# Kernel optimization log

Measured on AMD Instinct MI355X. Metric: run time of the kernel, lower is better.

The kernel has to match this reference:

```python
"""Two consecutive layers of a causal hybrid decoder trunk.

Per layer, with h = RMSNorm(x):
  z = h @ W_in   (one combined projection; columns partitioned among all mixers and the merge gates)
  A = RWKV-7 time mixing (8 heads x 64, generalised delta-rule matrix state, data-dependent decay)
  B = Griffin recurrent branch (width-4 causal depthwise conv -> RG-LRU) * gelu(gate branch)
  C = dilated sliding-window attention, head groups (window, dilation) = (128,1), (512,4), (2048,16),
      QK-norm + shared T5 relative-position bias, groups combined by softmax denominators
  x = x + W_out( sum_b sigmoid(z_gate_b) * P_b(y_b) )
  x = x + W_down( relu(W_up RMSNorm(x))^2 )

Inputs:  x (BATCH, SEQ, D_MODEL); rel_bias (N_BUCKETS, ATTN_HEADS) shared by all layers;
         all other weights stacked on a leading DEPTH axis.
Output:  (BATCH, SEQ, D_MODEL)
"""
import math
import jax
import jax.numpy as jnp
from jax import lax

D_MODEL = 1024
BATCH = 2
SEQ = 8192
DEPTH = 2

RWKV_HEADS = 8
RWKV_HEAD_DIM = 64
RWKV_WIDTH = RWKV_HEADS * RWKV_HEAD_DIM
DECAY_LORA = 64
AAA_LORA = 64
GATE_LORA = 160
RWKV_SIZES = (RWKV_WIDTH, RWKV_WIDTH, RWKV_WIDTH, DECAY_LORA, AAA_LORA, GATE_LORA)
RWKV_COLS = sum(RWKV_SIZES)
RWKV_GN_EPS = 64e-5
LRU_WIDTH = 512
LRU_BLOCKS = 8
LRU_BLOCK_DIM = LRU_WIDTH // LRU_BLOCKS
CONV_WIDTH = 4
LRU_C = 8.0
ATTN_HEAD_DIM = 64
DILATION_PAIRS = ((128, 1), (512, 4), (2048, 16))
N_GROUPS = len(DILATION_PAIRS)
HEADS_PER_GROUP = 4
ATTN_HEADS = N_GROUPS * HEADS_PER_GROUP
ATTN_WIDTH = ATTN_HEADS * ATTN_HEAD_DIM
ATTN_OUT_WIDTH = HEADS_PER_GROUP * ATTN_HEAD_DIM
BLK = 128
N_BUCKETS = 32
MAX_DISTANCE = 2048
NEG_INF = -1e30
N_BRANCHES = 3
D_FF = 4 * D_MODEL
RMS_EPS = 1e-6
IN_SIZES = (RWKV_COLS, LRU_WIDTH, LRU_WIDTH, ATTN_WIDTH, ATTN_WIDTH, ATTN_WIDTH, N_BRANCHES * D_MODEL)
D_IN = sum(IN_SIZES)


def split_cols(z, sizes):
    parts, off = [], 0
    for s in sizes:
        parts.append(z[..., off:off + s])
        off += s
    return parts


def rms_norm(x, g):
    xf = x.astype(jnp.float32)
    y = xf * lax.rsqrt(jnp.mean(xf * xf, axis=-1, keepdims=True) + RMS_EPS)
    return (y * g.astype(jnp.float32)).astype(x.dtype)


def token_shift(t):
    return jnp.pad(t, ((0, 0), (1, 0), (0, 0)))[:, :-1]


def rwkv7_scan(r, decay, k, v, a, b):
    bsz, _, nh, n = r.shape

    def step(state, inp):
        r_t, w_t, k_t, v_t, a_t, b_t = inp
        sa = jnp.einsum('bhij,bhj->bhi', state, a_t)
        state = (state * w_t[:, :, None, :] + sa[..., None] * b_t[:, :, None, :]
                 + v_t[..., None] * k_t[:, :, None, :])
        return state, jnp.einsum('bhij,bhj->bhi', state, r_t)

    seq_major = tuple(jnp.swapaxes(t, 0, 1) for t in (r, decay, k, v, a, b))
    _, y = lax.scan(step, jnp.zeros((bsz, nh, n, n), jnp.float32), seq_major)
    return jnp.swapaxes(y, 0, 1)


def rwkv7_mixer(feats, mu, w0, w_up, a0, a_up, g_up, k_k, k_a, r_k, ln_g, ln_b):
    f32 = jnp.float32
    f = feats.astype(f32)
    f = f + (token_shift(f) - f) * mu.astype(f32)
    r, k, v, xw, xa, xg = split_cols(f, RWKV_SIZES)
    bsz, seq, _ = r.shape
    w = -jax.nn.softplus(-(w0.astype(f32) + jnp.tanh(xw) @ w_up.astype(f32))) - 0.5
    decay = jnp.exp(-jnp.exp(w))
    a = jax.nn.sigmoid(a0.astype(f32) + xa @ a_up.astype(f32))
    g = jax.nn.sigmoid(xg) @ g_up.astype(f32)
    heads = lambda t: t.reshape(bsz, seq, RWKV_HEADS, RWKV_HEAD_DIM)
    kk = heads(k * k_k.astype(f32))
    kk = kk / jnp.maximum(jnp.sqrt(jnp.sum(kk * kk, axis=-1, keepdims=True)), 1e-12)
    k = k * (1.0 + (a - 1.0) * k_a.astype(f32))
    r_h, k_h, v_h, w_h, a_h = heads(r), heads(k), heads(v), heads(decay), heads(a)
    y = rwkv7_scan(r_h, w_h, k_h, v_h, -kk, kk * a_h)
    mean = jnp.mean(y, axis=-1, keepdims=True)
    var = jnp.mean(jnp.square(y - mean), axis=-1, keepdims=True)
    y = ((y - mean) * lax.rsqrt(var + RWKV_GN_EPS)).reshape(bsz, seq, RWKV_WIDTH)
    y = y * ln_g.astype(f32) + ln_b.astype(f32)
    bonus = jnp.sum(r_h * k_h * r_k.astype(f32), axis=-1, keepdims=True) * v_h
    return (y + bonus.reshape(bsz, seq, RWKV_WIDTH)) * g


def linear_scan(a, b):
    def combine(left, right):
        a_l, b_l = left
        a_r, b_r = right
        return a_l * a_r, a_r * b_l + b_r
    _, h = lax.associative_scan(combine, (a, b), axis=1)
    return h


def rglru_mixer(xb, yb, conv_w, conv_b, wa, ba, wx, bx, lam):
    f32 = jnp.float32
    xb = xb.astype(f32)
    bsz, seq, _ = xb.shape
    xc = lax.conv_general_dilated(xb, conv_w.astype(f32)[:, None, :], window_strides=(1,),
                                  padding=((CONV_WIDTH - 1, 0),),
                                  dimension_numbers=('NWC', 'WIO', 'NWC'),
                                  feature_group_count=LRU_WIDTH) + conv_b.astype(f32)
    xblk = xc.reshape(bsz, seq, LRU_BLOCKS, LRU_BLOCK_DIM)
    gate_a = jax.nn.sigmoid(jnp.einsum('bsni,nij->bsnj', xblk, wa.astype(f32)).reshape(bsz, seq, LRU_WIDTH) + ba.astype(f32))
    gate_x = jax.nn.sigmoid(jnp.einsum('bsni,nij->bsnj', xblk, wx.astype(f32)).reshape(bsz, seq, LRU_WIDTH) + bx.astype(f32))
    log_a = -LRU_C * gate_a * jax.nn.softplus(-lam.astype(f32))
    a = jnp.exp(log_a)
    mult = jnp.sqrt(jnp.maximum(-jnp.expm1(2.0 * log_a), 0.0))
    mult = jnp.where((jnp.arange(seq) == 0)[None, :, None], 1.0, mult)
    h = linear_scan(a, xc * gate_x * mult)
    return h * jax.nn.gelu(yb.astype(f32), approximate=True)


def t5_bucket(dist):
    max_exact = N_BUCKETS // 2
    d = jnp.maximum(dist, 0)
    large = max_exact + (jnp.log(jnp.maximum(d, 1).astype(jnp.float32) / max_exact)
                         / math.log(MAX_DISTANCE / max_exact) * (N_BUCKETS - max_exact)).astype(jnp.int32)
    large = jnp.minimum(large, N_BUCKETS - 1)
    return jnp.where(d < max_exact, d, large)


def dilated_group_attention(q, k, v, bias_table, window, dilation):
    bsz, seq, hg, dh = q.shape
    span = dilation * BLK
    s_pad = -(-seq // span) * span
    nb = s_pad // span

    def to_sub(t):
        t = jnp.pad(t, ((0, 0), (0, s_pad - seq), (0, 0), (0, 0)))
        return t.reshape(bsz, nb, BLK, dilation, hg, dh).transpose(0, 3, 1, 2, 4, 5)

    def with_prev(t):
        prev = jnp.pad(t, ((0, 0), (0, 0), (1, 0), (0, 0), (0, 0), (0, 0)))[:, :, :-1]
        return jnp.concatenate([prev, t], axis=3)

    qs = to_sub(q)
    kb, vb = with_prev(to_sub(k)), with_prev(to_sub(v))
    n_keys = window // dilation
    kj = jnp.arange(2 * BLK)[None, :]
    rel = (jnp.arange(BLK)[:, None] + BLK) - kj
    band = (rel >= 0) & (rel <= n_keys)
    valid = band[None] & ((jnp.arange(nb)[:, None, None] > 0) | (kj >= BLK)[None])
    bias = jnp.moveaxis(bias_table.astype(jnp.float32)[t5_bucket(rel * dilation)], -1, 0)
    logits = jnp.einsum('brnqhe,brnkhe->brnhqk', qs, kb) + bias
    logits = jnp.where(valid[None, None, :, None], logits, NEG_INF)
    m = jnp.max(logits, axis=-1, keepdims=True)
    p = jnp.exp(logits - m)
    l = jnp.sum(p, axis=-1)
    o = jnp.einsum('brnhqk,brnkhe->brnqhe', p, vb) / jnp.swapaxes(l, -1, -2)[..., None]
    lse = jnp.swapaxes(m[..., 0] + jnp.log(l), -1, -2)

    def from_sub(t):
        t = jnp.moveaxis(t, 1, 3)
        return t.reshape((bsz, s_pad) + t.shape[4:])[:, :seq]

    return from_sub(o), from_sub(lse)


def dilated_attention_mixer(zq, zk, zv, q_g, k_g, rel_bias):
    f32 = jnp.float32
    bsz, seq, _ = zq.shape
    shp = (bsz, seq, ATTN_HEADS, ATTN_HEAD_DIM)
    q = rms_norm(zq.astype(f32).reshape(shp), q_g) * (ATTN_HEAD_DIM ** -0.5)
    k = rms_norm(zk.astype(f32).reshape(shp), k_g)
    v = zv.astype(f32).reshape(shp)
    outs, lses = [], []
    for gi, (window, dil) in enumerate(DILATION_PAIRS):
        hs = slice(gi * HEADS_PER_GROUP, (gi + 1) * HEADS_PER_GROUP)
        o, lse = dilated_group_attention(q[:, :, hs], k[:, :, hs], v[:, :, hs], rel_bias[:, hs], window, dil)
        outs.append(o)
        lses.append(lse)
    wts = jax.nn.softmax(jnp.stack(lses, axis=0), axis=0)
    o = jnp.sum(jnp.stack(outs, axis=0) * wts[..., None], axis=0)
    return o.reshape(bsz, seq, ATTN_OUT_WIDTH)


def setup_inputs(seed: int = 0) -> dict:
    key = jax.random.key(seed)
    ks = jax.random.split(key, 32)
    L = DEPTH
    nrm = lambda kk, shape, s: jax.random.normal(kk, shape, jnp.float32) * s
    u = jax.random.uniform(ks[22], (L, LRU_WIDTH), jnp.float32, 0.9, 0.999)
    s = u ** (1.0 / LRU_C)
    return {
        'x': nrm(ks[0], (BATCH, SEQ, D_MODEL), 1.0),
        'rel_bias': nrm(ks[1], (N_BUCKETS, ATTN_HEADS), 0.5),
        'norm_mix_g': 1.0 + nrm(ks[2], (L, D_MODEL), 0.02),
        'w_in': nrm(ks[3], (L, D_MODEL, D_IN), D_MODEL ** -0.5),
        'rwkv_mu': jax.random.uniform(ks[4], (L, RWKV_COLS), jnp.float32),
        'rwkv_w0': jax.random.uniform(ks[5], (L, RWKV_WIDTH), jnp.float32, -6.0, -1.0),
        'rwkv_w_up': nrm(ks[6], (L, DECAY_LORA, RWKV_WIDTH), 0.1 * DECAY_LORA ** -0.5),
        'rwkv_a0': nrm(ks[7], (L, RWKV_WIDTH), 0.1),
        'rwkv_a_up': nrm(ks[8], (L, AAA_LORA, RWKV_WIDTH), AAA_LORA ** -0.5),
        'rwkv_g_up': nrm(ks[9], (L, GATE_LORA, RWKV_WIDTH), GATE_LORA ** -0.5),
        'rwkv_k_k': 0.85 + nrm(ks[10], (L, RWKV_WIDTH), 0.02),
        'rwkv_k_a': 1.0 + nrm(ks[11], (L, RWKV_WIDTH), 0.02),
        'rwkv_r_k': nrm(ks[12], (L, RWKV_HEADS, RWKV_HEAD_DIM), 0.1),
        'rwkv_ln_g': 1.0 + nrm(ks[13], (L, RWKV_WIDTH), 0.02),
        'rwkv_ln_b': nrm(ks[14], (L, RWKV_WIDTH), 0.02),
        'proj_a': nrm(ks[15], (L, RWKV_WIDTH, D_MODEL), RWKV_WIDTH ** -0.5),
        'conv_w': nrm(ks[16], (L, CONV_WIDTH, LRU_WIDTH), CONV_WIDTH ** -0.5),
        'conv_b': nrm(ks[17], (L, LRU_WIDTH), 0.02),
        'lru_wa': nrm(ks[18], (L, LRU_BLOCKS, LRU_BLOCK_DIM, LRU_BLOCK_DIM), LRU_BLOCK_DIM ** -0.5),
        'lru_ba': nrm(ks[19], (L, LRU_WIDTH), 0.02),
        'lru_wx': nrm(ks[20], (L, LRU_BLOCKS, LRU_BLOCK_DIM, LRU_BLOCK_DIM), LRU_BLOCK_DIM ** -0.5),
        'lru_bx': nrm(ks[21], (L, LRU_WIDTH), 0.02),
        'lru_lambda': jnp.log(s) - jnp.log1p(-s),
        'proj_b': nrm(ks[23], (L, LRU_WIDTH, D_MODEL), LRU_WIDTH ** -0.5),
        'q_norm_g': 1.0 + nrm(ks[24], (L, ATTN_HEAD_DIM), 0.02),
        'k_norm_g': 1.0 + nrm(ks[25], (L, ATTN_HEAD_DIM), 0.02),
        'proj_c': nrm(ks[26], (L, ATTN_OUT_WIDTH, D_MODEL), ATTN_OUT_WIDTH ** -0.5),
        'w_out': nrm(ks[27], (L, D_MODEL, D_MODEL), D_MODEL ** -0.5),
        'norm_mlp_g': 1.0 + nrm(ks[28], (L, D_MODEL), 0.02),
        'mlp_up': nrm(ks[29], (L, D_MODEL, D_FF), D_MODEL ** -0.5),
        'mlp_down': nrm(ks[30], (L, D_FF, D_MODEL), D_FF ** -0.5),
    }


def reference(x, rel_bias, norm_mix_g, w_in, rwkv_mu, rwkv_w0, rwkv_w_up, rwkv_a0, rwkv_a_up,
              rwkv_g_up, rwkv_k_k, rwkv_k_a, rwkv_r_k, rwkv_ln_g, rwkv_ln_b, proj_a, conv_w, conv_b,
              lru_wa, lru_ba, lru_wx, lru_bx, lru_lambda, proj_b, q_norm_g, k_norm_g, proj_c, w_out,
              norm_mlp_g, mlp_up, mlp_down):
    dt = x.dtype
    bsz, seq, _ = x.shape
    for l in range(DEPTH):
        h = rms_norm(x, norm_mix_g[l])
        z_a, z_bx, z_by, z_q, z_k, z_v, z_g = split_cols(h @ w_in[l], IN_SIZES)
        y_a = rwkv7_mixer(z_a, rwkv_mu[l], rwkv_w0[l], rwkv_w_up[l], rwkv_a0[l], rwkv_a_up[l],
                          rwkv_g_up[l], rwkv_k_k[l], rwkv_k_a[l], rwkv_r_k[l], rwkv_ln_g[l],
                          rwkv_ln_b[l]).astype(dt) @ proj_a[l]
        y_b = rglru_mixer(z_bx, z_by, conv_w[l], conv_b[l], lru_wa[l], lru_ba[l], lru_wx[l],
                          lru_bx[l], lru_lambda[l]).astype(dt) @ proj_b[l]
        y_c = dilated_attention_mixer(z_q, z_k, z_v, q_norm_g[l], k_norm_g[l],
                                      rel_bias).astype(dt) @ proj_c[l]
        gates = jax.nn.sigmoid(z_g.reshape(bsz, seq, N_BRANCHES, D_MODEL))
        merged = gates[:, :, 0] * y_a + gates[:, :, 1] * y_b + gates[:, :, 2] * y_c
        x = x + merged @ w_out[l]
        u = rms_norm(x, norm_mlp_g[l]) @ mlp_up[l]
        x = x + jnp.square(jax.nn.relu(u)) @ mlp_down[l]
    return x
```

## Files before the change

### kernel.hip

```cpp
#include <hip/hip_runtime.h>
#include <cstdio>
#include <cstdint>

#ifndef USE_MFMA
#define USE_MFMA 0x372
#endif
#define MF(k) ((USE_MFMA >> (k)) & 1)
#ifndef FAST_RWKV
#define FAST_RWKV 1
#endif
#ifndef FAST_ATTN
#define FAST_ATTN 1
#endif
#ifndef FAST_LRU
#define FAST_LRU 1
#endif
#ifndef RK_REP
#define RK_REP 0
#endif
#ifndef RK2_REP
#define RK2_REP 0
#endif
#ifndef REP_RWKV
#define REP_RWKV 1
#endif
#ifndef REP_LRUA
#define REP_LRUA 1
#endif
#ifndef REP_ATTN
#define REP_ATTN 1
#endif
#ifndef REP_BAR
#define REP_BAR 1
#endif
#ifndef REP_PH
#define REP_PH -1
#endif
#ifndef REP_MIX
#define REP_MIX 1
#endif
#ifndef REP_RMS
#define REP_RMS 1
#endif
#ifndef MK_ONE_LAUNCH
#define MK_ONE_LAUNCH 1
#endif

constexpr int BATCH = 2, SEQ = 8192, D = 1024, M = BATCH * SEQ, DEPTH = 2;
constexpr int DIN = 8224, FF = 4096;
constexpr int NMIX = 5152;
constexpr int NGATE = 3072;
constexpr float RMS_EPS = 1e-6f, GN_EPS = 64e-5f;
constexpr int NWAVES = 8, NTHR = 512;

constexpr size_t MiB = 1u << 20;
constexpr size_t WS_CTL = 0, CTL_ZERO_BYTES = 64 * 1024;
constexpr size_t WS_SS = 256 * 1024;
constexpr size_t WS_XB = 1 * MiB;
constexpr size_t WS_Z = 33 * MiB;
constexpr size_t Z_R = WS_Z + 0 * MiB, Z_K = WS_Z + 16 * MiB, Z_V = WS_Z + 32 * MiB, Z_L = WS_Z + 48 * MiB  , Z_BX = WS_Z + 57 * MiB;
constexpr size_t A_K = WS_Z + 73 * MiB, A_V = WS_Z + 97 * MiB, Z_BY = WS_Z + 121 * MiB, A_Q = WS_Z + 137 * MiB;
constexpr size_t WS_GATES = WS_Z;
constexpr size_t WS_MERGED = WS_Z;
constexpr size_t WS_GSCR = WS_Z + 32 * MiB;
constexpr size_t WS_H2 = WS_Z;
constexpr size_t WS_HID = WS_Z + 32 * MiB;
constexpr size_t WS_OA = 194 * MiB;
constexpr size_t WS_OC = 210 * MiB;
constexpr size_t WS_WMIX = 218 * MiB;
constexpr size_t WS_WTAIL = WS_WMIX + 5120 * 2048;
constexpr size_t WS_WG = WS_WMIX + 5376 * 2048;
constexpr size_t WS_PA = WS_WG + 6 * MiB, WS_PB = WS_PA + 1 * MiB, WS_PC = WS_PB + 1 * MiB, WS_WOUT = WS_PC + MiB / 2;
constexpr size_t WS_WUP = WS_OA, WS_WDOWN = WS_OA + 8 * MiB;
constexpr size_t WS_LSE = 239 * MiB;
constexpr size_t WS_RKPQ = 240 * MiB;
constexpr size_t WS_LRUAGG = 248 * MiB;
constexpr size_t WS_ZT = 249 * MiB;
constexpr size_t WS_END = 256 * MiB;
static_assert(WS_PB == WS_PA + MiB && WS_PC == WS_PB + MiB && WS_OA == 194 * MiB && Z_BY == 154 * MiB && WS_OC == 210 * MiB, "merge phase operand arithmetic");
static_assert(WS_WOUT + 2 * MiB <= WS_LSE && WS_WDOWN + 8 * MiB <= WS_OC, "ws map (weights)");
static_assert(WS_HID + (size_t)M * FF * 2 <= WS_OA && A_Q + (size_t)M * 768 * 2 <= WS_OA && WS_GATES + (size_t)M * NGATE * 2 <= Z_BY, "ws map");

#define GAS __attribute__((address_space(1)))
#define LAS __attribute__((address_space(3)))
typedef unsigned short bf16;
typedef GAS unsigned gu32;
#define RLX_AGENT __ATOMIC_RELAXED, __HIP_MEMORY_SCOPE_AGENT
__device__ __forceinline__ unsigned f2bf(float f) { unsigned u = __builtin_bit_cast(unsigned, f); return (u + 0x7fffu + ((u >> 16) & 1u)) >> 16; }
__device__ __forceinline__ float bf2f(unsigned h) { return __builtin_bit_cast(float, h << 16); }
__device__ __forceinline__ float shfl_xor_l(float v, int o, int lane) { return __builtin_bit_cast(float, __builtin_amdgcn_ds_bpermute((lane ^ o) << 2, __builtin_bit_cast(int, v))); }
__device__ __forceinline__ float wave_sum(float v, int lane) {
#pragma unroll
    for (int o = 1; o < 64; o <<= 1) v += shfl_xor_l(v, o, lane);
    return v;
}
template <class T> __device__ __forceinline__ T* launder(T* p) { GAS T* g = (GAS T*)p; asm volatile("" : "+s"(g)); return (T*)g; }
__device__ __forceinline__ float sigmoidf_(float x) { return 1.f / (1.f + __expf(-x)); }
__device__ __forceinline__ float softplusf_(float x) { return x > 20.f ? x : log1pf(expf(x)); }

#define XB_TMO      128
#define XB_XCNT(j)  (256  + 64 * (j))
#define XB_XSUB(j)  (1280 + 64 * (j))
#define XB_XGEN(j)  (2304 + 64 * (j))
#define XB_TOP      3328
#define XB_TOPGEN   3392
#define XCD_BAR_WORDS 3456
#define XB_SPIN_CAP (1u << 22)
constexpr int CW_BAR = 4096;
__device__ __forceinline__ unsigned xb_ld(unsigned* p)              { return __hip_atomic_load(p, __ATOMIC_RELAXED, __HIP_MEMORY_SCOPE_AGENT); }
__device__ __forceinline__ unsigned xb_add(unsigned* p, unsigned v) { return __hip_atomic_fetch_add(p, v, __ATOMIC_RELAXED, __HIP_MEMORY_SCOPE_AGENT); }
__device__ __forceinline__ unsigned xb_xcc_id() { return (unsigned)__builtin_amdgcn_s_getreg((3 << 11) | 20) & 0xFu; }
#define XB_SPIN(cond, bar) do { unsigned _sp = 0; while (cond) { \
    if ((++_sp & 255u) == 0u) { if (xb_ld(&(bar)[XB_TMO])) break; if (_sp > XB_SPIN_CAP) { atomicAdd(&(bar)[XB_TMO], 1u); break; } } } } while (0)
struct XcdBarrier { unsigned* bar; unsigned x; volatile LAS unsigned* st; };
__device__ __forceinline__ XcdBarrier xcd_barrier_post(unsigned* bar, volatile LAS unsigned* st) {
    XcdBarrier b; b.bar = bar; b.x = xb_xcc_id(); b.st = st;
    if (threadIdx.x == 0) (void)xb_add(&bar[XB_XCNT(b.x)], 1u);
    return b;
}
__device__ __forceinline__ void xcd_barrier_complete(unsigned* bar, unsigned x, unsigned& nloc, unsigned& nx) {
    const unsigned G = gridDim.x * gridDim.y * gridDim.z;
    unsigned sum, cnt, mine, sp = 0u;
    for (;;) {
        sum = 0u; cnt = 0u; mine = 0u;
#pragma unroll
        for (unsigned j = 0; j < 16; ++j) { const unsigned c = xb_ld(&bar[XB_XCNT(j)]); sum += c; cnt += (c > 0u) ? 1u : 0u; mine = (j == x) ? c : mine; }
        if (sum == G) break;
        __builtin_amdgcn_s_sleep(1);
        if ((++sp & 255u) == 0u) { if (xb_ld(&bar[XB_TMO])) break; if (sp > XB_SPIN_CAP) { atomicAdd(&bar[XB_TMO], 1u); break; } }
    }
    nloc = mine > 0u ? mine : 1u; nx = cnt > 0u ? cnt : 1u;
}
__device__ __forceinline__ void xcd_barrier(const XcdBarrier& b) {
    asm volatile("s_waitcnt vmcnt(0)" ::: "memory");
    __syncthreads();
    if (threadIdx.x == 0) {
        unsigned* bar = b.bar;
        __builtin_amdgcn_s_waitcnt(0);
        unsigned nloc = b.st[0], nx = b.st[1];
        if (nloc == 0u) { xcd_barrier_complete(bar, b.x, nloc, nx); b.st[0] = nloc; b.st[1] = nx; }
        const unsigned old = xb_add(&bar[XB_XSUB(b.x)], 1u);
        const unsigned gen = old / nloc;
        if (old + 1u == (gen + 1u) * nloc) {
            __builtin_amdgcn_fence(__ATOMIC_RELEASE, "agent");
            asm volatile("s_waitcnt vmcnt(0)" ::: "memory");
            const unsigned og = xb_add(&bar[XB_TOP], 1u);
            const unsigned tg = og / nx;
            if (og + 1u == (tg + 1u) * nx) xb_add(&bar[XB_TOPGEN], 1u);
            else XB_SPIN(xb_ld(&bar[XB_TOPGEN]) == tg, bar);
            __builtin_amdgcn_fence(__ATOMIC_ACQUIRE, "agent");
            xb_add(&bar[XB_XGEN(b.x)], 1u);
            asm volatile("s_waitcnt vmcnt(0)" ::: "memory");
        } else {
            XB_SPIN(xb_ld(&bar[XB_XGEN(b.x)]) == gen, bar);
            __builtin_amdgcn_fence(__ATOMIC_ACQUIRE, "agent");
            asm volatile("s_waitcnt vmcnt(0)" ::: "memory");
        }
    }
    __syncthreads();
}

namespace pg8 {
#define PG8_LAS __attribute__((address_space(3)))
typedef unsigned short bf16_t;
typedef short bf16x8 __attribute__((ext_vector_type(8)));
typedef float f32x4 __attribute__((ext_vector_type(4)));
typedef unsigned u32x4 __attribute__((ext_vector_type(4)));
constexpr int BM = 256, BK = 64, HALF = 128, HTB = HALF * BK * 2  , STAGE_BYTES = 8 * HTB, NXCD = 8, WGM = 8;

__host__ __device__ __forceinline__ int lds_byte(int r, int c) { const int st = (r >> 4) * 2 + (c >> 5), rr = r & 15, cc = c & 31, ob = rr * 64 + cc * 2; return st * 1024 + (ob ^ (((ob >> 9) & 1) << 5)); }
__host__ __device__ __forceinline__ void stage_rc(int b, int& R, int& C) { const int st = b / 1024, sb = b % 1024, swz = sb ^ (((sb >> 9) & 1) << 5); R = (st >> 1) * 16 + swz / 64; C = (st & 1) * 32 + (swz % 64) / 2; }
__host__ __device__ __forceinline__ int perm32(int rho) { const int n = rho >> 4, i = rho & 15; return 8 * (i >> 2) + 4 * n + (i & 3); }

struct Unit { int pm, pn, par; };
struct Gemm { const bf16_t* A; const bf16_t* Bt; int M, N, K; };

struct StaticOrder {
    int nM, nN, nwg, G, c;
    __host__ __device__ __forceinline__ void init(int M, int N, int G_, int c_) { nM = M / BM; nN = N / BM; nwg = nM * nN; G = G_; c = c_; }
    __host__ __device__ __forceinline__ bool next(int i, Unit& u) const {
        const long L = (long)i * G + c; if (L >= nwg) return false;
        int wgid = (int)L; { const int q = nwg / NXCD, r = nwg % NXCD, xcd = wgid % NXCD, off = wgid / NXCD; wgid = (xcd < r ? xcd * (q + 1) : r * (q + 1) + (xcd - r) * q) + off; }
        const int nig = WGM * nN, gid = wgid / nig, fm = gid * WGM, gsz = (nM - fm) < WGM ? (nM - fm) : WGM;
        u.pm = fm + ((wgid % nig) % gsz); u.pn = (wgid % nig) / gsz; u.par = i & 1; return true;
    }
    __device__ __forceinline__ void a_ready(const Unit&) const {}
    __device__ __forceinline__ void done(const Unit&) const {}
};
struct RstdOrder : StaticOrder {
    const float* ss; PG8_LAS float* tab; int tid;
    __device__ __forceinline__ void a_ready(const Unit& u) const { if (tid < 256) tab[u.par * 256 + tid] = __builtin_amdgcn_rsqf(ss[u.pm * BM + tid] * (1.f / 1024.f) + 1e-6f); }
};

typedef float f32x2_c __attribute__((ext_vector_type(2))); typedef __bf16 bf16x2_c __attribute__((ext_vector_type(2)));
__device__ __forceinline__ unsigned cvt_pk_bf16(float lo, float hi) { f32x2_c v = {lo, hi}; bf16x2_c b = __builtin_convertvector(v, bf16x2_c); return __builtin_bit_cast(unsigned, b); }

typedef _Float16 f16x2_c __attribute__((ext_vector_type(2))); typedef _Float16 f16x8 __attribute__((ext_vector_type(8)));
__device__ __forceinline__ unsigned cvt_pk_f16(float lo, float hi) { f32x2_c v = {lo, hi}; f16x2_c h = __builtin_convertvector(v, f16x2_c); return __builtin_bit_cast(unsigned, h); }
__device__ __forceinline__ float hfl(unsigned u) { return (float)__builtin_bit_cast(f16x2_c, u)[0]; }
__device__ __forceinline__ float hfh(unsigned u) { return (float)__builtin_bit_cast(f16x2_c, u)[1]; }
__device__ __forceinline__ u32x4 pack8h(const f32x4& v0, const f32x4& v1) { u32x4 w; w.x = cvt_pk_f16(v0[0], v0[1]); w.y = cvt_pk_f16(v0[2], v0[3]); w.z = cvt_pk_f16(v1[0], v1[1]); w.w = cvt_pk_f16(v1[2], v1[3]); return w; }
__device__ __forceinline__ f32x4 mfma16(bool f16, bf16x8 a, bf16x8 b, f32x4 c) {
    return f16 ? __builtin_amdgcn_mfma_f32_16x16x32_f16(__builtin_bit_cast(f16x8, a), __builtin_bit_cast(f16x8, b), c, 0, 0, 0) : __builtin_amdgcn_mfma_f32_16x16x32_bf16(a, b, c, 0, 0, 0); }
__device__ __forceinline__ u32x4 pack8(const f32x4& v0, const f32x4& v1) { u32x4 w; w.x = cvt_pk_bf16(v0[0], v0[1]); w.y = cvt_pk_bf16(v0[2], v0[3]); w.z = cvt_pk_bf16(v1[0], v1[1]); w.w = cvt_pk_bf16(v1[2], v1[3]); return w; }
__device__ __forceinline__ float bfl(unsigned u) { return __builtin_bit_cast(float, u << 16); }
__device__ __forceinline__ float bfh(unsigned u) { return __builtin_bit_cast(float, u & 0xffff0000u); }
__device__ __forceinline__ void st16_wt(void* base, unsigned byte_off, u32x4 v) {
    const __amdgpu_buffer_rsrc_t rsrc = __builtin_amdgcn_make_buffer_rsrc(base, (short)0, 0x7fffffff, 0x00020000);
    __builtin_amdgcn_raw_buffer_store_b128(v, rsrc, (int)byte_off, 0, 16);
}
__device__ __forceinline__ float fsig(float x) { return __builtin_amdgcn_rcpf(1.f + __builtin_amdgcn_exp2f(-1.4426950408889634f * x)); }
__device__ __forceinline__ float row_rstd(const float* ss, int row) { return __builtin_amdgcn_rsqf(ss[row] * (1.f / 1024.f) + RMS_EPS); }
struct EpiMixMF {
    static constexpr bool PERM = true, AFTER_DRAIN = false;
    unsigned char* ws; const PG8_LAS float* rt;
    __device__ __forceinline__ void operator()(const f32x4 (&acc)[2][2][4][2], const Unit& u, int wr, int wc, int fr, int fq) const {
        const int pn = u.pn; size_t boff; int ld, colt, lim;
        if (pn < 2)       { boff = Z_R;  ld = 512; colt = pn * 256;        lim = 512; }
        else if (pn < 4)  { boff = Z_K;  ld = 512; colt = (pn - 2) * 256;  lim = 512; }
        else if (pn < 6)  { boff = Z_V;  ld = 512; colt = (pn - 4) * 256;  lim = 512; }
        else if (pn < 7)  { boff = Z_L;  ld = 288; colt = 0;               lim = 256; }
        else if (pn < 9)  { boff = Z_BX; ld = 512; colt = (pn - 7) * 256;  lim = 512; }
        else if (pn < 11) { boff = Z_BY; ld = 512; colt = (pn - 9) * 256;  lim = 512; }
        else if (pn < 14) { boff = A_Q;  ld = 768; colt = (pn - 11) * 256; lim = 768; }
        else if (pn < 17) { boff = A_K;  ld = 768; colt = (pn - 14) * 256; lim = 768; }
        else              { boff = A_V;  ld = 768; colt = (pn - 17) * 256; lim = 768; }
        bf16_t* base = (bf16_t*)(ws + boff);
        const int row0 = u.pm * BM + wr * 64 + fr, col0 = colt + wc * 32 + 8 * fq;
#pragma unroll
        for (int ai = 0; ai < 2; ++ai)
#pragma unroll
            for (int m = 0; m < 4; ++m) { const unsigned roff = (unsigned)(((row0 + ai * HALF + m * 16) * ld + col0) * 2); const float rs = rt[u.par * 256 + wr * 64 + fr + ai * HALF + m * 16];
#pragma unroll
                for (int bj = 0; bj < 2; ++bj) if (col0 + bj * HALF < lim) st16_wt(base, roff + bj * HALF * 2, pack8(acc[ai][bj][m][0] * rs, acc[ai][bj][m][1] * rs)); }
    }
};
template <int ACT  > struct EpiActMF {
    static constexpr bool PERM = true, AFTER_DRAIN = false;
    bf16_t* O; int ldc; const PG8_LAS float* rt;
    __device__ __forceinline__ void operator()(const f32x4 (&acc)[2][2][4][2], const Unit& u, int wr, int wc, int fr, int fq) const {
        const int row0 = u.pm * BM + wr * 64 + fr, col0 = u.pn * BM + wc * 32 + 8 * fq;
#pragma unroll
        for (int ai = 0; ai < 2; ++ai)
#pragma unroll
            for (int m = 0; m < 4; ++m) { bf16_t* rowp = O + (size_t)(row0 + ai * HALF + m * 16) * ldc + col0; const float rs = rt[u.par * 256 + wr * 64 + fr + ai * HALF + m * 16] * (ACT == 1 ? -1.4426950408889634f : 1.f);
#pragma unroll
                for (int bj = 0; bj < 2; ++bj) { f32x4 v0 = acc[ai][bj][m][0] * rs, v1 = acc[ai][bj][m][1] * rs;
#pragma unroll
                    for (int e = 0; e < 4; ++e) {
                        if (ACT == 1) { v0[e] = __builtin_amdgcn_rcpf(1.f + __builtin_amdgcn_exp2f(v0[e])); v1[e] = __builtin_amdgcn_rcpf(1.f + __builtin_amdgcn_exp2f(v1[e])); }
                        if (ACT == 2) { const float a = fmaxf(v0[e], 0.f), b = fmaxf(v1[e], 0.f); v0[e] = a * a; v1[e] = b * b; } }
                    if (ACT == 2) st16_wt(O, (unsigned)(((size_t)(row0 + ai * HALF + m * 16) * ldc + col0 + bj * HALF) * 2), pack8(v0, v1)); else *(u32x4*)(rowp + bj * HALF) = pack8(v0, v1); } }
    }
};
template <int BR> struct EpiMergeMF {
    static constexpr bool PERM = true, AFTER_DRAIN = false;
    const bf16_t* gates; bf16_t* O; int gld, goff;
    __device__ __forceinline__ void operator()(const f32x4 (&acc)[2][2][4][2], const Unit& u, int wr, int wc, int fr, int fq) const {
        const int row0 = u.pm * BM + wr * 64 + fr, col0 = u.pn * BM + wc * 32 + 8 * fq;
#pragma unroll
        for (int ai = 0; ai < 2; ++ai) {
            u32x4 gv[4][2], pv[4][2];
#pragma unroll
            for (int m = 0; m < 4; ++m)
#pragma unroll
                for (int bj = 0; bj < 2; ++bj) { const size_t r = (size_t)(row0 + ai * HALF + m * 16);
                    gv[m][bj] = *(const u32x4*)(gates + r * gld + goff + col0 + bj * HALF);
                    if (BR > 0) pv[m][bj] = *(const u32x4*)(O + r * 1024 + col0 + bj * HALF); }
#pragma unroll
            for (int m = 0; m < 4; ++m)
#pragma unroll
                for (int bj = 0; bj < 2; ++bj) { const size_t r = (size_t)(row0 + ai * HALF + m * 16); const u32x4 g = gv[m][bj];
                    f32x4 v0 = acc[ai][bj][m][0], v1 = acc[ai][bj][m][1];
                    v0[0] *= bfl(g.x); v0[1] *= bfh(g.x); v0[2] *= bfl(g.y); v0[3] *= bfh(g.y); v1[0] *= bfl(g.z); v1[1] *= bfh(g.z); v1[2] *= bfl(g.w); v1[3] *= bfh(g.w);
                    if (BR > 0) { const u32x4 p = pv[m][bj];
                        v0[0] += bfl(p.x); v0[1] += bfh(p.x); v0[2] += bfl(p.y); v0[3] += bfh(p.y); v1[0] += bfl(p.z); v1[1] += bfh(p.z); v1[2] += bfl(p.w); v1[3] += bfh(p.w); }
                    *(u32x4*)(O + r * 1024 + col0 + bj * HALF) = pack8(v0, v1); }
            asm volatile("" ::: "memory");
        }
    }
};
struct EpiResMF {
    static constexpr bool PERM = false, AFTER_DRAIN = false;
    const float* base; float* out; bf16_t* xb; float* ss; bool dry = false;
    __device__ __forceinline__ void operator()(const f32x4 (&acc)[2][2][4][2], const Unit& u, int wr, int wc, int fr, int fq) const {
        if (dry && acc[0][0][0][0][0] != 1.2345e30f) return;
        typedef unsigned u32x2e __attribute__((ext_vector_type(2)));
        const int row0 = u.pm * BM + wr * 64 + fr, col0 = u.pn * BM + wc * 32 + 4 * fq, lane = fq * 16 + fr;
#pragma unroll
        for (int ai = 0; ai < 2; ++ai)
#pragma unroll
            for (int m = 0; m < 4; ++m) { const int row = row0 + ai * HALF + m * 16; const size_t off = (size_t)row * 1024 + col0; float s = 0.f;
#pragma unroll
                for (int bj = 0; bj < 2; ++bj)
#pragma unroll
                    for (int n = 0; n < 2; ++n) { const f32x4 b = *(const f32x4*)(base + off + bj * HALF + n * 16); const f32x4 v = b + acc[ai][bj][m][n]; *(f32x4*)(out + off + bj * HALF + n * 16) = v;
                        if (xb) { *(u32x2e*)(xb + off + bj * HALF + n * 16) = (u32x2e){cvt_pk_bf16(v[0], v[1]), cvt_pk_bf16(v[2], v[3])}; s += (v[0] * v[0] + v[1] * v[1]) + (v[2] * v[2] + v[3] * v[3]); } }
                if (ss) { s += __builtin_bit_cast(float, __builtin_amdgcn_ds_bpermute((lane ^ 16) << 2, __builtin_bit_cast(int, s))); s += __builtin_bit_cast(float, __builtin_amdgcn_ds_bpermute((lane ^ 32) << 2, __builtin_bit_cast(int, s)));
                    if (fq == 0) atomicAdd(ss + row, s); }
                if (m & 1) asm volatile("" ::: "memory"); }
    }
};

struct EpiResH {
    static constexpr bool PERM = true, AFTER_DRAIN = false;
    const float* basef; const bf16_t* xbr; bf16_t* xbw; float* outf; float* ss; bool dry = false;
    __device__ __forceinline__ void operator()(const f32x4 (&acc)[2][2][4][2], const Unit& u, int wr, int wc, int fr, int fq) const {
        if (dry && acc[0][0][0][0][0] != 1.2345e30f) return;
        const int row0 = u.pm * BM + wr * 64 + fr, col0 = u.pn * BM + wc * 32 + 8 * fq, lane = fq * 16 + fr;
#pragma unroll
        for (int ai = 0; ai < 2; ++ai)
#pragma unroll
            for (int mp = 0; mp < 2; ++mp) {
                f32x4 b0[2][2], b1[2][2];
#pragma unroll
                for (int mm = 0; mm < 2; ++mm)
#pragma unroll
                    for (int bj = 0; bj < 2; ++bj) { const size_t off = (size_t)(row0 + ai * HALF + (2 * mp + mm) * 16) * 1024 + col0 + bj * HALF;
                        if (basef) { b0[mm][bj] = *(const f32x4*)(basef + off); b1[mm][bj] = *(const f32x4*)(basef + off + 4); }
                        else { const u32x4 p = *(const u32x4*)(xbr + off); b0[mm][bj] = (f32x4){hfl(p.x), hfh(p.x), hfl(p.y), hfh(p.y)}; b1[mm][bj] = (f32x4){hfl(p.z), hfh(p.z), hfl(p.w), hfh(p.w)}; } }
#pragma unroll
                for (int mm = 0; mm < 2; ++mm) { const int m = 2 * mp + mm, row = row0 + ai * HALF + m * 16; float s = 0.f;
#pragma unroll
                    for (int bj = 0; bj < 2; ++bj) { const size_t off = (size_t)row * 1024 + col0 + bj * HALF;
                        const f32x4 v0 = b0[mm][bj] + acc[ai][bj][m][0], v1 = b1[mm][bj] + acc[ai][bj][m][1];
                        if (outf) { *(f32x4*)(outf + off) = v0; *(f32x4*)(outf + off + 4) = v1; }
                        if (xbw) { *(u32x4*)(xbw + off) = pack8h(v0, v1); s += ((v0[0] * v0[0] + v0[1] * v0[1]) + (v0[2] * v0[2] + v0[3] * v0[3])) + ((v1[0] * v1[0] + v1[1] * v1[1]) + (v1[2] * v1[2] + v1[3] * v1[3])); } }
                    if (ss) { s += __builtin_bit_cast(float, __builtin_amdgcn_ds_bpermute((lane ^ 16) << 2, __builtin_bit_cast(int, s))); s += __builtin_bit_cast(float, __builtin_amdgcn_ds_bpermute((lane ^ 32) << 2, __builtin_bit_cast(int, s)));
                        if (fq == 0) atomicAdd(ss + row, s); } }
                asm volatile("" ::: "memory"); }
    }
};

template <class Epi, class Sched, bool ALIGN_EPI = false, bool SP2 = false, bool F16 = false>
__device__ __forceinline__ void gemm_phase(PG8_LAS unsigned char* lds, const Gemm g, const Sched& S, const Epi& E, const int tid) {
    const int wid = __builtin_amdgcn_readfirstlane(tid >> 6), lane = tid & 63, wr = wid >> 2, wc = wid & 3, fr = lane & 15, fq = lane >> 4;
    const int K = g.K, nt = K / BK;
    unsigned voffA[2], voffB[2];
#pragma unroll
    for (int i = 0; i < 2; ++i) { int R, C; stage_rc(tid * 16 + i * 8192, R, C); const int Rb = Epi::PERM ? ((R & ~31) + perm32(R & 31)) : R;
        voffA[i] = (unsigned)(R * K + C) * 2u; voffB[i] = (unsigned)(Rb * K + C) * 2u; }
    const size_t kstep = (size_t)(BK * 2);
    const size_t hstep = (size_t)HALF * K * 2;
    const size_t tstep = 2 * hstep;
    const unsigned ldsw = (unsigned)wid * 1024u;
    const int aoff = lds_byte(wr * 64 + fr, fq * 8), boff = lds_byte(wc * 32 + fr, fq * 8);
#define PG8_SA(b, h) (((b) * 2 + (h)) * HTB)
#define PG8_SB(b, h) ((4 + (b) * 2 + (h)) * HTB)
#define PG8_STAGE(bufoff, gbase, voff) do { _Pragma("unroll") for (int _i = 0; _i < 2; ++_i) \
        __builtin_amdgcn_global_load_lds((const unsigned*)((const char*)(gbase) + (voff)[_i]), (PG8_LAS unsigned*)(lds + (bufoff) + ldsw + _i * 8192), 16, 0, 0); } while (0)
#define PG8_LDA(dst, b, h) do { _Pragma("unroll") for (int m = 0; m < 4; ++m) _Pragma("unroll") for (int k = 0; k < 2; ++k) dst[m][k] = *(const PG8_LAS bf16x8*)(lds + PG8_SA(b, h) + aoff + m * 2048 + k * 1024); } while (0)
#define PG8_LDB(dst, b, h) do { _Pragma("unroll") for (int n = 0; n < 2; ++n) _Pragma("unroll") for (int k = 0; k < 2; ++k) dst[n][k] = *(const PG8_LAS bf16x8*)(lds + PG8_SB(b, h) + boff + n * 2048 + k * 1024); } while (0)
#define PG8_MMA(ai, bj, At, Bt) do { __builtin_amdgcn_s_setprio(1); _Pragma("unroll") for (int m = 0; m < 4; ++m) _Pragma("unroll") for (int n = 0; n < 2; ++n) _Pragma("unroll") for (int k = 0; k < 2; ++k) \
        acc[ai][bj][m][n] = mfma16(F16, Bt[n][k], At[m][k], acc[ai][bj][m][n]); __builtin_amdgcn_s_setprio(0); } while (0)
#define PG8_WAIT_V(n) asm volatile("s_waitcnt vmcnt(" #n ")" ::: "memory")
#define PG8_WAIT_L(n) asm volatile("s_waitcnt lgkmcnt(" #n ")" ::: "memory")
#define PG8_BAR __builtin_amdgcn_s_barrier()
#define PG8_SCHED __builtin_amdgcn_sched_barrier(0)
    Unit cur, nxt; int ui = 0;
    if (!S.next(0, cur)) return;
    f32x4 acc[2][2][4][2];
#pragma unroll
    for (int a = 0; a < 2; ++a)
#pragma unroll
        for (int b = 0; b < 2; ++b)
#pragma unroll
            for (int m = 0; m < 4; ++m)
#pragma unroll
                for (int n = 0; n < 2; ++n) acc[a][b][m][n] = (f32x4){0.f, 0.f, 0.f, 0.f};
    bf16x8 At[4][2], B0[2][2], B1[2][2];
    const char* cA = (const char*)g.A + (size_t)cur.pm * tstep; const char* cB = (const char*)g.Bt + (size_t)cur.pn * tstep;
    S.a_ready(cur);
    if constexpr (SP2) {
        PG8_STAGE(PG8_SB(0, 0), cB, voffB); PG8_STAGE(PG8_SB(0, 1), cB + hstep, voffB); PG8_STAGE(PG8_SA(0, 0), cA, voffA); PG8_STAGE(PG8_SA(0, 1), cA + hstep, voffA);
        if (wr == 1) PG8_BAR;
        PG8_WAIT_V(2); PG8_BAR;
        PG8_STAGE(PG8_SB(1, 0), cB + kstep, voffB); PG8_STAGE(PG8_SA(1, 0), cA + kstep, voffA); PG8_STAGE(PG8_SB(1, 1), cB + hstep + kstep, voffB);
        PG8_WAIT_V(6); PG8_BAR;
    } else {
        PG8_STAGE(PG8_SB(0, 0), cB, voffB); PG8_STAGE(PG8_SA(0, 0), cA, voffA); PG8_STAGE(PG8_SB(0, 1), cB + hstep, voffB); PG8_STAGE(PG8_SA(0, 1), cA + hstep, voffA);
        if (wr == 1) PG8_BAR;
        PG8_WAIT_V(4); PG8_BAR;
        PG8_STAGE(PG8_SB(1, 0), cB + kstep, voffB); PG8_STAGE(PG8_SA(1, 0), cA + kstep, voffA); PG8_STAGE(PG8_SB(1, 1), cB + hstep + kstep, voffB);
        PG8_WAIT_V(6); PG8_BAR;
    }
    for (;;) {
        const bool has_next = S.next(ui + 1, nxt);
        const char* nA = has_next ? (const char*)g.A + (size_t)nxt.pm * tstep : cA; const char* nB = has_next ? (const char*)g.Bt + (size_t)nxt.pn * tstep : cB;
#pragma unroll 1
        for (int t = 0; t < nt; t += 2) {
            const bool last = (t == nt - 2);
            const char* a1 = cA + (size_t)(t + 1) * kstep;
            const char* a2 = last ? nA : cA + (size_t)(t + 2) * kstep; const char* b2 = last ? nB : cB + (size_t)(t + 2) * kstep;
            const char* a3 = a2 + kstep; const char* b3 = b2 + kstep;
            if (last && has_next) S.a_ready(nxt);
            if constexpr (SP2) {
            PG8_LDB(B0, 0, 0); PG8_LDB(B1, 0, 1); PG8_SCHED; PG8_LDA(At, 0, 0); PG8_STAGE(PG8_SA(1, 1), a1 + hstep, voffA);
            PG8_WAIT_V(8); PG8_WAIT_L(0); PG8_BAR; PG8_MMA(0, 0, At, B0); PG8_MMA(0, 1, At, B1); PG8_BAR; PG8_SCHED;
            PG8_LDA(At, 0, 1); PG8_STAGE(PG8_SB(0, 0), b2, voffB); PG8_STAGE(PG8_SB(0, 1), b2 + hstep, voffB); PG8_STAGE(PG8_SA(0, 0), a2, voffA);
            PG8_WAIT_V(8); PG8_WAIT_L(0); PG8_BAR; PG8_MMA(1, 0, At, B0); PG8_MMA(1, 1, At, B1); PG8_BAR; PG8_SCHED;
            PG8_LDB(B0, 1, 0); PG8_LDB(B1, 1, 1); PG8_SCHED; PG8_LDA(At, 1, 0); PG8_STAGE(PG8_SA(0, 1), a2 + hstep, voffA);
            PG8_WAIT_V(8); PG8_WAIT_L(0); PG8_BAR; PG8_MMA(0, 0, At, B0); PG8_MMA(0, 1, At, B1); PG8_BAR; PG8_SCHED;
            PG8_LDA(At, 1, 1); PG8_STAGE(PG8_SB(1, 0), b3, voffB); PG8_STAGE(PG8_SB(1, 1), b3 + hstep, voffB); PG8_STAGE(PG8_SA(1, 0), a3, voffA);
            PG8_WAIT_V(8); PG8_WAIT_L(0); PG8_BAR; PG8_MMA(1, 0, At, B0); PG8_MMA(1, 1, At, B1); PG8_BAR; PG8_SCHED;
            } else {
            PG8_LDB(B0, 0, 0); PG8_SCHED; PG8_LDA(At, 0, 0); PG8_STAGE(PG8_SA(1, 1), a1 + hstep, voffA);
            PG8_WAIT_L(8); PG8_BAR; PG8_WAIT_L(0); PG8_MMA(0, 0, At, B0); PG8_BAR; PG8_SCHED;
            PG8_LDB(B1, 0, 1); PG8_STAGE(PG8_SB(0, 0), b2, voffB);
            PG8_BAR; PG8_WAIT_L(0); PG8_MMA(0, 1, At, B1); PG8_BAR;
            PG8_LDA(At, 0, 1); PG8_STAGE(PG8_SA(0, 0), a2, voffA);
            PG8_BAR; PG8_WAIT_L(0); PG8_MMA(1, 0, At, B0); PG8_BAR; PG8_SCHED;
            PG8_STAGE(PG8_SB(0, 1), b2 + hstep, voffB);
            PG8_WAIT_V(6); PG8_BAR; PG8_MMA(1, 1, At, B1); PG8_BAR;
// ... 97 lines not shown
            PG8_LDB(B0, 0, 0); PG8_LDB(B1, 0, 1); PG8_SCHED; PG8_LDA(At, 0, 0); PG8_STAGEX(PG8_SA(1, 1), a1 + ch, RA, cK); \
            PG8_WAIT_V(8); PG8_WAIT_L(0); PG8_BAR; PG8_MMA(0, 0, At, B0); PG8_MMA(0, 1, At, B1); PG8_BAR; PG8_SCHED; \
            PG8_LDA(At, 0, 1); PG8_STAGEX(PG8_SB(0, 0), b2, RB, xK); PG8_STAGEX(PG8_SB(0, 1), b2 + xh, RB, xK); PG8_STAGEX(PG8_SA(0, 0), a2, RA, xK); \
            PG8_WAIT_V(8); PG8_WAIT_L(0); PG8_BAR; PG8_MMA(1, 0, At, B0); PG8_MMA(1, 1, At, B1); PG8_BAR; PG8_SCHED; \
            PG8_LDB(B0, 1, 0); PG8_LDB(B1, 1, 1); PG8_SCHED; PG8_LDA(At, 1, 0); PG8_STAGEX(PG8_SA(0, 1), a2 + xh, RA, xK); \
            PG8_WAIT_V(8); PG8_WAIT_L(0); PG8_BAR; PG8_MMA(0, 0, At, B0); PG8_MMA(0, 1, At, B1); PG8_BAR; PG8_SCHED; \
            PG8_LDA(At, 1, 1); PG8_STAGEX(PG8_SB(1, 0), b3, RB, xK); PG8_STAGEX(PG8_SB(1, 1), b3 + xh, RB, xK); PG8_STAGEX(PG8_SA(1, 0), a3, RA, xK); \
            PG8_WAIT_V(8); PG8_WAIT_L(0); PG8_BAR; PG8_MMA(1, 0, At, B0); PG8_MMA(1, 1, At, B1); PG8_BAR; PG8_SCHED; \
        } \
        if (wr == 0) PG8_BAR; \
        { int fr_e = fr, fq_e = fq; asm volatile("" : "+v"(fr_e), "+v"(fq_e)); Dp.epi(acc, ui, pm, pn, wr, wc, fr_e, fq_e); } \
        if (!has_next) break; \
_Pragma("unroll") \
        for (int a = 0; a < 2; ++a) \
_Pragma("unroll") \
            for (int b = 0; b < 2; ++b) \
_Pragma("unroll") \
                for (int m = 0; m < 4; ++m) \
_Pragma("unroll") \
                    for (int n = 0; n < 2; ++n) acc[a][b][m][n] = (f32x4){0.f, 0.f, 0.f, 0.f}; \
        cK = nK; ch = nh; cA = nA; cB = nB; ++ui; \
        if (wr == 1) PG8_BAR; \
    }
    for (;;) {
        PG8_SEQ_STEP(true)
        PG8_SEQ_STEP(false)
    }
#undef PG8_SEQ_STEP
    PG8_WAIT_V(0);
    PG8_BAR;
#undef PG8_SA
#undef PG8_SB
#undef PG8_STAGEX
#undef PG8_LDA
#undef PG8_LDB
#undef PG8_MMA
#undef PG8_WAIT_V
#undef PG8_WAIT_L
#undef PG8_BAR
#undef PG8_SCHED
}
struct MergeDisp {
    const char *xb, *wg, *wsb, *pa; bf16_t* gscr; bf16_t* merged; const float* ss; PG8_LAS float* tab; int tid;
    __device__ __forceinline__ XOp op(int k) const {
        XOp o; const int br = k >> 1; const bool gate = (k & 1) == 0;
        const char* ab = wsb + (size_t)(194 - 88 * br + 48 * br * br) * 1048576;
        o.A = gate ? xb : ab;
        o.B = gate ? wg + (size_t)br * (1024 * 1024 * 2) : pa + (size_t)br * (1024 * 512 * 2);
        o.K = gate ? 1024 : (br == 2 ? 256 : 512);
        return o; }
    __device__ __forceinline__ bool f16(int k) const { return (k & 1) == 0; }
    __device__ __forceinline__ void a_ready(int k, int pm) const { if ((k & 1) == 0 && tid < 256) tab[((k >> 1) & 1) * 256 + tid] = __builtin_amdgcn_rsqf(ss[pm * BM + tid] * (1.f / 1024.f) + 1e-6f); }
    __device__ __forceinline__ void epi(const f32x4 (&acc)[2][2][4][2], int k, int pm, int pn, int wr, int wc, int fr, int fq) const {
        Unit u; u.pm = pm; u.pn = pn; u.par = (k >> 1) & 1;
        if ((k & 1) == 0) { EpiActMF<1> E{gscr, 1024, tab}; E(acc, u, wr, wc, fr, fq); }
        else if (k == 1) { EpiMergeMF<0> E{gscr, merged, 1024, 0}; E(acc, u, wr, wc, fr, fq); }
        else if (k == 3) { EpiMergeMF<1> E{gscr, merged, 1024, 0}; E(acc, u, wr, wc, fr, fq); }
        else { EpiMergeMF<2> E{gscr, merged, 1024, 0}; E(acc, u, wr, wc, fr, fq); }
    }
};
}

struct Args { const float* in[31]; float* out; unsigned char* ws; int ph_lo, ph_hi; };
enum { I_X = 0, I_RELB, I_NG1, I_WIN, I_MU, I_W0, I_WUP, I_A0, I_AUP, I_GUP, I_KK, I_KA, I_RK, I_LNG, I_LNB, I_PA, I_CW, I_CB, I_LWA, I_LBA, I_LWX, I_LBX, I_LAM, I_PB,
       I_QG, I_KG, I_PC, I_WOUT, I_NG2, I_UP, I_DOWN };

struct Frame {
    LAS unsigned char* lds;
    int tid, lane, wave, vcu, G, bid;
};

__device__ __forceinline__ Frame phase_frame(const Frame& F0) {
    Frame F = F0; asm volatile("" : "+s"(F.vcu), "+s"(F.wave), "+s"(F.G), "+s"(F.bid));
    int ln; asm volatile("v_mbcnt_lo_u32_b32 %0, -1, 0\n\tv_mbcnt_hi_u32_b32 %0, -1, %0" : "=v"(ln));
    F.lane = ln; F.tid = F.wave * 64 + ln; return F;
}

typedef unsigned v4u __attribute__((ext_vector_type(4)));
__device__ __forceinline__ unsigned pk2(float lo, float hi) { return f2bf(lo) | (f2bf(hi) << 16); }
#define LDS_WAIT() asm volatile("s_waitcnt lgkmcnt(0)" ::: "memory")
template <bool SCALE = false, bool F16 = false>
__device__ __forceinline__ void transpose_item(const float* W, int ldw, int K, int nblk, bf16* WT, LAS float* scr, int item, int lane, const float* gk = nullptr) {
    const int kb = item / nblk, nb = item % nblk, k0 = 64 * kb, n0 = 32 * nb;
#pragma unroll 8
    for (int i = 0; i < 32; ++i) { const int kk = 2 * i + (lane >> 5); float w = W[(size_t)(k0 + kk) * ldw + n0 + (lane & 31)]; if (SCALE) w *= gk[k0 + kk]; scr[kk * 33 + (lane & 31)] = w; }
    LDS_WAIT(); asm volatile("" ::: "memory");
    const int c = lane & 7;
#pragma unroll
    for (int j = 0; j < 4; ++j) { const int n = (lane >> 3) + 8 * j; const LAS float* s = scr + (8 * c) * 33 + n;
        v4u o; if (F16) { o.x = pg8::cvt_pk_f16(s[0 * 33], s[1 * 33]); o.y = pg8::cvt_pk_f16(s[2 * 33], s[3 * 33]); o.z = pg8::cvt_pk_f16(s[4 * 33], s[5 * 33]); o.w = pg8::cvt_pk_f16(s[6 * 33], s[7 * 33]); }
        else { o.x = pk2(s[0 * 33], s[1 * 33]); o.y = pk2(s[2 * 33], s[3 * 33]); o.z = pk2(s[4 * 33], s[5 * 33]); o.w = pk2(s[6 * 33], s[7 * 33]); }
        *(v4u*)(WT + (size_t)(n0 + n) * K + k0 + 8 * c) = o; }
    LDS_WAIT(); asm volatile("" ::: "memory");
}
__device__ __forceinline__ void convert_wb1(Frame& F, const Args& args, int l, unsigned char* ws) {
    LAS float* scr = (LAS float*)(F.lds + F.wave * 16384);
    const int gw = F.vcu * NWAVES + F.wave, NGW = F.G * NWAVES;
    const float* w_in = args.in[I_WIN] + (size_t)l * D * DIN; const float* g1 = args.in[I_NG1] + l * D;
    constexpr int J0 = 16 * 56, J1 = 16 * 104, J2 = 16 * 96, J3 = 8 * 32, J4 = 8 * 32, J5 = 4 * 32, J6 = 16 * 32, JZ = 16;
    constexpr int NIT = J0 + J1 + J2 + J3 + J4 + J5 + J6 + JZ;
    for (int it = gw; it < NIT; it += NGW) {
        int r = it;
        if (r < J0) { transpose_item<true, true>(w_in, DIN, D, 56, (bf16*)(ws + WS_WMIX), scr, r, F.lane, g1); continue; } r -= J0;
        if (r < J1) { transpose_item<true, true>(w_in + 1824, DIN, D, 104, (bf16*)(ws + WS_WMIX) + (size_t)1792 * D, scr, r, F.lane, g1); continue; } r -= J1;
        if (r < J2) { transpose_item<true, true>(w_in + NMIX, DIN, D, 96, (bf16*)(ws + WS_WG), scr, r, F.lane, g1); continue; } r -= J2;
        if (r < J3) { transpose_item(args.in[I_PA] + (size_t)l * 512 * D, D, 512, 32, (bf16*)(ws + WS_PA), scr, r, F.lane); continue; } r -= J3;
        if (r < J4) { transpose_item(args.in[I_PB] + (size_t)l * 512 * D, D, 512, 32, (bf16*)(ws + WS_PB), scr, r, F.lane); continue; } r -= J4;
        if (r < J5) { transpose_item(args.in[I_PC] + (size_t)l * 256 * D, D, 256, 32, (bf16*)(ws + WS_PC), scr, r, F.lane); continue; } r -= J5;
        if (r < J6) { transpose_item(args.in[I_WOUT] + (size_t)l * D * D, D, D, 32, (bf16*)(ws + WS_WOUT), scr, r, F.lane); continue; } r -= J6;
        transpose_item<true, true>(w_in + 1792, DIN, D, 1, (bf16*)(ws + WS_WTAIL), scr, r, F.lane, g1);
    }
}
__device__ __forceinline__ void convert_wb2(Frame& F, const Args& args, int l, unsigned char* ws) {
    LAS float* scr = (LAS float*)(F.lds + F.wave * 16384);
    const int gw = F.vcu * NWAVES + F.wave, NGW = F.G * NWAVES;
    constexpr int J0 = 16 * 128, J1 = 64 * 32;
    for (int it = gw; it < J0 + J1; it += NGW) {
        if (it < J0) transpose_item<true, true>(args.in[I_UP] + (size_t)l * D * FF, FF, D, 128, (bf16*)(ws + WS_WUP), scr, it, F.lane, args.in[I_NG2] + l * D);
        else transpose_item(args.in[I_DOWN] + (size_t)l * FF * D, D, FF, 32, (bf16*)(ws + WS_WDOWN), scr, it - J0, F.lane);
    }
}

__device__ __forceinline__ void phase_rms(Frame& F, const float* x, const float* g, bf16* out) {
    const int gw = F.vcu * NWAVES + F.wave, NGW = F.G * NWAVES;
    typedef float f32x4 __attribute__((ext_vector_type(4)));
    for (int m = gw; m < M; m += NGW) {
        const f32x4* xr = (const f32x4*)(x + (size_t)m * D) + F.lane;
        f32x4 v[4]; float s = 0.f;
#pragma unroll
        for (int j = 0; j < 4; ++j) { v[j] = xr[64 * j]; s += (v[j].x * v[j].x + v[j].y * v[j].y) + (v[j].z * v[j].z + v[j].w * v[j].w); }
        const float rstd = 1.f / sqrtf(wave_sum(s, F.lane) * (1.f / D) + RMS_EPS);
        unsigned long long* o8 = (unsigned long long*)(out + (size_t)m * D) + F.lane;
#pragma unroll
        for (int j = 0; j < 4; ++j) {
            const f32x4 gg = *((const f32x4*)g + F.lane + 64 * j);
            const unsigned lo = f2bf(v[j].x * rstd * gg.x) | (f2bf(v[j].y * rstd * gg.y) << 16), hi = f2bf(v[j].z * rstd * gg.z) | (f2bf(v[j].w * rstd * gg.w) << 16);
            o8[64 * j] = (unsigned long long)lo | ((unsigned long long)hi << 32);
        }
    }
}

__device__ __forceinline__ void phase_x2bf(Frame& F, const float* x, bf16* out, float* ss) {
    const int gw = F.vcu * NWAVES + F.wave, NGW = F.G * NWAVES;
    typedef float f32x4 __attribute__((ext_vector_type(4)));
    for (int m = 2 * gw; m < M; m += 2 * NGW) {
        f32x4 v[2][4]; float s[2] = {0.f, 0.f};
#pragma unroll
        for (int rr = 0; rr < 2; ++rr) { const f32x4* xr = (const f32x4*)(x + (size_t)(m + rr) * D) + F.lane;
#pragma unroll
            for (int j = 0; j < 4; ++j) v[rr][j] = xr[64 * j]; }
#pragma unroll
        for (int rr = 0; rr < 2; ++rr) {
#pragma unroll
            for (int j = 0; j < 4; ++j) s[rr] += (v[rr][j].x * v[rr][j].x + v[rr][j].y * v[rr][j].y) + (v[rr][j].z * v[rr][j].z + v[rr][j].w * v[rr][j].w);
            s[rr] = wave_sum(s[rr], F.lane);
            if (F.lane == 0) ss[m + rr] = s[rr];
            unsigned long long* o8 = (unsigned long long*)(out + (size_t)(m + rr) * D) + F.lane;
#pragma unroll
            for (int j = 0; j < 4; ++j) { const unsigned lo = pg8::cvt_pk_f16(v[rr][j].x, v[rr][j].y), hi = pg8::cvt_pk_f16(v[rr][j].z, v[rr][j].w); o8[64 * j] = (unsigned long long)lo | ((unsigned long long)hi << 32); }
        }
    }
}
__device__ __forceinline__ void gemm_tile_acc(int tid, LAS float* lds, const bf16* A, int lda, const float* W, int ldw, int N, int K, int tm, int tn, float (&acc)[8][4]) {
    const int tx = tid & 31, ty = tid >> 5;
    LAS float* As = lds; LAS float* Bs = lds + 16 * 132;
    const int arow = tid >> 2, akq = (tid & 3) * 4, bk = tid >> 5, bn = (tid & 31) * 4;
    for (int k0 = 0; k0 < K; k0 += 16) {
        const unsigned long long av = *(const unsigned long long*)(A + (size_t)(tm * 128 + arow) * lda + k0 + akq);
#pragma unroll
        for (int e = 0; e < 4; ++e) As[(akq + e) * 132 + arow] = bf2f((unsigned)(av >> (16 * e)) & 0xffffu);
        const int n0 = tn * 128 + bn;
        const float* wp = W + (size_t)(k0 + bk) * ldw + n0;
#pragma unroll
        for (int e = 0; e < 4; ++e) Bs[bk * 132 + bn + e] = (n0 + e < N) ? wp[e] : 0.f;
// ... 185 lines not shown
typedef unsigned u32x4 __attribute__((ext_vector_type(4)));
typedef unsigned u32x2 __attribute__((ext_vector_type(2)));
constexpr int T = 32, SEGLEN = 512, NSEG = SEQ / SEGLEN, TS = 36;
constexpr int O_WUPT = 0, O_AUPT = O_WUPT + 9216, O_GUPT = O_AUPT + 9216, O_VEC = O_GUPT + 21504;
constexpr int O_XR = O_VEC + 3712, O_XK = O_XR + 8192, O_XV = O_XK + 8192, O_LIN = O_XV + 8192;
constexpr int O_TXW = O_LIN, O_XA = O_LIN + 4608, O_SG = O_LIN + 9216;
constexpr int O_AT = O_LIN, O_RT = O_LIN + 4608, O_BT = O_LIN + 9216, O_KT = O_LIN + 13824;
constexpr int O_DEC = O_LIN + 19968, O_AA = O_DEC + 8192, O_GG = O_AA + 8192, O_SC = O_GG + 8192;
constexpr int O_BTT = O_SC + 256, O_KTT = O_BTT + 4608, O_VT = O_KTT + 4608, O_WL = O_VT + 4608;
constexpr int O_NM = O_WL + 512, O_AAK = O_NM + 2048, O_ARB = O_AAK + 2048, O_ARK = O_ARB + 1024, O_AH = O_ARK + 1024, O_AKH = O_AH + 4608, O_ATF = O_AKH + 1024, O_YB = O_ATF + 8192, O_END = O_YB + 8192;
static_assert(O_END <= 163840 - 512, "rwkv LDS map");
constexpr int V_W0 = 0, V_A0 = 64, V_KK = 128, V_KA = 192, V_RK = 256, V_LNG = 320, V_LNB = 384, V_MUR = 448, V_MUL = 640;

__device__ __forceinline__ unsigned cvtpk(float lo, float hi) { return pg8::cvt_pk_bf16(lo, hi); }
__device__ __forceinline__ bf16x8 mk8(u32x2 lo, u32x2 hi) { u32x4 v = {lo.x, lo.y, hi.x, hi.y}; return __builtin_bit_cast(bf16x8, v); }
__device__ __forceinline__ float shx(float v, int o, int lane) { return __builtin_bit_cast(float, __builtin_amdgcn_ds_bpermute((lane ^ o) << 2, __builtin_bit_cast(int, v))); }
__device__ __forceinline__ float row_sum16(float x) {
    x += __builtin_bit_cast(float, __builtin_amdgcn_update_dpp(0, __builtin_bit_cast(int, x), 0x128, 0xf, 0xf, true));
    x += __builtin_bit_cast(float, __builtin_amdgcn_update_dpp(0, __builtin_bit_cast(int, x), 0x124, 0xf, 0xf, true));
    x += __builtin_bit_cast(float, __builtin_amdgcn_update_dpp(0, __builtin_bit_cast(int, x), 0x122, 0xf, 0xf, true));
    x += __builtin_bit_cast(float, __builtin_amdgcn_update_dpp(0, __builtin_bit_cast(int, x), 0x121, 0xf, 0xf, true));
    return x; }
#define RK_MFMA(a, b, c) __builtin_amdgcn_mfma_f32_16x16x32_bf16((a), (b), (c), 0, 0, 0)

template <int PART  >
__device__ __forceinline__ void lora_inputs(Frame& F, unsigned char* ws, const float* mu, const float* ss) {
    const bf16* ZL = (const bf16*)(ws + Z_L); bf16* ZT = (bf16*)(ws + WS_ZT);
    LAS float* Zt = (LAS float*)(F.lds + 67584);
    const int lane = F.lane, wave = F.wave, tid = F.tid, fr = lane & 15, fq = lane >> 4;
    if constexpr (PART == 0) {
    { u32x4 wv[8];
#pragma unroll
      for (int k = 0; k < 8; ++k) { const int i = tid + NTHR * k, n = i >> 7, c = i & 127; wv[k] = *(const u32x4*)((const bf16*)(ws + WS_WTAIL) + (size_t)n * D + 8 * c); }
#pragma unroll
      for (int k = 0; k < 8; ++k) { const int i = tid + NTHR * k, n = i >> 7, c = i & 127; *(LAS u32x4*)(F.lds + n * 2064 + c * 16) = wv[k]; } }
    __syncthreads();
#pragma unroll 1
    for (int blk = F.vcu; blk < M / 64; blk += F.G) {
        const int r0 = 64 * blk;
        if (tid < 32) Zt[tid] = 0.f;
        __syncthreads();
        if (wave < 4) {
            const int mt = wave, row = r0 + 16 * mt + fr;
            const bf16x8* ap = (const bf16x8*)((const bf16*)(ws + WS_XB) + (size_t)row * D + 8 * fq);
            bf16x8 af[32];
#pragma unroll
            for (int s = 0; s < 32; ++s) af[s] = ap[4 * s];
            f32x4 acc0 = (f32x4){0.f, 0.f, 0.f, 0.f}, acc1 = acc0;
#pragma unroll
            for (int s = 0; s < 32; ++s) { acc0 = pg8::mfma16(true, af[s], *(const LAS bf16x8*)(F.lds + fr * 2064 + (32 * s + 8 * fq) * 2), acc0); acc1 = pg8::mfma16(true, af[s], *(const LAS bf16x8*)(F.lds + (16 + fr) * 2064 + (32 * s + 8 * fq) * 2), acc1); }
#pragma unroll
            for (int r = 0; r < 4; ++r) { const int rl = 16 * mt + 4 * fq + r; const float rs = __builtin_amdgcn_rsqf(ss[r0 + rl] * (1.f / 1024.f) + RMS_EPS);
                Zt[(rl + 1) * 33 + fr] = acc0[r] * rs; Zt[(rl + 1) * 33 + 16 + fr] = acc1[r] * rs; }
        } else if ((r0 & (SEQ - 1)) != 0) {
            const int t2 = tid - 256, c = t2 & 31, kc = t2 >> 5;
            const u32x4* xp = (const u32x4*)((const bf16*)(ws + WS_XB) + (size_t)(r0 - 1) * D + 128 * kc);
            float s = 0.f;
#pragma unroll 4
            for (int i = 0; i < 16; ++i) { const u32x4 xv = xp[i]; const u32x4 wv = *(const LAS u32x4*)(F.lds + c * 2064 + (128 * kc + 8 * i) * 2);
#pragma unroll
                for (int e = 0; e < 4; ++e) s += pg8::hfl(xv[e]) * pg8::hfl(wv[e]) + pg8::hfh(xv[e]) * pg8::hfh(wv[e]); }
            s += shx(s, 32, lane);
            if (lane < 32) atomicAdd((float*)&Zt[c], s * __builtin_amdgcn_rsqf(ss[r0 - 1] * (1.f / 1024.f) + RMS_EPS));
        }
        __syncthreads();
        {
            const int i = tid >> 3, c4 = (tid & 7) * 4; const int m = r0 + i;
            float f[4];
#pragma unroll
            for (int e = 0; e < 4; ++e) { const float cur = Zt[(i + 1) * 33 + c4 + e], prev = (m & (SEQ - 1)) ? Zt[i * 33 + c4 + e] : 0.f; const float v = cur + (prev - cur) * mu[1536 + 256 + c4 + e];
                f[e] = __builtin_amdgcn_rcpf(1.f + __expf(-v)); }
            *(u32x2*)(ZT + (size_t)m * 224 + 192 + c4) = (u32x2){cvtpk(f[0], f[1]), cvtpk(f[2], f[3])};
        }
        __syncthreads();
    }
    } else {
    const int stride = F.G * NTHR;
    for (int it0 = F.vcu * NTHR + F.tid; it0 < M * 24; it0 += 3 * stride) {
        u32x4 cuv[3], puv[3];
#pragma unroll
        for (int u = 0; u < 3; ++u) { const int it = it0 + u * stride; cuv[u] = (u32x4){0u, 0u, 0u, 0u}; puv[u] = cuv[u];
            if (it < M * 24) { const int m = it / 24, p = it - m * 24; const int cc = p < 8 ? 8 * p : 128 + 8 * (p - 8);
                cuv[u] = *(const u32x4*)(ZL + (size_t)m * 288 + cc); if ((m & (SEQ - 1)) != 0) puv[u] = *(const u32x4*)(ZL + (size_t)(m - 1) * 288 + cc); } }
#pragma unroll
        for (int u = 0; u < 3; ++u) { const int it = it0 + u * stride; if (it < M * 24) { const int m = it / 24, p = it - m * 24; const int cc = p < 8 ? 8 * p : 128 + 8 * (p - 8);
            const u32x4 cu = cuv[u], pu = puv[u];
            float f[8];
#pragma unroll
            for (int e = 0; e < 4; ++e) { const float c0 = bf2f(cu[e] & 0xffffu), c1 = bf2f(cu[e] >> 16), p0 = bf2f(pu[e] & 0xffffu), p1 = bf2f(pu[e] >> 16);
                f[2 * e] = c0 + (p0 - c0) * mu[1536 + cc + 2 * e]; f[2 * e + 1] = c1 + (p1 - c1) * mu[1536 + cc + 2 * e + 1]; }
            if (p < 8) {
#pragma unroll
                for (int e = 0; e < 8; ++e) f[e] = 1.f - 2.f * __builtin_amdgcn_rcpf(1.f + __expf(2.f * f[e])); }
            else {
#pragma unroll
                for (int e = 0; e < 8; ++e) f[e] = __builtin_amdgcn_rcpf(1.f + __expf(-f[e])); }
            *(u32x4*)(ZT + (size_t)m * 224 + 8 * p) = (u32x4){cvtpk(f[0], f[1]), cvtpk(f[2], f[3]), cvtpk(f[4], f[5]), cvtpk(f[6], f[7])}; } }
    }
    }
}
template <int PASS>
__device__ __forceinline__ void item(Frame& F, unsigned char* ws, const RwkvP& P, int b, int h, int g) {
    LAS unsigned char* L = F.lds;
    const int tid = F.tid, lane = F.lane, wave = F.wave, fr = lane & 15, fq = lane >> 4;
    LAS float* VEC = (LAS float*)(L + O_VEC);
    const bf16* ZR = (const bf16*)(ws + Z_R); const bf16* ZK = (const bf16*)(ws + Z_K); const bf16* ZV = (const bf16*)(ws + Z_V); const bf16* ZL = (const bf16*)(ws + Z_L);
    float* SEGPQ = (float*)(ws + WS_RKPQ);
    const int itm = (b * 8 + h) * NSEG + g;
    {
        const int j = tid & 63, cg = tid >> 6;
        { float v[8];
#pragma unroll
          for (int e = 0; e < 8; ++e) v[e] = P.w_up[(cg * 8 + e) * 512 + h * 64 + j];
          *(LAS u32x4*)(L + O_WUPT + (j * 72 + cg * 8) * 2) = (u32x4){cvtpk(v[0], v[1]), cvtpk(v[2], v[3]), cvtpk(v[4], v[5]), cvtpk(v[6], v[7])};
#pragma unroll
          for (int e = 0; e < 8; ++e) v[e] = P.a_up[(cg * 8 + e) * 512 + h * 64 + j];
          *(LAS u32x4*)(L + O_AUPT + (j * 72 + cg * 8) * 2) = (u32x4){cvtpk(v[0], v[1]), cvtpk(v[2], v[3]), cvtpk(v[4], v[5]), cvtpk(v[6], v[7])}; }
#pragma unroll 1
        for (int c8 = cg; c8 < 20; c8 += 8) { float v[8];
#pragma unroll
          for (int e = 0; e < 8; ++e) v[e] = P.g_up[(c8 * 8 + e) * 512 + h * 64 + j];
          *(LAS u32x4*)(L + O_GUPT + (j * 168 + c8 * 8) * 2) = (u32x4){cvtpk(v[0], v[1]), cvtpk(v[2], v[3]), cvtpk(v[4], v[5]), cvtpk(v[6], v[7])}; }
        if (tid < 64) { const int c = h * 64 + tid; VEC[V_W0 + tid] = P.w0[c]; VEC[V_A0 + tid] = P.a0[c]; VEC[V_KK + tid] = P.k_k[c]; VEC[V_KA + tid] = P.k_a[c]; VEC[V_RK + tid] = P.r_k[c];
            VEC[V_LNG + tid] = P.ln_g[c]; VEC[V_LNB + tid] = P.ln_b[c]; VEC[V_MUR + tid] = P.mu[c]; VEC[V_MUR + 64 + tid] = P.mu[512 + c]; VEC[V_MUR + 128 + tid] = P.mu[1024 + c]; }
        if (tid < 288) VEC[V_MUL + tid] = P.mu[1536 + tid];
    }
    f32x4 Sreg[4];
    const int i0 = 16 * (wave & 3);
#pragma unroll
    for (int jt = 0; jt < 4; ++jt) Sreg[jt] = (f32x4){0.f, 0.f, 0.f, 0.f};
    if (PASS == 0) { if (wave >= 4) {
#pragma unroll
        for (int jt = 0; jt < 4; ++jt)
#pragma unroll
            for (int r = 0; r < 4; ++r) Sreg[jt][r] = (16 * jt + 4 * fq + r == i0 + fr) ? 1.f : 0.f; } }
    else if (wave < 4 && g > 0) {
        const float* Pb = SEGPQ + (size_t)((b * 8 + h) * NSEG) * 8192;
        f32x4 praw[4][2][2]; f32x4 qraw[4];
#define FOLD_LOAD_JT(GP, jt) do { const float* Pm_ = Pb + (size_t)(GP) * 8192; const float* Qm_ = Pm_ + 4096; \
            _Pragma("unroll") for (int r = 0; r < 4; ++r) qraw[jt][r] = Qm_[(16 * (jt) + 4 * fq + r) * 64 + i0 + fr]; \
            _Pragma("unroll") for (int s = 0; s < 2; ++s) { praw[jt][s][0] = *(const f32x4*)(Pm_ + (16 * (jt) + fr) * 64 + 32 * s + 4 * fq); praw[jt][s][1] = *(const f32x4*)(Pm_ + (16 * (jt) + fr) * 64 + 32 * s + 16 + 4 * fq); } } while (0)
#pragma unroll
        for (int jt = 0; jt < 4; ++jt) FOLD_LOAD_JT(0, jt);
#pragma unroll 1
        for (int gp = 0; gp < g; ++gp) {
            bf16x8 Sh[2], Sl[2];
#pragma unroll
            for (int s = 0; s < 2; ++s) { unsigned hi[4], lo[4];
#pragma unroll
                for (int e = 0; e < 4; ++e) { const float x0 = Sreg[2 * s + (e >> 1)][2 * (e & 1)], x1 = Sreg[2 * s + (e >> 1)][2 * (e & 1) + 1];
                    hi[e] = cvtpk(x0, x1); lo[e] = cvtpk(x0 - bf2f(hi[e] & 0xffffu), x1 - bf2f(hi[e] >> 16)); }
                Sh[s] = __builtin_bit_cast(bf16x8, (u32x4){hi[0], hi[1], hi[2], hi[3]}); Sl[s] = __builtin_bit_cast(bf16x8, (u32x4){lo[0], lo[1], lo[2], lo[3]}); }
            f32x4 Sn[4];
#pragma unroll
            for (int jt = 0; jt < 4; ++jt) {
                bf16x8 Ph[2], Pl[2]; Sn[jt] = qraw[jt];
#pragma unroll
                for (int s = 0; s < 2; ++s) { const f32x4 p0 = praw[jt][s][0], p1 = praw[jt][s][1]; unsigned hi[4], lo[4];
                    hi[0] = cvtpk(p0[0], p0[1]); hi[1] = cvtpk(p0[2], p0[3]); hi[2] = cvtpk(p1[0], p1[1]); hi[3] = cvtpk(p1[2], p1[3]);
                    lo[0] = cvtpk(p0[0] - bf2f(hi[0] & 0xffffu), p0[1] - bf2f(hi[0] >> 16)); lo[1] = cvtpk(p0[2] - bf2f(hi[1] & 0xffffu), p0[3] - bf2f(hi[1] >> 16));
                    lo[2] = cvtpk(p1[0] - bf2f(hi[2] & 0xffffu), p1[1] - bf2f(hi[2] >> 16)); lo[3] = cvtpk(p1[2] - bf2f(hi[3] & 0xffffu), p1[3] - bf2f(hi[3] >> 16));
                    Ph[s] = __builtin_bit_cast(bf16x8, (u32x4){hi[0], hi[1], hi[2], hi[3]}); Pl[s] = __builtin_bit_cast(bf16x8, (u32x4){lo[0], lo[1], lo[2], lo[3]}); }
                if (gp + 1 < g) FOLD_LOAD_JT(gp + 1, jt);
#pragma unroll
                for (int s = 0; s < 2; ++s) { Sn[jt] = RK_MFMA(Ph[s], Sh[s], Sn[jt]); Sn[jt] = RK_MFMA(Ph[s], Sl[s], Sn[jt]); Sn[jt] = RK_MFMA(Pl[s], Sh[s], Sn[jt]); }
            }
// ... 251 lines not shown
                    Sreg[jt] = RK_MFMA(bkf, UV, Sreg[jt]);
                    const f32x4 wl = *(const LAS f32x4*)(L + O_WL + (q * 64 + 16 * jt + 4 * fq) * 4);
                    Sreg[jt] = Sreg[jt] * wl;
                }
            }
        }
        __syncthreads();
        }
    }
    if (PASS == 1) {
        int lane_c; asm volatile("v_mbcnt_lo_u32_b32 %0, -1, 0\n\tv_mbcnt_hi_u32_b32 %0, -1, %0" : "=v"(lane_c));
        const int lane = lane_c, tid = wave * 64 + lane;
        const size_t m0 = (size_t)b * SEQ + tseg0 + SEGLEN;
        const int t = tid >> 4, iq = tid & 15;
        const f32x4 y = *(const LAS f32x4*)(L + O_YB + (t * 64 + 4 * iq) * 4);
        float s1 = (y[0] + y[1]) + (y[2] + y[3]);
#pragma unroll
        for (int o = 1; o < 16; o <<= 1) s1 += shx(s1, o, lane);
        const float mean = s1 * (1.f / 64.f); const f32x4 dy = y - mean;
        float s2 = (dy[0] * dy[0] + dy[1] * dy[1]) + (dy[2] * dy[2] + dy[3] * dy[3]);
#pragma unroll
        for (int o = 1; o < 16; o <<= 1) s2 += shx(s2, o, lane);
        const float rstd = __builtin_amdgcn_rsqf(s2 * (1.f / 64.f) + GN_EPS), bo = ((LAS float*)(L + O_SC))[32 + t];
        const f32x4 gg = *(const LAS f32x4*)(L + O_GG + (t * 64 + 4 * iq) * 4);
        float o4[4];
#pragma unroll
        for (int e = 0; e < 4; ++e) { const int i = 4 * iq + e; const float vv = bf2f(((const LAS bf16*)(L + O_VT))[i * TS + t]); o4[e] = (dy[e] * rstd * VEC[V_LNG + i] + VEC[V_LNB + i] + bo * vv) * gg[e]; }
        *(u32x2*)((bf16*)(ws + WS_OA) + (m0 - T + t) * 512 + h * 64 + 4 * iq) = (u32x2){cvtpk(o4[0], o4[1]), cvtpk(o4[2], o4[3])};
    }
    if (PASS == 0) {
        float* dst = SEGPQ + (size_t)itm * 8192 + (wave < 4 ? 4096 : 0);
#pragma unroll
        for (int jt = 0; jt < 4; ++jt)
#pragma unroll
            for (int r = 0; r < 4; ++r) dst[(16 * jt + 4 * fq + r) * 64 + i0 + fr] = Sreg[jt][r];
    }
    __syncthreads();
}
#undef RK_MFMA
}

namespace rk2 {
using rk::bf16x8; using rk::f32x4; using rk::u32x4; using rk::u32x2; using rk::cvtpk; using rk::mk8; using rk::shx;
using rk::V_W0; using rk::V_A0; using rk::V_KK; using rk::V_KA; using rk::V_RK; using rk::V_LNG; using rk::V_LNB; using rk::V_MUR; using rk::V_MUL;
constexpr int T = 32, SEGLEN = 512, NSEG = SEQ / SEGLEN, TS = 36;
constexpr int O_VEC = 0, O_XR = 3712, O_XK = O_XR + 8192, O_XV = O_XK + 8192;
constexpr int O_TXW = O_XV + 8192, O_XA = O_TXW + 4608, O_SG = O_XA + 4608;
constexpr int O_DEC = O_SG + 10752, O_AA = O_DEC + 8192, O_GG = O_AA + 8192  , O_SC = O_GG + 24576  ;
constexpr int O_AT = O_SC + 256, O_RT = O_AT + 4608, O_BT = O_RT + 4608, O_KT = O_BT + 4608;
constexpr int O_VB = O_KT + 4608  , O_WL = O_VB + 9216;
constexpr int O_NM = O_WL + 512, O_AAK = O_NM + 2048, O_ARB = O_AAK + 2048, O_ARK = O_ARB + 1024, O_AH = O_ARK + 1024, O_AKH = O_AH + 4608, O_ATF = O_AKH + 1024, O_YB = O_ATF + 8192  , O_END = O_YB + 16384;
static_assert(O_END <= 163840 - 512, "rk2 LDS map");
#define RK_MFMA(a, b, c) __builtin_amdgcn_mfma_f32_16x16x32_bf16((a), (b), (c), 0, 0, 0)
#define RK2_LANE() int lane_c_; asm volatile("v_mbcnt_lo_u32_b32 %0, -1, 0\n\tv_mbcnt_hi_u32_b32 %0, -1, %0" : "=v"(lane_c_)); const int lane = lane_c_, tid = wave * 64 + lane, fr = lane & 15, fq = lane >> 4; (void)tid; (void)fr; (void)fq;

typedef short v4i16_t __attribute__((ext_vector_type(4)));
__device__ __forceinline__ u32x2 tr4(LAS unsigned char* img, int tok0, int c0, int fr, int fq) {
    const v4i16_t v = __builtin_amdgcn_ds_read_tr16_b64_v4i16((LAS v4i16_t*)(img + ((tok0 + 4 * fq + (fr >> 2)) * 72 + c0 + 4 * (fr & 3)) * 2));
    return __builtin_bit_cast(u32x2, v); }
template <int PASS>
__device__ __forceinline__ void item(Frame& F, unsigned char* ws, const RwkvP& P, int b, int h, int g) {
    LAS unsigned char* L = F.lds;
    const int wave = F.wave;
    LAS float* VEC = (LAS float*)(L + O_VEC);
    const bf16* ZR = (const bf16*)(ws + Z_R); const bf16* ZK = (const bf16*)(ws + Z_K); const bf16* ZV = (const bf16*)(ws + Z_V); const bf16* ZL = (const bf16*)(ws + Z_L); const bf16* ZT = (const bf16*)(ws + WS_ZT);
    float* SEGPQ = (float*)(ws + WS_RKPQ);
    const int itm = (b * 8 + h) * NSEG + g;
    const int tseg0 = g * SEGLEN;
    u32x4 pre[1][5];
#define RK2_TASK(k, id, cp, rg) const int id = tid; int cp, rg; bool on_##k; \
    if (id < 64) { cp = 32 + (id & 7); rg = id >> 3; on_##k = true; } \
    else if (id < 192) { const int k_ = id - 64; cp = 40 + (k_ & 15); rg = k_ >> 4; on_##k = (PASS == 1); } \
    else if (id < 256) { const int k_ = id - 192; cp = 24 + (k_ & 7); rg = k_ >> 3; on_##k = true; } \
    else { const int k_ = id - 256; if (k_ < 192) { cp = k_ % 24; rg = k_ / 24; on_##k = true; } else { const int m_ = k_ - 192; cp = 56 + (m_ & 3); rg = (m_ >> 2) & 7; on_##k = (PASS == 1) && m_ < 32; } }
#define RK2_SRC(cp) const bf16* src = cp < 8 ? ZR : (cp < 16 ? ZK : (cp < 24 ? ZV : (cp < 32 ? ZL : ZT))); const int ld = cp < 24 ? 512 : (cp < 32 ? 288 : 224), col = cp < 24 ? h * 64 + 8 * (cp & 7) : (cp < 32 ? 64 + 8 * (cp - 24) : 8 * (cp - 32));
#define RK2_PREFETCH(k, tc0n) do { RK2_TASK(k, id_, cp_, rg_) if (on_##k) { RK2_SRC(cp_) _Pragma("unroll") for (int e = 0; e < 5; ++e) { const int tt = (tc0n) + 4 * rg_ - 1 + e; pre[k][e] = (u32x4){0u, 0u, 0u, 0u}; \
            if (tt >= 0) pre[k][e] = *(const u32x4*)(src + ((size_t)b * SEQ + tt) * ld + col); } } } while (0)
    { RK2_LANE(); RK2_PREFETCH(0, tseg0); }
    bf16x8 bw[2], ba[2], bg[5];
    f32x4 Sreg[4];
    const int i0 = 16 * (wave & 3);
    {
        RK2_LANE();
        if (tid < 64) { const int c = h * 64 + tid; VEC[V_W0 + tid] = P.w0[c]; VEC[V_A0 + tid] = P.a0[c]; VEC[V_KK + tid] = P.k_k[c]; VEC[V_KA + tid] = P.k_a[c]; VEC[V_RK + tid] = P.r_k[c];
            VEC[V_LNG + tid] = P.ln_g[c]; VEC[V_LNB + tid] = P.ln_b[c]; VEC[V_MUR + tid] = P.mu[c]; VEC[V_MUR + 64 + tid] = P.mu[512 + c]; VEC[V_MUR + 128 + tid] = P.mu[1024 + c]; }
        if (tid < 288) VEC[V_MUL + tid] = P.mu[1536 + tid];
#pragma unroll
        for (int jt = 0; jt < 4; ++jt) Sreg[jt] = (f32x4){0.f, 0.f, 0.f, 0.f};
        if (PASS == 0) { if (wave >= 4) {
#pragma unroll
            for (int jt = 0; jt < 4; ++jt)
#pragma unroll
                for (int r = 0; r < 4; ++r) Sreg[jt][r] = (16 * jt + 4 * fq + r == i0 + fr) ? 1.f : 0.f; } }
        else if (g > 0) {
            const unsigned char* Mb = (const unsigned char*)(SEGPQ + (size_t)((b * 8 + h) * NSEG) * 8192);
            constexpr int RING = 16384;
#define FOLD_ISSUE(GP) do { const unsigned char* m_ = Mb + (size_t)(GP) * 32768 + wave * 4096 + lane * 16; LAS unsigned char* d_ = L + RING + ((GP) & 3) * 32768 + wave * 4096; \
            _Pragma("unroll") for (int c_ = 0; c_ < 4; ++c_) __builtin_amdgcn_global_load_lds((const unsigned*)(m_ + c_ * 1024), (LAS unsigned*)(d_ + c_ * 1024), 16, 0, 0); } while (0)
            FOLD_ISSUE(0); if (g > 1) FOLD_ISSUE(1); if (g > 2) FOLD_ISSUE(2);
#pragma unroll 1
            for (int gp = 0; gp < g; ++gp) {
                const int later = (g < gp + 3 ? g : gp + 3) - gp - 1;
                if (later == 2) asm volatile("s_waitcnt vmcnt(8)" ::: "memory"); else if (later == 1) asm volatile("s_waitcnt vmcnt(4)" ::: "memory"); else asm volatile("s_waitcnt vmcnt(0)" ::: "memory");
                __builtin_amdgcn_s_barrier(); asm volatile("" ::: "memory");
                if (gp + 3 < g) FOLD_ISSUE(gp + 3);
                if (wave < 4) {
                    const LAS unsigned char* sl = L + RING + (gp & 3) * 32768;
                    bf16x8 Sh[2], Sl[2];
#pragma unroll
                    for (int s = 0; s < 2; ++s) { unsigned hi[4], lo[4];
#pragma unroll
                        for (int e = 0; e < 4; ++e) { const float x0 = Sreg[2 * s + (e >> 1)][2 * (e & 1)], x1 = Sreg[2 * s + (e >> 1)][2 * (e & 1) + 1];
                            hi[e] = cvtpk(x0, x1); lo[e] = cvtpk(x0 - bf2f(hi[e] & 0xffffu), x1 - bf2f(hi[e] >> 16)); }
                        Sh[s] = __builtin_bit_cast(bf16x8, (u32x4){hi[0], hi[1], hi[2], hi[3]}); Sl[s] = __builtin_bit_cast(bf16x8, (u32x4){lo[0], lo[1], lo[2], lo[3]}); }
#pragma unroll
                    for (int jt = 0; jt < 4; ++jt) {
                        f32x4 acc = *(const LAS f32x4*)(sl + ((wave * 4 + jt) * 64 + lane) * 16);
#pragma unroll
                        for (int s = 0; s < 2; ++s) { const bf16x8 ph = *(const LAS bf16x8*)(sl + 16384 + ((jt * 2 + s) * 64 + lane) * 16), pl = *(const LAS bf16x8*)(sl + 24576 + ((jt * 2 + s) * 64 + lane) * 16);
                            acc = RK_MFMA(ph, Sh[s], acc); acc = RK_MFMA(ph, Sl[s], acc); acc = RK_MFMA(pl, Sh[s], acc); }
                        Sreg[jt] = acc;
                    }
                }
            }
#undef FOLD_ISSUE
        }
    }
    {
        RK2_LANE();
        const int jn = h * 64 + 16 * (wave & 3) + fr;
#pragma unroll
        for (int s = 0; s < 2; ++s) { bw[s] = (bf16x8){0, 0, 0, 0, 0, 0, 0, 0}; ba[s] = bw[s]; }
#pragma unroll
        for (int s = 0; s < 5; ++s) bg[s] = (bf16x8){0, 0, 0, 0, 0, 0, 0, 0};
        if (wave >= 4) {
            float vw[2][8], va[2][8], vg[5][8];
#pragma unroll
            for (int s = 0; s < 2; ++s)
#pragma unroll
                for (int e = 0; e < 8; ++e) { vw[s][e] = P.w_up[(32 * s + 8 * fq + e) * 512 + jn]; va[s][e] = P.a_up[(32 * s + 8 * fq + e) * 512 + jn]; }
            if (PASS == 1) {
#pragma unroll
                for (int s = 0; s < 5; ++s)
#pragma unroll
                    for (int e = 0; e < 8; ++e) vg[s][e] = P.g_up[(32 * s + 8 * fq + e) * 512 + jn]; }
#pragma unroll
            for (int s = 0; s < 2; ++s) {
                bw[s] = __builtin_bit_cast(bf16x8, (u32x4){cvtpk(vw[s][0], vw[s][1]), cvtpk(vw[s][2], vw[s][3]), cvtpk(vw[s][4], vw[s][5]), cvtpk(vw[s][6], vw[s][7])});
                ba[s] = __builtin_bit_cast(bf16x8, (u32x4){cvtpk(va[s][0], va[s][1]), cvtpk(va[s][2], va[s][3]), cvtpk(va[s][4], va[s][5]), cvtpk(va[s][6], va[s][7])}); }
            if (PASS == 1) {
#pragma unroll
                for (int s = 0; s < 5; ++s) bg[s] = __builtin_bit_cast(bf16x8, (u32x4){cvtpk(vg[s][0], vg[s][1]), cvtpk(vg[s][2], vg[s][3]), cvtpk(vg[s][4], vg[s][5]), cvtpk(vg[s][6], vg[s][7])}); }
        }
    }
#define RK2_S1(k) do { RK2_TASK(k, id_, cp, rg) if (on_##k) { \
        if (cp < 32) { const int which = cp >> 3, p = cp & 7; const LAS float* muv = which < 3 ? VEC + V_MUR + which * 64 + 8 * p : VEC + V_MUL + 64 + 8 * p; float mu[8]; \
            _Pragma("unroll") for (int e = 0; e < 8; ++e) mu[e] = muv[e]; \
            _Pragma("unroll") for (int rr = 0; rr < 4; ++rr) { const int t = 4 * rg + rr; const u32x4 cu = pre[k][rr + 1], pu = pre[k][rr]; float f[8]; \
                _Pragma("unroll") for (int e = 0; e < 4; ++e) { const float c0 = bf2f(cu[e] & 0xffffu), c1 = bf2f(cu[e] >> 16), p0 = bf2f(pu[e] & 0xffffu), p1 = bf2f(pu[e] >> 16); \
                    f[2 * e] = c0 + (p0 - c0) * mu[2 * e]; f[2 * e + 1] = c1 + (p1 - c1) * mu[2 * e + 1]; } \
                if (which < 3) { LAS float* dst = (LAS float*)(L + (which == 0 ? O_XR : (which == 1 ? O_XK : O_XV))) + t * 64 + 8 * p; \
                    *(LAS f32x4*)dst = (f32x4){f[0], f[1], f[2], f[3]}; *(LAS f32x4*)(dst + 4) = (f32x4){f[4], f[5], f[6], f[7]}; } \
                else *(LAS u32x4*)(L + O_XA + (t * 72 + 8 * p) * 2) = (u32x4){cvtpk(f[0], f[1]), cvtpk(f[2], f[3]), cvtpk(f[4], f[5]), cvtpk(f[6], f[7])}; } } \
        else { _Pragma("unroll") for (int rr = 0; rr < 4; ++rr) { const int t = 4 * rg + rr; \
                if (cp < 40) *(LAS u32x4*)(L + O_TXW + (t * 72 + 8 * (cp - 32)) * 2) = pre[k][rr + 1]; else *(LAS u32x4*)(L + O_SG + (t * 168 + 8 * (cp - 40)) * 2) = pre[k][rr + 1]; } } } } while (0)
#define RK2_S2W(cn) do { const int jn = 16 * (wave & 3) + fr; f32x4 aw[2]; \
        _Pragma("unroll") for (int mt = 0; mt < 2; ++mt) aw[mt] = (f32x4){0.f, 0.f, 0.f, 0.f}; \
        _Pragma("unroll") for (int s = 0; s < 2; ++s) _Pragma("unroll") for (int mt = 0; mt < 2; ++mt) { \
            const bf16x8 xw = *(const LAS bf16x8*)(L + O_TXW + ((16 * mt + fr) * 72 + 32 * s + 8 * fq) * 2); aw[mt] = RK_MFMA(xw, bw[s], aw[mt]); } \
        const float w0 = VEC[V_W0 + jn]; \
        _Pragma("unroll") for (int mt = 0; mt < 2; ++mt) { float ldv[4]; \
            _Pragma("unroll") for (int r = 0; r < 4; ++r) ldv[r] = -0.8750387749145276f * __builtin_amdgcn_rcpf(1.f + __expf(-(aw[mt][r] + w0)));     \
            ldv[1] += ldv[0]; ldv[2] += ldv[1]; ldv[3] += ldv[2]; const float tot = ldv[3]; const float s1 = shx(tot, 16, lane); const float pair = tot + s1; const float s2 = shx(pair, 32, lane); \
            const float excl = ((fq & 1) ? s1 : 0.f) + ((fq & 2) ? s2 : 0.f); \
            _Pragma("unroll") for (int r = 0; r < 4; ++r) ((LAS float*)(L + O_DEC))[(16 * mt + 4 * fq + r) * 64 + jn] = ldv[r] + excl; } } while (0)
#define RK2_S2A(cn) do { const int jn = 16 * (wave & 3) + fr; f32x4 ai[2]; \
        _Pragma("unroll") for (int mt = 0; mt < 2; ++mt) ai[mt] = (f32x4){0.f, 0.f, 0.f, 0.f}; \
        _Pragma("unroll") for (int s = 0; s < 2; ++s) _Pragma("unroll") for (int mt = 0; mt < 2; ++mt) { \
            const bf16x8 xa = *(const LAS bf16x8*)(L + O_XA + ((16 * mt + fr) * 72 + 32 * s + 8 * fq) * 2); ai[mt] = RK_MFMA(xa, ba[s], ai[mt]); } \
        const float a0 = VEC[V_A0 + jn]; \
        _Pragma("unroll") for (int mt = 0; mt < 2; ++mt) _Pragma("unroll") for (int r = 0; r < 4; ++r) ((LAS float*)(L + O_AA))[(16 * mt + 4 * fq + r) * 64 + jn] = __builtin_amdgcn_rcpf(1.f + __expf(-(ai[mt][r] + a0))); } while (0)
#define RK2_S2G(cn) do { const int jn = 16 * (wave & 3) + fr; f32x4 ag[2]; \
        _Pragma("unroll") for (int mt = 0; mt < 2; ++mt) ag[mt] = (f32x4){0.f, 0.f, 0.f, 0.f}; \
        _Pragma("unroll") for (int s = 0; s < 5; ++s) _Pragma("unroll") for (int mt = 0; mt < 2; ++mt) { \
            const bf16x8 xg = *(const LAS bf16x8*)(L + O_SG + ((16 * mt + fr) * 168 + 32 * s + 8 * fq) * 2); ag[mt] = RK_MFMA(xg, bg[s], ag[mt]); } \
        _Pragma("unroll") for (int mt = 0; mt < 2; ++mt) _Pragma("unroll") for (int r = 0; r < 4; ++r) ((LAS float*)(L + O_GG + ((cn) % 3) * 8192))[(16 * mt + 4 * fq + r) * 64 + jn] = ag[mt][r]; } while (0)
#define RK2_S7(cp_, t, iq) do { const int bufp = (cp_) & 1; \
        const f32x4 y = *(const LAS f32x4*)(L + O_YB + bufp * 8192 + ((t) * 64 + 4 * (iq)) * 4); float s1 = rk::row_sum16((y[0] + y[1]) + (y[2] + y[3])); \
        const float mean = s1 * (1.f / 64.f); const f32x4 dy = y - mean; const float s2 = rk::row_sum16((dy[0] * dy[0] + dy[1] * dy[1]) + (dy[2] * dy[2] + dy[3] * dy[3])); \
        const float rstd = __builtin_amdgcn_rsqf(s2 * (1.f / 64.f) + GN_EPS), bo = ((LAS float*)(L + O_SC))[bufp * 32 + (t)]; \
        const f32x4 gg = *(const LAS f32x4*)(L + O_GG + ((cp_) % 3) * 8192 + ((t) * 64 + 4 * (iq)) * 4); float o4[4]; \
        const u32x2 vb = *(const LAS u32x2*)(L + O_VB + bufp * 4608 + ((t) * 72 + 4 * (iq)) * 2); const float vf[4] = {bf2f(vb.x & 0xffffu), bf2f(vb.x >> 16), bf2f(vb.y & 0xffffu), bf2f(vb.y >> 16)}; \
        _Pragma("unroll") for (int e = 0; e < 4; ++e) { const int i = 4 * (iq) + e; o4[e] = (dy[e] * rstd * VEC[V_LNG + i] + VEC[V_LNB + i] + bo * vf[e]) * gg[e]; } \
        *(u32x2*)((bf16*)(ws + WS_OA) + ((size_t)b * SEQ + tseg0 + (cp_) * T + (t)) * 512 + h * 64 + 4 * (iq)) = (u32x2){cvtpk(o4[0], o4[1]), cvtpk(o4[2], o4[3])}; } while (0)

    lds_barrier();
    {
        RK2_LANE();
        RK2_S1(0); RK2_PREFETCH(0, tseg0 + T);
        lds_barrier();
        if (wave >= 4) { RK2_S2W(0); RK2_S2A(0); if (PASS == 1) RK2_S2G(0); }
        lds_barrier();
    }
#pragma unroll 1
    for (int ch = 0; ch < SEGLEN / T; ++ch) {
        RK2_LANE();
        const int buf = ch & 1;
        for (int rp1 = 0; rp1 < (RK2_REP == 1 ? 3 : 1); ++rp1) {
        {
            const int t = tid >> 4, jq = tid & 15, q = t >> 4;
            const f32x4 xk = *(const LAS f32x4*)(L + O_XK + (t * 64 + 4 * jq) * 4), xr = *(const LAS f32x4*)(L + O_XR + (t * 64 + 4 * jq) * 4), aa = *(const LAS f32x4*)(L + O_AA + (t * 64 + 4 * jq) * 4);
            const f32x4 xv = *(const LAS f32x4*)(L + O_XV + (t * 64 + 4 * jq) * 4);
            const f32x4 kkc = *(const LAS f32x4*)(VEC + V_KK + 4 * jq), kac = *(const LAS f32x4*)(VEC + V_KA + 4 * jq), rkc = *(const LAS f32x4*)(VEC + V_RK + 4 * jq);
            f32x4 kkv, kmod; float n2 = 0.f, bo = 0.f;
#pragma unroll
            for (int e = 0; e < 4; ++e) { kkv[e] = xk[e] * kkc[e]; n2 += kkv[e] * kkv[e]; kmod[e] = xk[e] * (1.f + (aa[e] - 1.f) * kac[e]); bo += xr[e] * kmod[e] * rkc[e]; }
            n2 = rk::row_sum16(n2); bo = rk::row_sum16(bo);
            const float invn = __builtin_amdgcn_rsqf(fmaxf(n2, 1e-24f));
            if (jq == 0) ((LAS float*)(L + O_SC))[buf * 32 + t] = bo;
            const f32x4 cum = *(const LAS f32x4*)(L + O_DEC + (t * 64 + 4 * jq) * 4);
            f32x4 cm1 = (f32x4){0.f, 0.f, 0.f, 0.f}; if (t & 15) cm1 = *(const LAS f32x4*)(L + O_DEC + ((t - 1) * 64 + 4 * jq) * 4);
            float a_t[4], r_t[4], b_t[4], k_t[4], Wv[4];
#pragma unroll
            for (int e = 0; e < 4; ++e) { const float W = __builtin_amdgcn_exp2f(cum[e]), Wm1 = __builtin_amdgcn_exp2f(cm1[e]), iW = __builtin_amdgcn_exp2f(-cum[e]); const float kk = kkv[e] * invn;
                a_t[e] = -kk * Wm1; r_t[e] = xr[e] * W; b_t[e] = kk * aa[e] * iW; k_t[e] = kmod[e] * iW; Wv[e] = W; }
            *(LAS f32x4*)(L + O_ATF + (t * 64 + 4 * jq) * 4) = (f32x4){a_t[0], a_t[1], a_t[2], a_t[3]};
            *(LAS u32x2*)(L + O_AT + (t * 72 + 4 * jq) * 2) = (u32x2){cvtpk(a_t[0], a_t[1]), cvtpk(a_t[2], a_t[3])};
            *(LAS u32x2*)(L + O_RT + (t * 72 + 4 * jq) * 2) = (u32x2){cvtpk(r_t[0], r_t[1]), cvtpk(r_t[2], r_t[3])};
            const unsigned b01 = cvtpk(b_t[0], b_t[1]), b23 = cvtpk(b_t[2], b_t[3]), k01 = cvtpk(k_t[0], k_t[1]), k23 = cvtpk(k_t[2], k_t[3]), v01 = cvtpk(xv[0], xv[1]), v23 = cvtpk(xv[2], xv[3]);
            *(LAS u32x2*)(L + O_BT + (t * 72 + 4 * jq) * 2) = (u32x2){b01, b23};
            *(LAS u32x2*)(L + O_KT + (t * 72 + 4 * jq) * 2) = (u32x2){k01, k23};
            *(LAS u32x2*)(L + O_VB + buf * 4608 + (t * 72 + 4 * jq) * 2) = (u32x2){v01, v23};
            if ((t & 15) == 15) *(LAS f32x4*)(L + O_WL + (q * 64 + 4 * jq) * 4) = (f32x4){Wv[0], Wv[1], Wv[2], Wv[3]};
        }
        lds_barrier();
        }
        for (int rp2 = 0; rp2 < (RK2_REP == 2 ? 3 : 1); ++rp2) {
        {
            const int q = wave >> 2, tile = wave & 3;
            const int ao = (tile & 2) ? O_RT : O_AT, bo = (tile & 1) ? O_KT : O_BT;
            f32x4 acc = (f32x4){0.f, 0.f, 0.f, 0.f};
            if (PASS == 1 || tile < 2)
#pragma unroll
            for (int s = 0; s < 2; ++s) { const bf16x8 av = *(const LAS bf16x8*)(L + ao + ((16 * q + fr) * 72 + 32 * s + 8 * fq) * 2), bv = *(const LAS bf16x8*)(L + bo + ((16 * q + fr) * 72 + 32 * s + 8 * fq) * 2);
                acc = RK_MFMA(av, bv, acc); }
#pragma unroll
            for (int r = 0; r < 4; ++r) { const int t = 4 * fq + r; const bool keep = (tile & 2) ? (fr <= t) : (fr < t); const float v = keep ? acc[r] : 0.f;
                if (tile == 0) ((LAS float*)(L + O_NM))[q * 256 + fr * 16 + t] = v;
                else if (tile == 1) ((LAS float*)(L + O_AAK))[q * 256 + t * 16 + fr] = v;
                else if (tile == 2) ((LAS bf16*)(L + O_ARB))[q * 256 + t * 16 + fr] = (bf16)f2bf(v);
                else ((LAS bf16*)(L + O_ARK))[q * 256 + t * 16 + fr] = (bf16)f2bf(v); }
        }
        if (wave < 3 && ch + 1 < SEGLEN / T) { RK2_S1(0); if (ch + 2 < SEGLEN / T && (RK2_REP != 2 || rp2 == 2)) RK2_PREFETCH(0, tseg0 + (ch + 2) * T); }
        lds_barrier();
        }
        for (int rp3 = 0; rp3 < (RK2_REP == 3 ? 3 : 1); ++rp3) {
        if (wave < 2) {
            const int q = wave, j = lane; const LAS float* NT = (const LAS float*)(L + O_NM) + q * 256;
            float X[16];
#pragma unroll
            for (int t = 0; t < 16; ++t) X[t] = ((const LAS float*)(L + O_ATF))[(16 * q + t) * 64 + j];
#pragma unroll
            for (int s = 0; s < 15; ++s) {
#pragma unroll
                for (int t4 = (s + 1) / 4; t4 < 4; ++t4) { const f32x4 n4 = *(const LAS f32x4*)(NT + s * 16 + 4 * t4);
#pragma unroll
                    for (int e = 0; e < 4; ++e) if (4 * t4 + e > s) X[4 * t4 + e] += n4[e] * X[s]; }
            }
#pragma unroll
            for (int t = 0; t < 16; ++t) ((LAS bf16*)(L + O_AH))[(16 * q + t) * 72 + j] = (bf16)f2bf(X[t]);
        } else if (wave == 2) {
            const int q = (lane >> 4) & 1, sc = lane & 15; const LAS float* NT = (const LAS float*)(L + O_NM) + q * 256; const LAS float* Ak = (const LAS float*)(L + O_AAK) + q * 256;
            float X[16];
#pragma unroll
            for (int t = 0; t < 16; ++t) X[t] = Ak[t * 16 + sc];
#pragma unroll
            for (int s = 0; s < 15; ++s) {
#pragma unroll
                for (int t4 = (s + 1) / 4; t4 < 4; ++t4) { const f32x4 n4 = *(const LAS f32x4*)(NT + s * 16 + 4 * t4);
#pragma unroll
                    for (int e = 0; e < 4; ++e) if (4 * t4 + e > s) X[4 * t4 + e] += n4[e] * X[s]; }
            }
            if (lane < 32) {
#pragma unroll
                for (int t = 0; t < 16; ++t) ((LAS bf16*)(L + O_AKH))[q * 256 + t * 16 + sc] = (bf16)f2bf(X[t]); }
        } else if (wave >= 4 && ch + 1 < SEGLEN / T) {
            RK2_S2W(ch + 1);
        }
        if (wave >= 3 && ch + 1 < SEGLEN / T) { RK2_S1(0); if (ch + 2 < SEGLEN / T && (RK2_REP != 3 || rp3 == 2)) RK2_PREFETCH(0, tseg0 + (ch + 2) * T); }
        lds_barrier();
        }
        if (wave >= 4) {
            if (PASS == 1 && ch > 0) { const int t2 = tid - 256; RK2_S7(ch - 1, t2 >> 4, t2 & 15); RK2_S7(ch - 1, 16 + (t2 >> 4), t2 & 15); }
            if (ch + 1 < SEGLEN / T) { RK2_S2A(ch + 1); if (PASS == 1) RK2_S2G(ch + 1); }
        }
        if (wave < 4 || PASS == 0) {
            const bool qpart = wave < 4;
#pragma unroll
            for (int q = 0; q < 2; ++q) {
                bf16x8 Sf[2];
#pragma unroll
                for (int s = 0; s < 2; ++s) Sf[s] = __builtin_bit_cast(bf16x8, (u32x4){cvtpk(Sreg[2 * s][0], Sreg[2 * s][1]), cvtpk(Sreg[2 * s][2], Sreg[2 * s][3]), cvtpk(Sreg[2 * s + 1][0], Sreg[2 * s + 1][1]), cvtpk(Sreg[2 * s + 1][2], Sreg[2 * s + 1][3])});
                const int rowA = (16 * q + fr) * 72;
                f32x4 U = (f32x4){0.f, 0.f, 0.f, 0.f};
#pragma unroll
                for (int s = 0; s < 2; ++s) { const bf16x8 af = mk8(*(const LAS u32x2*)(L + O_AH + (rowA + 32 * s + 4 * fq) * 2), *(const LAS u32x2*)(L + O_AH + (rowA + 32 * s + 16 + 4 * fq) * 2)); U = RK_MFMA(af, Sf[s], U); }
                u32x2 vv = {0u, 0u};
                if (qpart) { vv = tr4(L + O_VB + buf * 4608, 16 * q, i0, fr, fq);
                    const bf16x8 akf = mk8(*(const LAS u32x2*)(L + O_AKH + (q * 256 + fr * 16 + 4 * fq) * 2), (u32x2){0u, 0u}); U = RK_MFMA(akf, mk8(vv, (u32x2){0u, 0u}), U); }
                const bf16x8 UV = mk8((u32x2){cvtpk(U[0], U[1]), cvtpk(U[2], U[3])}, vv);
                if (PASS == 1) {
                    f32x4 Y = (f32x4){0.f, 0.f, 0.f, 0.f};
#pragma unroll
                    for (int s = 0; s < 2; ++s) { const bf16x8 rf = mk8(*(const LAS u32x2*)(L + O_RT + (rowA + 32 * s + 4 * fq) * 2), *(const LAS u32x2*)(L + O_RT + (rowA + 32 * s + 16 + 4 * fq) * 2)); Y = RK_MFMA(rf, Sf[s], Y); }
                    const bf16x8 abf = mk8(*(const LAS u32x2*)(L + O_ARB + (q * 256 + fr * 16 + 4 * fq) * 2), *(const LAS u32x2*)(L + O_ARK + (q * 256 + fr * 16 + 4 * fq) * 2)); Y = RK_MFMA(abf, UV, Y);
#pragma unroll
                    for (int r = 0; r < 4; ++r) ((LAS float*)(L + O_YB + buf * 8192))[(16 * q + 4 * fq + r) * 64 + i0 + fr] = Y[r];
                }
#pragma unroll
                for (int jt = 0; jt < 4; ++jt) {
                    const bf16x8 bkf = mk8(tr4(L + O_BT, 16 * q, 16 * jt, fr, fq), tr4(L + O_KT, 16 * q, 16 * jt, fr, fq));
                    Sreg[jt] = RK_MFMA(bkf, UV, Sreg[jt]);
                    const f32x4 wl = *(const LAS f32x4*)(L + O_WL + (q * 64 + 16 * jt + 4 * fq) * 4);
                    Sreg[jt] = Sreg[jt] * wl;
                }
            }
        }
        lds_barrier();
    }
    if (PASS == 1) { RK2_LANE(); RK2_S7(SEGLEN / T - 1, tid >> 4, tid & 15); }
    if (PASS == 0) {
        RK2_LANE();
        unsigned char* mp = (unsigned char*)(SEGPQ + (size_t)itm * 8192);
        LAS float* Pt = (LAS float*)L;
        if (wave < 4) {
#pragma unroll
            for (int jt = 0; jt < 4; ++jt) *(f32x4*)(mp + ((wave * 4 + jt) * 64 + lane) * 16) = Sreg[jt];
        } else {
#pragma unroll
            for (int jt = 0; jt < 4; ++jt)
#pragma unroll
                for (int r = 0; r < 4; ++r) Pt[(16 * jt + 4 * fq + r) * 65 + i0 + fr] = Sreg[jt][r];
        }
        lds_barrier();
        {
            const int jt = wave >> 1, s = wave & 1; const LAS float* pr = Pt + (16 * jt + fr) * 65 + 32 * s + 4 * fq;
            float p[8];
#pragma unroll
            for (int e = 0; e < 4; ++e) { p[e] = pr[e]; p[4 + e] = pr[16 + e]; }
            unsigned hi[4], lo[4];
#pragma unroll
            for (int e = 0; e < 4; ++e) { hi[e] = cvtpk(p[2 * e], p[2 * e + 1]); lo[e] = cvtpk(p[2 * e] - bf2f(hi[e] & 0xffffu), p[2 * e + 1] - bf2f(hi[e] >> 16)); }
            *(u32x4*)(mp + 16384 + ((jt * 2 + s) * 64 + lane) * 16) = (u32x4){hi[0], hi[1], hi[2], hi[3]};
            *(u32x4*)(mp + 24576 + ((jt * 2 + s) * 64 + lane) * 16) = (u32x4){lo[0], lo[1], lo[2], lo[3]};
        }
    }
    lds_barrier();
#undef RK2_TASK
#undef RK2_SRC
#undef RK2_PREFETCH
#undef RK2_S1
#undef RK2_S2W
#undef RK2_S2A
#undef RK2_S2G
#undef RK2_S7
}
#undef RK_MFMA
#undef RK2_LANE
}

struct LruP { const float *cw, *cb, *wa, *ba, *wx, *bx, *lam; };
__device__ __forceinline__ float gelu_tanh_(float x) { const float u = 0.7978845608028654f * (x + 0.044715f * x * x * x); return 0.5f * x * (1.f + tanhf(u)); }
__device__ __forceinline__ void lru_naive_item(Frame& F, unsigned char* ws, const LruP& P, int b, int blk) {
    LAS float* L = (LAS float*)F.lds;
    LAS float* Lxc = L;
    LAS float* Lwa = L + 4096;
    LAS float* Lwx = L + 8192;
    LAS float* Laa = L + 12288;
    LAS float* Lbb = L + 16384;
    const bf16* ZBX = (const bf16*)(ws + Z_BX); bf16* ZBY = (bf16*)(ws + Z_BY);
    const int tid = F.tid;
    for (int idx = tid; idx < 4096; idx += NTHR) { Lwa[idx] = P.wa[blk * 4096 + idx]; Lwx[idx] = P.wx[blk * 4096 + idx]; }
    float hcar = 0.f;
    for (int tile = 0; tile < SEQ / 64; ++tile) {
        const int t0 = tile * 64;
        __syncthreads();
        for (int idx = tid; idx < 4096; idx += NTHR) {
            const int tt = idx >> 6, c = idx & 63, ch = blk * 64 + c, t = t0 + tt;
            float s = P.cb[ch];
#pragma unroll
            for (int i = 0; i < 4; ++i) { const int ts = t - 3 + i; if (ts >= 0) s += P.cw[i * 512 + ch] * bf2f(ZBX[((size_t)b * SEQ + ts) * 512 + ch]); }
            Lxc[idx] = s;
        }
        __syncthreads();
        for (int idx = tid; idx < 4096; idx += NTHR) {
            const int tt = idx >> 6, j = idx & 63, ch = blk * 64 + j;
            float sa = P.ba[ch], sx = P.bx[ch];
            for (int i = 0; i < 64; ++i) { const float xv = Lxc[tt * 64 + i]; sa += xv * Lwa[i * 64 + j]; sx += xv * Lwx[i * 64 + j]; }
            const float ga = sigmoidf_(sa), gx = sigmoidf_(sx);
            const float log_a = -8.0f * ga * softplusf_(-P.lam[ch]);
            const float a = expf(log_a); float mult = sqrtf(fmaxf(-expm1f(2.f * log_a), 0.f));
            if (t0 + tt == 0) mult = 1.f;
            Laa[idx] = a; Lbb[idx] = Lxc[idx] * gx * mult;
        }
        __syncthreads();
        if (tid < 64) {
            const int ch = blk * 64 + tid;
            for (int tt = 0; tt < 64; ++tt) {
                hcar = Laa[tt * 64 + tid] * hcar + Lbb[tt * 64 + tid];
                const size_t off = ((size_t)b * SEQ + t0 + tt) * 512 + ch;
                ZBY[off] = (bf16)f2bf(hcar * gelu_tanh_(bf2f(ZBY[off])));
            }
        }
    }
    __syncthreads();
}

__device__ __forceinline__ int t5_bucket(int d) {
    if (d < 16) return d;
    int v = 16 + (int)(logf((float)d / 16.f) / logf(128.f) * 16.f);
    return v > 31 ? 31 : v;
}
__device__ __forceinline__ void attn_naive(Frame& F, unsigned char* ws, const float* relb, const float* qg, const float* kg, int worker, int nworkers) {
    LAS float* Lbias = (LAS float*)F.lds;
    for (int idx = F.tid; idx < 12 * 129; idx += NTHR) { const int hd = idx / 129, rel = idx % 129, g = hd >> 2; const int dil = g == 0 ? 1 : (g == 1 ? 4 : 16);
        Lbias[idx] = relb[t5_bucket(rel * dil) * 12 + hd]; }
    __syncthreads();
    bf16* AQ = (bf16*)(ws + A_Q); const bf16* AK = (const bf16*)(ws + A_K); const bf16* AV = (const bf16*)(ws + A_V); float* LSE = (float*)(ws + WS_LSE);
    for (long it2 = (long)worker * NTHR + F.tid; it2 < (long)M * 24; it2 += (long)nworkers * NTHR) {
        const long it = it2 >> 1; const int half = (int)(it2 & 1);
        const int m = (int)(it / 12), hd = (int)(it % 12), g = hd >> 2; const int dil = g == 0 ? 1 : (g == 1 ? 4 : 16);
        const int t = m % SEQ;
        float q[32]; float s2 = 0.f;
        const unsigned* qp = (const unsigned*)(AQ + (size_t)m * 768 + hd * 64 + half * 32);
#pragma unroll
        for (int j = 0; j < 16; ++j) { const unsigned u = qp[j]; q[2 * j] = bf2f(u & 0xffffu); q[2 * j + 1] = bf2f(u >> 16); s2 += q[2 * j] * q[2 * j] + q[2 * j + 1] * q[2 * j + 1]; }
        s2 += shfl_xor_l(s2, 1, F.lane);
        const float qs = (1.f / sqrtf(s2 * (1.f / 64.f) + RMS_EPS)) * 0.125f;
#pragma unroll
        for (int j = 0; j < 32; ++j) q[j] = q[j] * qs * qg[half * 32 + j] * kg[half * 32 + j];
        float o[32];
#pragma unroll
        for (int j = 0; j < 32; ++j) o[j] = 0.f;
        float mx = -1e30f, l = 0.f;
        for (int rel = 0; rel <= 128; ++rel) {
            const int tk = t - rel * dil; if (tk < 0) break;
            const size_t mk = (size_t)(m - rel * dil);
            const unsigned* kp = (const unsigned*)(AK + mk * 768 + hd * 64 + half * 32);
            float dot = 0.f, k2 = 0.f;
#pragma unroll
            for (int j = 0; j < 16; ++j) { const unsigned u = kp[j]; const float k0 = bf2f(u & 0xffffu), k1 = bf2f(u >> 16); dot += q[2 * j] * k0 + q[2 * j + 1] * k1; k2 += k0 * k0 + k1 * k1; }
            dot += shfl_xor_l(dot, 1, F.lane); k2 += shfl_xor_l(k2, 1, F.lane);
            const float logit = dot * (1.f / sqrtf(k2 * (1.f / 64.f) + RMS_EPS)) + Lbias[hd * 129 + rel];
            const float mn = fmaxf(mx, logit); const float sc = __expf(mx - mn), p = __expf(logit - mn);
            l = l * sc + p; mx = mn;
            const unsigned* vp = (const unsigned*)(AV + mk * 768 + hd * 64 + half * 32);
#pragma unroll
            for (int j = 0; j < 16; ++j) { const unsigned u = vp[j]; o[2 * j] = o[2 * j] * sc + p * bf2f(u & 0xffffu); o[2 * j + 1] = o[2 * j + 1] * sc + p * bf2f(u >> 16); }
        }
        const float il = 1.f / l;
        unsigned* op = (unsigned*)(AQ + (size_t)m * 768 + hd * 64 + half * 32);
#pragma unroll
        for (int j = 0; j < 16; ++j) op[j] = f2bf(o[2 * j] * il) | (f2bf(o[2 * j + 1] * il) << 16);
        if (half == 0) LSE[(size_t)m * 12 + hd] = mx + logf(l);
    }
}
namespace at {
typedef short bf16x8 __attribute__((ext_vector_type(8)));
typedef float f32x4 __attribute__((ext_vector_type(4)));
typedef unsigned u32x4 __attribute__((ext_vector_type(4)));
typedef unsigned u32x2 __attribute__((ext_vector_type(2)));
constexpr int O_KL = 0, O_VT = 36864, O_LB = O_VT + 33792, O_QKG = O_LB + 9216, O_END = O_QKG + 256;
#define AT_MFMA(a, b, c) __builtin_amdgcn_mfma_f32_16x16x32_bf16((a), (b), (c), 0, 0, 0)
__device__ __forceinline__ unsigned cvtpk(float lo, float hi) { return pg8::cvt_pk_bf16(lo, hi); }
__device__ __forceinline__ bf16x8 mk8(u32x2 lo, u32x2 hi) { u32x4 v = {lo.x, lo.y, hi.x, hi.y}; return __builtin_bit_cast(bf16x8, v); }
__device__ __forceinline__ float shx(float v, int o, int lane) { return __builtin_bit_cast(float, __builtin_amdgcn_ds_bpermute((lane ^ o) << 2, __builtin_bit_cast(int, v))); }

__device__ __forceinline__ void bias_table(Frame& F, const float* relb, const float* qg, const float* kg) {
    LAS float* Lb = (LAS float*)(F.lds + O_LB);
    if (F.tid < 64) ((LAS float*)(F.lds + O_QKG))[F.tid] = qg[F.tid] * kg[F.tid] * (0.125f * 1.4426950408889634f);
    for (int idx = F.tid; idx < 12 * 192; idx += NTHR) { const int hd = idx / 192, rel = idx - hd * 192 - 32, g = hd >> 2; const int dil = g == 0 ? 1 : (g == 1 ? 4 : 16);
        Lb[idx] = (rel >= 0 && rel <= 128) ? relb[t5_bucket(rel * dil) * 12 + hd] * 1.4426950408889634f : -1e30f; }
    lds_barrier();
}
struct Raw { u32x4 kv[4], v0[2], v1[2], q0, q1; };
struct Idx { int b, hd, dil, r, n; };
__device__ __forceinline__ Idx decode(int it) { Idx x; const int g = it >> 9, rem = it & 511; x.b = rem >> 8; const int hh = (rem >> 6) & 3, rn = rem & 63;
    x.dil = g == 0 ? 1 : (g == 1 ? 4 : 16); const int nb = 64 / x.dil; x.r = rn / nb; x.n = rn - x.r * nb; x.hd = g * 4 + hh; return x; }
__device__ __forceinline__ void load_raw(Raw& R, const unsigned char* ws, const Idx& x, int tid, int wave, int fr, int fq) {
    const bf16* AQ = (const bf16*)(ws + A_Q); const bf16* AK = (const bf16*)(ws + A_K); const bf16* AV = (const bf16*)(ws + A_V);
    const size_t mb = (size_t)x.b * SEQ;
    { const int key = tid >> 1, half = tid & 1; const int u = (x.n - 1) * 128 + key;
#pragma unroll
      for (int e = 0; e < 4; ++e) R.kv[e] = (u32x4){0u, 0u, 0u, 0u};
      if (u >= 0) { const u32x4* kp = (const u32x4*)(AK + (mb + (size_t)u * x.dil + x.r) * 768 + x.hd * 64 + half * 32);
#pragma unroll
        for (int e = 0; e < 4; ++e) R.kv[e] = kp[e]; } }
    { const int kp = tid >> 2, dq = tid & 3; const int u0 = (x.n - 1) * 128 + 2 * kp;
      R.v0[0] = R.v0[1] = R.v1[0] = R.v1[1] = (u32x4){0u, 0u, 0u, 0u};
      if (u0 >= 0) { const u32x4* p0 = (const u32x4*)(AV + (mb + (size_t)u0 * x.dil + x.r) * 768 + x.hd * 64 + dq * 16); const u32x4* p1 = (const u32x4*)(AV + (mb + (size_t)(u0 + 1) * x.dil + x.r) * 768 + x.hd * 64 + dq * 16);
        R.v0[0] = p0[0]; R.v0[1] = p0[1]; R.v1[0] = p1[0]; R.v1[1] = p1[1]; } }
    { const int qi = 16 * wave + fr; const size_t mq = mb + (size_t)(x.n * 128 + qi) * x.dil + x.r;
      R.q0 = *(const u32x4*)(AQ + mq * 768 + x.hd * 64 + 8 * fq); R.q1 = *(const u32x4*)(AQ + mq * 768 + x.hd * 64 + 32 + 8 * fq); }
}
__device__ __forceinline__ void run(Frame& F0, unsigned char* ws, const float* qg, const float* kg, int first, int stride, int nitems) {
    LAS unsigned char* L = F0.lds; const int wave = F0.wave;
    bf16* AQ = (bf16*)(ws + A_Q); float* LSE = (float*)(ws + WS_LSE);
    Raw R;
    { int ln; asm volatile("v_mbcnt_lo_u32_b32 %0, -1, 0\n\tv_mbcnt_hi_u32_b32 %0, -1, %0" : "=v"(ln));
      if (first < nitems) { const Idx x0 = decode(first); load_raw(R, ws, x0, wave * 64 + ln, wave, ln & 15, ln >> 4); } }
#pragma unroll 1
    for (int it = first; it < nitems; it += stride) {
        int lane_c; asm volatile("v_mbcnt_lo_u32_b32 %0, -1, 0\n\tv_mbcnt_hi_u32_b32 %0, -1, %0" : "=v"(lane_c));
        const int lane = lane_c, tid = wave * 64 + lane, fr = lane & 15, fq = lane >> 4;
        const Idx x = decode(it); const int n = x.n, hd = x.hd;
        const size_t mb = (size_t)x.b * SEQ;
        {
            const int key = tid >> 1, half = tid & 1;
            float s2 = 0.f;
#pragma unroll
            for (int e = 0; e < 4; ++e)
#pragma unroll
                for (int c = 0; c < 4; ++c) { const float a0 = bf2f(R.kv[e][c] & 0xffffu), a1 = bf2f(R.kv[e][c] >> 16); s2 += a0 * a0 + a1 * a1; }
            s2 += shx(s2, 1, lane);
            const float rs = __builtin_amdgcn_rsqf(s2 * (1.f / 64.f) + RMS_EPS);
#pragma unroll
            for (int e = 0; e < 4; ++e) { u32x4 o;
#pragma unroll
                for (int c = 0; c < 4; ++c) o[c] = cvtpk(bf2f(R.kv[e][c] & 0xffffu) * rs, bf2f(R.kv[e][c] >> 16) * rs);
                *(LAS u32x4*)(L + O_KL + (key * 72 + half * 32 + e * 8) * 2) = o; }
        }
        {
            const int kp = tid >> 2, dq = tid & 3;
#pragma unroll
            for (int e = 0; e < 2; ++e)
#pragma unroll
                for (int c = 0; c < 4; ++c) { const int d = dq * 16 + e * 8 + c * 2; const unsigned a = R.v0[e][c], bq = R.v1[e][c];
                    *(LAS unsigned*)(L + O_VT + (d * 264 + 2 * kp) * 2) = (a & 0xffffu) | (bq << 16);
                    *(LAS unsigned*)(L + O_VT + ((d + 1) * 264 + 2 * kp) * 2) = (a >> 16) | (bq & 0xffff0000u); }
        }
        const int qi = 16 * wave + fr; const size_t mq = mb + (size_t)(n * 128 + qi) * x.dil + x.r;
        bf16x8 qf[2];
        {
            const u32x4 q0 = R.q0, q1 = R.q1;
            float s2 = 0.f;
#pragma unroll
            for (int c = 0; c < 4; ++c) { const float a0 = bf2f(q0[c] & 0xffffu), a1 = bf2f(q0[c] >> 16), b0 = bf2f(q1[c] & 0xffffu), b1 = bf2f(q1[c] >> 16); s2 += (a0 * a0 + a1 * a1) + (b0 * b0 + b1 * b1); }
            s2 += shx(s2, 16, lane); s2 += shx(s2, 32, lane);
            const float rs = __builtin_amdgcn_rsqf(s2 * (1.f / 64.f) + RMS_EPS);
            const LAS float* qk = (const LAS float*)(L + O_QKG) + 8 * fq;
            const f32x4 g0 = *(const LAS f32x4*)qk, g1 = *(const LAS f32x4*)(qk + 4), g2 = *(const LAS f32x4*)(qk + 32), g3 = *(const LAS f32x4*)(qk + 36);
            u32x4 o0, o1;
#pragma unroll
            for (int c = 0; c < 4; ++c) { const float ga = c < 2 ? g0[2 * c] : g1[2 * c - 4], gb = c < 2 ? g0[2 * c + 1] : g1[2 * c - 3], gc = c < 2 ? g2[2 * c] : g3[2 * c - 4], gd = c < 2 ? g2[2 * c + 1] : g3[2 * c - 3];
                o0[c] = cvtpk(bf2f(q0[c] & 0xffffu) * rs * ga, bf2f(q0[c] >> 16) * rs * gb);
                o1[c] = cvtpk(bf2f(q1[c] & 0xffffu) * rs * gc, bf2f(q1[c] >> 16) * rs * gd); }
            qf[0] = __builtin_bit_cast(bf16x8, o0); qf[1] = __builtin_bit_cast(bf16x8, o1);
        }
        lds_barrier();
        if (it + stride < nitems) { const Idx xn = decode(it + stride); load_raw(R, ws, xn, tid, wave, fr, fq); }
        const int kt0 = wave & ~1;
        f32x4 sc[10];
#pragma unroll
        for (int j = 0; j < 10; ++j) { sc[j] = (f32x4){0.f, 0.f, 0.f, 0.f};
#pragma unroll
            for (int s = 0; s < 2; ++s) { const bf16x8 kf = *(const LAS bf16x8*)(L + O_KL + (((kt0 + j) * 16 + fr) * 72 + 32 * s + 8 * fq) * 2); sc[j] = AT_MFMA(kf, qf[s], sc[j]); } }
        const LAS float* Lb = (const LAS float*)(L + O_LB) + hd * 192 + (qi + 160 - kt0 * 16 - 4 * fq);
        float mx = -1e30f;
#pragma unroll
        for (int j = 0; j < 10; ++j)
#pragma unroll
            for (int rr = 0; rr < 4; ++rr) sc[j][rr] += Lb[-(16 * j + rr)];
        if (n == 0) {
#pragma unroll
            for (int j = 0; j < 10; ++j)
#pragma unroll
                for (int rr = 0; rr < 4; ++rr) if ((kt0 + j) * 16 + 4 * fq + rr < 128) sc[j][rr] = -1e30f; }
#pragma unroll
        for (int j = 0; j < 10; ++j)
#pragma unroll
            for (int rr = 0; rr < 4; ++rr) mx = fmaxf(mx, sc[j][rr]);
        mx = fmaxf(mx, shx(mx, 16, lane)); mx = fmaxf(mx, shx(mx, 32, lane));
        float l = 0.f;
#pragma unroll
        for (int j = 0; j < 10; ++j)
#pragma unroll
            for (int rr = 0; rr < 4; ++rr) { const float p = __builtin_amdgcn_exp2f(sc[j][rr] - mx); sc[j][rr] = p; l += p; }
        l += shx(l, 16, lane); l += shx(l, 32, lane);
        f32x4 oc[4];
#pragma unroll
        for (int dt = 0; dt < 4; ++dt) oc[dt] = (f32x4){0.f, 0.f, 0.f, 0.f};
#pragma unroll
        for (int s = 0; s < 5; ++s) {
            const bf16x8 pf = mk8((u32x2){cvtpk(sc[2 * s][0], sc[2 * s][1]), cvtpk(sc[2 * s][2], sc[2 * s][3])}, (u32x2){cvtpk(sc[2 * s + 1][0], sc[2 * s + 1][1]), cvtpk(sc[2 * s + 1][2], sc[2 * s + 1][3])});
            const int key0 = (kt0 + 2 * s) * 16 + 4 * fq;
#pragma unroll
            for (int dt = 0; dt < 4; ++dt) { const bf16x8 vf = mk8(*(const LAS u32x2*)(L + O_VT + ((16 * dt + fr) * 264 + key0) * 2), *(const LAS u32x2*)(L + O_VT + ((16 * dt + fr) * 264 + key0 + 16) * 2)); oc[dt] = AT_MFMA(vf, pf, oc[dt]); }
        }
        const float il = __builtin_amdgcn_rcpf(l);
#pragma unroll
        for (int dt = 0; dt < 4; ++dt) *(u32x2*)(AQ + mq * 768 + hd * 64 + 16 * dt + 4 * fq) = (u32x2){cvtpk(oc[dt][0] * il, oc[dt][1] * il), cvtpk(oc[dt][2] * il, oc[dt][3] * il)};
        if (fq == 0) LSE[mq * 12 + hd] = (mx + __builtin_amdgcn_logf(l)) * 0.6931471805599453f;
        lds_barrier();
    }
}
#undef AT_MFMA
}

namespace lr {
typedef short bf16x8 __attribute__((ext_vector_type(8)));
typedef float f32x4 __attribute__((ext_vector_type(4)));
typedef float f32x2 __attribute__((ext_vector_type(2)));
typedef unsigned u32x4 __attribute__((ext_vector_type(4)));
constexpr int O_WAT = 0, O_WXT = 9216, O_XCF = 18432, O_XCB = O_XCF + 16384, O_AF = O_XCB + 9216, O_BF = O_AF + 16384, O_VEC = O_BF + 16384, O_FOLD = O_VEC + 2048, O_HC = O_FOLD + 4096, O_END = O_HC + 256;
constexpr int V_CW = 0, V_CB = 256, V_BA = 320, V_BX = 384, V_SPL = 448;
__device__ __forceinline__ float gelu_fast(float x) { const float u = 0.7978845608028654f * (x + 0.044715f * x * x * x); return x * (1.f - __builtin_amdgcn_rcpf(1.f + __expf(2.f * u))); }
#define LR_MFMA(a, b, c) __builtin_amdgcn_mfma_f32_16x16x32_bf16((a), (b), (c), 0, 0, 0)
template <int PASS>
__device__ __forceinline__ void item(Frame& F, unsigned char* ws, const LruP& P, int b, int blk, int tg) {
    LAS unsigned char* L = F.lds;
    const int wave = F.wave;
    LAS float* VEC = (LAS float*)(L + O_VEC);
    const bf16* ZBX = (const bf16*)(ws + Z_BX); bf16* ZBY = (bf16*)(ws + Z_BY);
    f32x2* AGG = (f32x2*)(ws + WS_LRUAGG);
    {
        const int tid = F.tid, j = tid & 63, ig = tid >> 6;
        float va[8], vx[8];
#pragma unroll
        for (int e = 0; e < 8; ++e) { va[e] = P.wa[blk * 4096 + (ig * 8 + e) * 64 + j]; vx[e] = P.wx[blk * 4096 + (ig * 8 + e) * 64 + j]; }
        *(LAS u32x4*)(L + O_WAT + (j * 72 + ig * 8) * 2) = (u32x4){pg8::cvt_pk_bf16(va[0], va[1]), pg8::cvt_pk_bf16(va[2], va[3]), pg8::cvt_pk_bf16(va[4], va[5]), pg8::cvt_pk_bf16(va[6], va[7])};
        *(LAS u32x4*)(L + O_WXT + (j * 72 + ig * 8) * 2) = (u32x4){pg8::cvt_pk_bf16(vx[0], vx[1]), pg8::cvt_pk_bf16(vx[2], vx[3]), pg8::cvt_pk_bf16(vx[4], vx[5]), pg8::cvt_pk_bf16(vx[6], vx[7])};
        if (tid < 64) { const int ch = blk * 64 + tid;
#pragma unroll
            for (int i = 0; i < 4; ++i) VEC[V_CW + i * 64 + tid] = P.cw[i * 512 + ch];
            VEC[V_CB + tid] = P.cb[ch]; VEC[V_BA + tid] = P.ba[ch]; VEC[V_BX + tid] = P.bx[ch]; VEC[V_SPL + tid] = softplusf_(-P.lam[ch]); }
    }
    float hcar = 0.f;
    if (PASS == 1) {
        const int c = F.lane; float A = 1.f, B = 0.f;
        f32x2 abv[15];
#pragma unroll
        for (int k = 0; k < 15; ++k) { abv[k] = (f32x2){1.f, 0.f}; if (k < tg) abv[k] = AGG[((size_t)b * 128 + wave * tg + k) * 512 + blk * 64 + c]; }
#pragma unroll
        for (int k = 0; k < 15; ++k) { B = abv[k].x * B + abv[k].y; A = abv[k].x * A; }
        ((LAS f32x2*)(L + O_FOLD))[wave * 64 + c] = (f32x2){A, B};
        lds_barrier();
        if (wave == 0) {
#pragma unroll
            for (int w = 0; w < 8; ++w) { const f32x2 ab = ((LAS f32x2*)(L + O_FOLD))[w * 64 + c]; hcar = ab.x * hcar + ab.y; } }
    }
    if (wave == 0) ((LAS float*)(L + O_HC))[F.lane] = hcar;
    u32x4 xq[4], yq = {0u, 0u, 0u, 0u};
#define LR_LOAD(TILE, TID) do { const int tt_ = (TID) >> 3, c8_ = ((TID) & 7) * 8, t0_ = (TILE) * 64; \
        _Pragma("unroll") for (int i = 0; i < 4; ++i) { const int ts = t0_ + tt_ - 3 + i; xq[i] = (u32x4){0u, 0u, 0u, 0u}; if (ts >= 0) xq[i] = *(const u32x4*)(ZBX + ((size_t)b * SEQ + ts) * 512 + blk * 64 + c8_); } \
        if (PASS == 1) yq = *(const u32x4*)(ZBY + ((size_t)b * SEQ + t0_ + tt_) * 512 + blk * 64 + c8_); } while (0)
    { int ln; asm volatile("v_mbcnt_lo_u32_b32 %0, -1, 0\n\tv_mbcnt_hi_u32_b32 %0, -1, %0" : "=v"(ln)); LR_LOAD(tg * 8, wave * 64 + ln); }
    lds_barrier();
#pragma unroll 1
    for (int tl = 0; tl < 8; ++tl) {
        int lane_c; asm volatile("v_mbcnt_lo_u32_b32 %0, -1, 0\n\tv_mbcnt_hi_u32_b32 %0, -1, %0" : "=v"(lane_c));
        const int lane = lane_c, tid = wave * 64 + lane, fr = lane & 15, fq = lane >> 4;
        const int tile = tg * 8 + tl, t0 = tile * 64; const size_t m0 = (size_t)b * SEQ + t0;
        const u32x4 yv = yq;
        {
            const int tt = tid >> 3, c8 = (tid & 7) * 8; float acc[8];
#pragma unroll
            for (int e = 0; e < 8; ++e) acc[e] = VEC[V_CB + c8 + e];
#pragma unroll
            for (int i = 0; i < 4; ++i) { const u32x4 xv = xq[i];
#pragma unroll
                    for (int c = 0; c < 4; ++c) { acc[2 * c] += VEC[V_CW + i * 64 + c8 + 2 * c] * bf2f(xv[c] & 0xffffu); acc[2 * c + 1] += VEC[V_CW + i * 64 + c8 + 2 * c + 1] * bf2f(xv[c] >> 16); } }
            if (tl + 1 < 8) LR_LOAD(tile + 1, tid);
            *(LAS f32x4*)(L + O_XCF + (tt * 64 + c8) * 4) = (f32x4){acc[0], acc[1], acc[2], acc[3]}; *(LAS f32x4*)(L + O_XCF + (tt * 64 + c8 + 4) * 4) = (f32x4){acc[4], acc[5], acc[6], acc[7]};
            *(LAS u32x4*)(L + O_XCB + (tt * 72 + c8) * 2) = (u32x4){pg8::cvt_pk_bf16(acc[0], acc[1]), pg8::cvt_pk_bf16(acc[2], acc[3]), pg8::cvt_pk_bf16(acc[4], acc[5]), pg8::cvt_pk_bf16(acc[6], acc[7])};
        }
        lds_barrier();
        {
            const int nt = wave & 3, mh = wave >> 2, jn = 16 * nt + fr;
            f32x4 ga[2], gx[2];
#pragma unroll
            for (int mm = 0; mm < 2; ++mm) { ga[mm] = (f32x4){0.f, 0.f, 0.f, 0.f}; gx[mm] = ga[mm]; }
#pragma unroll
            for (int s = 0; s < 2; ++s) { const bf16x8 wa = *(const LAS bf16x8*)(L + O_WAT + (jn * 72 + 32 * s + 8 * fq) * 2), wx = *(const LAS bf16x8*)(L + O_WXT + (jn * 72 + 32 * s + 8 * fq) * 2);
#pragma unroll
                for (int mm = 0; mm < 2; ++mm) { const bf16x8 xa = *(const LAS bf16x8*)(L + O_XCB + ((16 * (2 * mh + mm) + fr) * 72 + 32 * s + 8 * fq) * 2); ga[mm] = LR_MFMA(xa, wa, ga[mm]); gx[mm] = LR_MFMA(xa, wx, gx[mm]); } }
            const float ba = VEC[V_BA + jn], bx = VEC[V_BX + jn], spl = VEC[V_SPL + jn];
#pragma unroll
            for (int mm = 0; mm < 2; ++mm)
#pragma unroll
                for (int r = 0; r < 4; ++r) { const int tt = 16 * (2 * mh + mm) + 4 * fq + r;
                    const float xc = ((LAS float*)(L + O_XCF))[tt * 64 + jn];
                    const float g_a = __builtin_amdgcn_rcpf(1.f + __expf(-(ga[mm][r] + ba))), g_x = __builtin_amdgcn_rcpf(1.f + __expf(-(gx[mm][r] + bx)));
                    const float log_a = -8.0f * g_a * spl; const float a = __expf(log_a); float mult = __builtin_amdgcn_sqrtf(fmaxf(1.f - a * a, 0.f));
                    if (t0 + tt == 0) mult = 1.f;
                    ((LAS float*)(L + O_AF))[tt * 64 + jn] = a; ((LAS float*)(L + O_BF))[tt * 64 + jn] = xc * g_x * mult; }
        }
        lds_barrier();
        {
            float al[8], hl[8]; float A = 1.f, B = 0.f;
#pragma unroll
            for (int k = 0; k < 8; ++k) { const int tt = 8 * wave + k; const float a = ((LAS float*)(L + O_AF))[tt * 64 + lane]; B = a * B + ((LAS float*)(L + O_BF))[tt * 64 + lane]; A *= a; al[k] = A; hl[k] = B; }
            ((LAS f32x2*)(L + O_FOLD))[wave * 64 + lane] = (f32x2){A, B};
            lds_barrier();
            float hin = ((LAS float*)(L + O_HC))[lane];
            float At = 1.f;
#pragma unroll
            for (int w = 0; w < 8; ++w) { const f32x2 ab = ((LAS f32x2*)(L + O_FOLD))[w * 64 + lane]; if (w < wave) hin = ab.x * hin + ab.y; At *= ab.x; }
            if (PASS == 0) {
                if (wave == 7) { const float Bt = al[7] * hin + hl[7];
                    AGG[((size_t)b * 128 + tile) * 512 + blk * 64 + lane] = (f32x2){At, Bt}; }
            } else {
#pragma unroll
                for (int k = 0; k < 8; ++k) ((LAS float*)(L + O_BF))[(8 * wave + k) * 64 + lane] = al[k] * hin + hl[k];
                if (wave == 7) hcar = al[7] * hin + hl[7];
            }
        }
        lds_barrier();
        if (PASS == 1 && wave == 7) ((LAS float*)(L + O_HC))[lane] = hcar;
        if (PASS == 1) {
            const int tt = tid >> 3, c8 = (tid & 7) * 8; bf16* yp = ZBY + (m0 + tt) * 512 + blk * 64 + c8;
            const f32x4 h0 = *(const LAS f32x4*)(L + O_BF + (tt * 64 + c8) * 4), h1 = *(const LAS f32x4*)(L + O_BF + (tt * 64 + c8 + 4) * 4);
            u32x4 o;
#pragma unroll
            for (int c = 0; c < 4; ++c) { const float hA = c < 2 ? h0[2 * c] : h1[2 * c - 4], hB = c < 2 ? h0[2 * c + 1] : h1[2 * c - 3];
                o[c] = pg8::cvt_pk_bf16(hA * gelu_fast(bf2f(yv[c] & 0xffffu)), hB * gelu_fast(bf2f(yv[c] >> 16))); }
            *(u32x4*)yp = o;
            lds_barrier();
        }
    }
}
#undef LR_MFMA
#undef LR_LOAD
}

__device__ __forceinline__ void phase_combine(Frame& F, unsigned char* ws) {
    typedef unsigned u32x4c __attribute__((ext_vector_type(4)));
    const bf16* AQ = (const bf16*)(ws + A_Q); const float* LSE = (const float*)(ws + WS_LSE); bf16* OC = (bf16*)(ws + WS_OC);
    const int stride = F.G * NTHR;
    for (int it0 = F.vcu * NTHR + F.tid; it0 < M * 32; it0 += 4 * stride) {
        float l0[4], l1[4], l2[4]; u32x4c a0[4], a1[4], a2[4];
#pragma unroll
        for (int u = 0; u < 4; ++u) { const int it = it0 + u * stride; if (it < M * 32) { const int m = it >> 5, c8 = (it & 31) * 8, hh = c8 >> 6;
            l0[u] = LSE[(size_t)m * 12 + hh]; l1[u] = LSE[(size_t)m * 12 + 4 + hh]; l2[u] = LSE[(size_t)m * 12 + 8 + hh];
            a0[u] = *(const u32x4c*)(AQ + (size_t)m * 768 + c8); a1[u] = *(const u32x4c*)(AQ + (size_t)m * 768 + 256 + c8); a2[u] = *(const u32x4c*)(AQ + (size_t)m * 768 + 512 + c8); } }
#pragma unroll
        for (int u = 0; u < 4; ++u) { const int it = it0 + u * stride; if (it < M * 32) { const int m = it >> 5, c8 = (it & 31) * 8;
            const float mx = fmaxf(l0[u], fmaxf(l1[u], l2[u])); float e0 = __expf(l0[u] - mx), e1 = __expf(l1[u] - mx), e2 = __expf(l2[u] - mx); const float inv = 1.f / (e0 + e1 + e2);
            e0 *= inv; e1 *= inv; e2 *= inv;
            u32x4c o;
#pragma unroll
            for (int c = 0; c < 4; ++c) o[c] = pg8::cvt_pk_bf16(e0 * bf2f(a0[u][c] & 0xffffu) + e1 * bf2f(a1[u][c] & 0xffffu) + e2 * bf2f(a2[u][c] & 0xffffu), e0 * bf2f(a0[u][c] >> 16) + e1 * bf2f(a1[u][c] >> 16) + e2 * bf2f(a2[u][c] >> 16));
            *(u32x4c*)(OC + (size_t)m * 256 + c8) = o; } }
    }
}

constexpr int LDS_BYTES = 163840, LDSCTL_OFF = LDS_BYTES - 512, MISC_OFF = LDSCTL_OFF + 64;
constexpr int PH_PER_LAYER = 10, NPHASES = DEPTH * PH_PER_LAYER;

template <int PH>
__global__ void __launch_bounds__(NTHR, 2) fwd_kernel(Args args) {
    extern __shared__ __attribute__((aligned(16))) unsigned char lds[];
    Frame F0;
    F0.lds = (LAS unsigned char*)lds;
    F0.tid = 0; F0.lane = 0; F0.wave = __builtin_amdgcn_readfirstlane((int)threadIdx.x >> 6);
    F0.bid = blockIdx.x; F0.G = gridDim.x; { const int bx = blockIdx.x; F0.vcu = (F0.G % 8 == 0) ? (bx % 8) * (F0.G / 8) + bx / 8 : bx; }
    unsigned char* ws = args.ws;
    volatile LAS unsigned* MISC = (volatile LAS unsigned*)(F0.lds + MISC_OFF);
    for (int u = threadIdx.x; u < (LDS_BYTES - LDSCTL_OFF) / 4; u += NTHR) ((LAS unsigned*)(F0.lds + LDSCTL_OFF))[u] = 0u;
    __syncthreads();
    XcdBarrier bar; bar.bar = (unsigned*)(ws + WS_CTL) + CW_BAR; bar.x = 0; bar.st = nullptr;
    if (MK_ONE_LAUNCH) bar = xcd_barrier_post((unsigned*)(ws + WS_CTL) + CW_BAR, MISC + 8);
    const int lo = args.ph_lo, hi = args.ph_hi;
#define IN(k) ((PH < 0 || PH == ((k) % PH_PER_LAYER)) && lo <= (k) && (k) < hi)
#define SEAM(k) do { if (MK_ONE_LAUNCH && IN(k) && IN((k) + 1)) { for (int rb_ = 0; rb_ < REP_BAR; ++rb_) xcd_barrier(bar); } } while (0)

#define PHASE(k) if constexpr (PH < 0 || PH == (k)) if (IN(pb + (k)))
#define PHASE_BEGIN Frame F = phase_frame(F0); unsigned char* ws = launder(args.ws); float* outp = launder(args.out); (void)outp; float* ssb = (float*)(ws + WS_CTL + WS_SS); (void)ssb;
#pragma unroll 1
    for (int l = 0; l < DEPTH; ++l) {
        const int pb = l * PH_PER_LAYER;
        const float* xin = (l == 0) ? args.in[I_X] : args.out;
        if (l == 0) { PHASE(0) { PHASE_BEGIN phase_x2bf(F, launder(args.in[I_X]), (bf16*)(ws + WS_XB), ssb); for (int i = F.vcu * NTHR + F.tid; i < 3 * M; i += F.G * NTHR) ssb[M + i] = 0.f;     convert_wb1(F, args, 0, ws); } SEAM(pb + 0); }
        PHASE(1) { { PHASE_BEGIN rk::lora_inputs<0>(F, ws, launder(args.in[I_MU] + l * 1824), launder((const float*)ssb + (size_t)(2 * l) * M)); __syncthreads(); }
          PHASE_BEGIN pg8::Gemm g{(const bf16*)(ws + WS_XB), (const bf16*)(ws + WS_WMIX), M, 5120, D}; pg8::EpiMixMF E{ws, (const LAS float*)(F.lds + 131072)};
            for (int rep = 0; rep < REP_MIX; ++rep) { Frame Fr = phase_frame(F0); pg8::RstdOrder S; S.init(M, 5120, Fr.G, Fr.bid); S.ss = ssb + (size_t)(2 * l) * M; S.tab = (LAS float*)(Fr.lds + 131072); S.tid = Fr.tid;
                pg8::gemm_phase<pg8::EpiMixMF, pg8::RstdOrder, true, true, true>(Fr.lds, g, S, E, Fr.tid); } } SEAM(pb + 1);
        PHASE(2) { PHASE_BEGIN
            RwkvP P{args.in[I_MU] + l * 1824, args.in[I_W0] + l * 512, args.in[I_WUP] + l * 64 * 512, args.in[I_A0] + l * 512, args.in[I_AUP] + l * 64 * 512, args.in[I_GUP] + l * 160 * 512,
                    args.in[I_KK] + l * 512, args.in[I_KA] + l * 512, args.in[I_RK] + l * 512, args.in[I_LNG] + l * 512, args.in[I_LNB] + l * 512};
            LruP PL{args.in[I_CW] + l * 4 * 512, args.in[I_CB] + l * 512, args.in[I_LWA] + l * 8 * 4096, args.in[I_LBA] + l * 512, args.in[I_LWX] + l * 8 * 4096, args.in[I_LBX] + l * 512, args.in[I_LAM] + l * 512};
            { Frame Fi = phase_frame(F); rk::lora_inputs<1>(Fi, launder(ws), launder(P.mu), launder((const float*)ssb + (size_t)(2 * l) * M)); }
            xcd_barrier(bar);
            for (int rep = 0; rep < REP_RWKV; ++rep) for (int it = F.vcu; it < 256; it += F.G) { Frame Fi = phase_frame(F); rk2::item<0>(Fi, launder(ws), P, it >> 7, (it >> 4) & 7, it & 15); }
            for (int rep = 0; rep < REP_LRUA; ++rep) for (int it = F.vcu; it < 256; it += F.G) { Frame Fi = phase_frame(F); lr::item<0>(Fi, launder(ws), PL, it >> 7, (it >> 4) & 7, it & 15); }
            { Frame Fi = phase_frame(F); at::bias_table(Fi, launder(args.in[I_RELB]), launder(args.in[I_QG] + l * 64), launder(args.in[I_KG] + l * 64)); }
            { Frame Fi = phase_frame(F); at::run(Fi, launder(ws), launder(args.in[I_QG] + l * 64), launder(args.in[I_KG] + l * 64), Fi.vcu, Fi.G, 1536); }
        } SEAM(pb + 2);
        PHASE(3) { PHASE_BEGIN
            { RwkvP P{args.in[I_MU] + l * 1824, args.in[I_W0] + l * 512, args.in[I_WUP] + l * 64 * 512, args.in[I_A0] + l * 512, args.in[I_AUP] + l * 64 * 512, args.in[I_GUP] + l * 160 * 512,
                    args.in[I_KK] + l * 512, args.in[I_KA] + l * 512, args.in[I_RK] + l * 512, args.in[I_LNG] + l * 512, args.in[I_LNB] + l * 512};
              for (int rep = 0; rep < REP_RWKV; ++rep) for (int it = F.vcu; it < 256; it += F.G) { Frame Fi = phase_frame(F); rk2::item<1>(Fi, launder(ws), P, it >> 7, (it >> 4) & 7, it & 15); } }
            { LruP PL{args.in[I_CW] + l * 4 * 512, args.in[I_CB] + l * 512, args.in[I_LWA] + l * 8 * 4096, args.in[I_LBA] + l * 512, args.in[I_LWX] + l * 8 * 4096, args.in[I_LBX] + l * 512, args.in[I_LAM] + l * 512};
              for (int it = F.vcu; it < 256; it += F.G) { Frame Fi = phase_frame(F); lr::item<1>(Fi, launder(ws), PL, it >> 7, (it >> 4) & 7, it & 15); } }
            phase_combine(F, ws); } SEAM(pb + 3);
        PHASE(5) { for (int rep = 0; rep < (REP_PH == 5 ? 2 : 1); ++rep) {
            Frame Fa = phase_frame(F0); unsigned char* wsa = launder(args.ws); pg8::StaticOrder S; S.init(M, D, Fa.G, Fa.bid); pg8::Unit u;
            if (S.next(0, u)) {
                pg8::MergeDisp Dp{(const char*)(wsa + WS_XB), (const char*)(wsa + WS_WG), (const char*)wsa, (const char*)(wsa + WS_PA),
                                  (bf16*)(wsa + WS_GSCR), (bf16*)(wsa + WS_MERGED), (const float*)(wsa + WS_CTL + WS_SS) + (size_t)(2 * l) * M, (LAS float*)(Fa.lds + 131072), Fa.tid};
                pg8::gemm_seq<pg8::MergeDisp>(Fa.lds, Dp, 6, u.pm, u.pn, Fa.tid); }
        } } SEAM(pb + 5);
        PHASE(6) { { PHASE_BEGIN convert_wb2(F, args, l, ws); __syncthreads(); }
            { PHASE_BEGIN pg8::Gemm g{(const bf16*)(ws + WS_MERGED), (const bf16*)(ws + WS_WOUT), M, D, D}; pg8::StaticOrder S; S.init(M, D, F.G, F.bid); pg8::EpiResH E{nullptr, (const bf16*)(ws + WS_XB), (bf16*)(ws + WS_XB), nullptr, ssb + (size_t)(2 * l + 1) * M};
              if (REP_PH == 6) { pg8::EpiResH Ed = E; Ed.dry = true; Frame Fr = phase_frame(F0); pg8::gemm_phase<pg8::EpiResH, pg8::StaticOrder, true, true>(Fr.lds, g, S, Ed, Fr.tid); }
              { Frame Fr = phase_frame(F0); pg8::gemm_phase<pg8::EpiResH, pg8::StaticOrder, true, true>(Fr.lds, g, S, E, Fr.tid); } } } SEAM(pb + 6);
        PHASE(8) { if (l + 1 < DEPTH) { PHASE_BEGIN convert_wb1(F, args, l + 1, ws); __syncthreads(); }
            { PHASE_BEGIN pg8::Gemm g{(const bf16*)(ws + WS_XB), (const bf16*)(ws + WS_WUP), M, FF, D}; pg8::EpiActMF<2> E{(bf16*)(ws + WS_HID), FF, (const LAS float*)(F.lds + 131072)};
              for (int rep = 0; rep < (REP_PH == 8 ? 2 : 1); ++rep) { Frame Fr = phase_frame(F0); pg8::RstdOrder S; S.init(M, FF, Fr.G, Fr.bid); S.ss = ssb + (size_t)(2 * l + 1) * M; S.tab = (LAS float*)(Fr.lds + 131072); S.tid = Fr.tid;
                pg8::gemm_phase<pg8::EpiActMF<2>, pg8::RstdOrder, true, true, true>(Fr.lds, g, S, E, Fr.tid); } } } SEAM(pb + 8);
        PHASE(9) { PHASE_BEGIN pg8::Gemm g{(const bf16*)(ws + WS_HID), (const bf16*)(ws + WS_WDOWN), M, D, FF}; pg8::StaticOrder S; S.init(M, D, F.G, F.bid);
            pg8::EpiResH E{nullptr, (const bf16*)(ws + WS_XB), (l + 1 < DEPTH) ? (bf16*)(ws + WS_XB) : nullptr, (l + 1 < DEPTH) ? nullptr : outp, (l + 1 < DEPTH) ? ssb + (size_t)(2 * l + 2) * M : nullptr};
            if (REP_PH == 9) { pg8::EpiResH Ed = E; Ed.dry = true; Frame Fr = phase_frame(F0); pg8::gemm_phase<pg8::EpiResH, pg8::StaticOrder, true, true>(Fr.lds, g, S, Ed, Fr.tid); }
            { Frame Fr = phase_frame(F0); pg8::gemm_phase<pg8::EpiResH, pg8::StaticOrder, true, true>(Fr.lds, g, S, E, Fr.tid); } }
        if (l + 1 < DEPTH) SEAM(pb + 9);
    }
#undef PHASE
#undef PHASE_BEGIN
// ... 40 lines not shown
```

Measured before the change: 1.807 ms.

## Batch loads ahead of use with sched barriers and simplify grid barrier release

```diff
diff --git a/kernel.hip b/kernel.hip
--- a/kernel.hip
+++ b/kernel.hip
@@ -103,7 +103,7 @@
 #define XB_XSUB(j)  (1280 + 64 * (j))
 #define XB_XGEN(j)  (2304 + 64 * (j))
 #define XB_TOP      3328
-#define XB_TOPGEN   3392
+#define XB_TOPGEN   (3392 + 8192)
 #define XCD_BAR_WORDS 3456
 #define XB_SPIN_CAP (1u << 22)
 constexpr int CW_BAR = 4096;
@@ -123,8 +123,31 @@
     unsigned sum, cnt, mine, sp = 0u;
     for (;;) {
         sum = 0u; cnt = 0u; mine = 0u;
-#pragma unroll
-        for (unsigned j = 0; j < 16; ++j) { const unsigned c = xb_ld(&bar[XB_XCNT(j)]); sum += c; cnt += (c > 0u) ? 1u : 0u; mine = (j == x) ? c : mine; }
+        unsigned cj[16];
+        { const unsigned* cb_ = &bar[XB_XCNT(0)]; const unsigned zo_ = 0u;
+          static_assert(XB_XCNT(1) - XB_XCNT(0) == 64, "counter spacing");
+          asm volatile(
+                     "s_nop 7\n\t"
+                     "global_load_dword %0, %16, %17 sc1\n\t"
+                     "global_load_dword %1, %16, %17 offset:256 sc1\n\t"
+                     "global_load_dword %2, %16, %17 offset:512 sc1\n\t"
+                     "global_load_dword %3, %16, %17 offset:768 sc1\n\t"
+                     "global_load_dword %4, %16, %17 offset:1024 sc1\n\t"
+                     "global_load_dword %5, %16, %17 offset:1280 sc1\n\t"
+                     "global_load_dword %6, %16, %17 offset:1536 sc1\n\t"
+                     "global_load_dword %7, %16, %17 offset:1792 sc1\n\t"
+                     "global_load_dword %8, %16, %17 offset:2048 sc1\n\t"
+                     "global_load_dword %9, %16, %17 offset:2304 sc1\n\t"
+                     "global_load_dword %10, %16, %17 offset:2560 sc1\n\t"
+                     "global_load_dword %11, %16, %17 offset:2816 sc1\n\t"
+                     "global_load_dword %12, %16, %17 offset:3072 sc1\n\t"
+                     "global_load_dword %13, %16, %17 offset:3328 sc1\n\t"
+                     "global_load_dword %14, %16, %17 offset:3584 sc1\n\t"
+                     "global_load_dword %15, %16, %17 offset:3840 sc1\n\t"
+                     "s_waitcnt vmcnt(0)"
+                     : "=&v"(cj[0]), "=&v"(cj[1]), "=&v"(cj[2]), "=&v"(cj[3]), "=&v"(cj[4]), "=&v"(cj[5]), "=&v"(cj[6]), "=&v"(cj[7]), "=&v"(cj[8]), "=&v"(cj[9]), "=&v"(cj[10]), "=&v"(cj[11]), "=&v"(cj[12]), "=&v"(cj[13]), "=&v"(cj[14]), "=&v"(cj[15]) : "v"(zo_), "s"(cb_) : "memory"); }
+#pragma unroll
+        for (unsigned j = 0; j < 16; ++j) { const unsigned c = cj[j]; sum += c; cnt += (c > 0u) ? 1u : 0u; mine = (j == x) ? c : mine; }
         if (sum == G) break;
         __builtin_amdgcn_s_sleep(1);
         if ((++sp & 255u) == 0u) { if (xb_ld(&bar[XB_TMO])) break; if (sp > XB_SPIN_CAP) { atomicAdd(&bar[XB_TMO], 1u); break; } }
@@ -149,10 +172,8 @@
             if (og + 1u == (tg + 1u) * nx) xb_add(&bar[XB_TOPGEN], 1u);
             else XB_SPIN(xb_ld(&bar[XB_TOPGEN]) == tg, bar);
             __builtin_amdgcn_fence(__ATOMIC_ACQUIRE, "agent");
-            xb_add(&bar[XB_XGEN(b.x)], 1u);
-            asm volatile("s_waitcnt vmcnt(0)" ::: "memory");
         } else {
-            XB_SPIN(xb_ld(&bar[XB_XGEN(b.x)]) == gen, bar);
+            XB_SPIN(xb_ld(&bar[XB_TOPGEN]) == gen, bar);
             __builtin_amdgcn_fence(__ATOMIC_ACQUIRE, "agent");
             asm volatile("s_waitcnt vmcnt(0)" ::: "memory");
         }
@@ -227,10 +248,16 @@
         else              { boff = A_V;  ld = 768; colt = (pn - 17) * 256; lim = 768; }
         bf16_t* base = (bf16_t*)(ws + boff);
         const int row0 = u.pm * BM + wr * 64 + fr, col0 = colt + wc * 32 + 8 * fq;
+        float rsv[2][4];
 #pragma unroll
         for (int ai = 0; ai < 2; ++ai)
 #pragma unroll
-            for (int m = 0; m < 4; ++m) { const unsigned roff = (unsigned)(((row0 + ai * HALF + m * 16) * ld + col0) * 2); const float rs = rt[u.par * 256 + wr * 64 + fr + ai * HALF + m * 16];
+            for (int m = 0; m < 4; ++m) rsv[ai][m] = rt[u.par * 256 + wr * 64 + fr + ai * HALF + m * 16];
+        __builtin_amdgcn_sched_barrier(0);
+#pragma unroll
+        for (int ai = 0; ai < 2; ++ai)
+#pragma unroll
+            for (int m = 0; m < 4; ++m) { const unsigned roff = (unsigned)(((row0 + ai * HALF + m * 16) * ld + col0) * 2); const float rs = rsv[ai][m];
 #pragma unroll
                 for (int bj = 0; bj < 2; ++bj) if (col0 + bj * HALF < lim) st16_wt(base, roff + bj * HALF * 2, pack8(acc[ai][bj][m][0] * rs, acc[ai][bj][m][1] * rs)); }
     }
@@ -240,10 +267,16 @@
     bf16_t* O; int ldc; const PG8_LAS float* rt;
     __device__ __forceinline__ void operator()(const f32x4 (&acc)[2][2][4][2], const Unit& u, int wr, int wc, int fr, int fq) const {
         const int row0 = u.pm * BM + wr * 64 + fr, col0 = u.pn * BM + wc * 32 + 8 * fq;
+        float rsv[2][4];
 #pragma unroll
         for (int ai = 0; ai < 2; ++ai)
 #pragma unroll
-            for (int m = 0; m < 4; ++m) { bf16_t* rowp = O + (size_t)(row0 + ai * HALF + m * 16) * ldc + col0; const float rs = rt[u.par * 256 + wr * 64 + fr + ai * HALF + m * 16] * (ACT == 1 ? -1.4426950408889634f : 1.f);
+            for (int m = 0; m < 4; ++m) rsv[ai][m] = rt[u.par * 256 + wr * 64 + fr + ai * HALF + m * 16];
+        __builtin_amdgcn_sched_barrier(0);
+#pragma unroll
+        for (int ai = 0; ai < 2; ++ai)
+#pragma unroll
+            for (int m = 0; m < 4; ++m) { bf16_t* rowp = O + (size_t)(row0 + ai * HALF + m * 16) * ldc + col0; const float rs = rsv[ai][m] * (ACT == 1 ? -1.4426950408889634f : 1.f);
 #pragma unroll
                 for (int bj = 0; bj < 2; ++bj) { f32x4 v0 = acc[ai][bj][m][0] * rs, v1 = acc[ai][bj][m][1] * rs;
 #pragma unroll
@@ -267,6 +300,7 @@
                 for (int bj = 0; bj < 2; ++bj) { const size_t r = (size_t)(row0 + ai * HALF + m * 16);
                     gv[m][bj] = *(const u32x4*)(gates + r * gld + goff + col0 + bj * HALF);
                     if (BR > 0) pv[m][bj] = *(const u32x4*)(O + r * 1024 + col0 + bj * HALF); }
+            __builtin_amdgcn_sched_barrier(0);
 #pragma unroll
             for (int m = 0; m < 4; ++m)
 #pragma unroll
@@ -309,26 +343,23 @@
         if (dry && acc[0][0][0][0][0] != 1.2345e30f) return;
         const int row0 = u.pm * BM + wr * 64 + fr, col0 = u.pn * BM + wc * 32 + 8 * fq, lane = fq * 16 + fr;
 #pragma unroll
-        for (int ai = 0; ai < 2; ++ai)
-#pragma unroll
-            for (int mp = 0; mp < 2; ++mp) {
-                f32x4 b0[2][2], b1[2][2];
-#pragma unroll
-                for (int mm = 0; mm < 2; ++mm)
-#pragma unroll
-                    for (int bj = 0; bj < 2; ++bj) { const size_t off = (size_t)(row0 + ai * HALF + (2 * mp + mm) * 16) * 1024 + col0 + bj * HALF;
-                        if (basef) { b0[mm][bj] = *(const f32x4*)(basef + off); b1[mm][bj] = *(const f32x4*)(basef + off + 4); }
-                        else { const u32x4 p = *(const u32x4*)(xbr + off); b0[mm][bj] = (f32x4){hfl(p.x), hfh(p.x), hfl(p.y), hfh(p.y)}; b1[mm][bj] = (f32x4){hfl(p.z), hfh(p.z), hfl(p.w), hfh(p.w)}; } }
-#pragma unroll
-                for (int mm = 0; mm < 2; ++mm) { const int m = 2 * mp + mm, row = row0 + ai * HALF + m * 16; float s = 0.f;
-#pragma unroll
-                    for (int bj = 0; bj < 2; ++bj) { const size_t off = (size_t)row * 1024 + col0 + bj * HALF;
-                        const f32x4 v0 = b0[mm][bj] + acc[ai][bj][m][0], v1 = b1[mm][bj] + acc[ai][bj][m][1];
-                        if (outf) { *(f32x4*)(outf + off) = v0; *(f32x4*)(outf + off + 4) = v1; }
-                        if (xbw) { *(u32x4*)(xbw + off) = pack8h(v0, v1); s += ((v0[0] * v0[0] + v0[1] * v0[1]) + (v0[2] * v0[2] + v0[3] * v0[3])) + ((v1[0] * v1[0] + v1[1] * v1[1]) + (v1[2] * v1[2] + v1[3] * v1[3])); } }
-                    if (ss) { s += __builtin_bit_cast(float, __builtin_amdgcn_ds_bpermute((lane ^ 16) << 2, __builtin_bit_cast(int, s))); s += __builtin_bit_cast(float, __builtin_amdgcn_ds_bpermute((lane ^ 32) << 2, __builtin_bit_cast(int, s)));
-                        if (fq == 0) atomicAdd(ss + row, s); } }
-                asm volatile("" ::: "memory"); }
+        for (int ai = 0; ai < 2; ++ai) {
+            u32x4 raw[4][2];
+#pragma unroll
+            for (int m = 0; m < 4; ++m)
+#pragma unroll
+                for (int bj = 0; bj < 2; ++bj) raw[m][bj] = *(const u32x4*)(xbr + (size_t)(row0 + ai * HALF + m * 16) * 1024 + col0 + bj * HALF);
+            __builtin_amdgcn_sched_barrier(0);
+#pragma unroll
+            for (int m = 0; m < 4; ++m) { const int row = row0 + ai * HALF + m * 16; float s = 0.f;
+#pragma unroll
+                for (int bj = 0; bj < 2; ++bj) { const size_t off = (size_t)row * 1024 + col0 + bj * HALF; const u32x4 p = raw[m][bj];
+                    const f32x4 v0 = (f32x4){hfl(p.x), hfh(p.x), hfl(p.y), hfh(p.y)} + acc[ai][bj][m][0], v1 = (f32x4){hfl(p.z), hfh(p.z), hfl(p.w), hfh(p.w)} + acc[ai][bj][m][1];
+                    if (outf) { *(f32x4*)(outf + off) = v0; *(f32x4*)(outf + off + 4) = v1; }
+                    if (xbw) { *(u32x4*)(xbw + off) = pack8h(v0, v1); s += ((v0[0] * v0[0] + v0[1] * v0[1]) + (v0[2] * v0[2] + v0[3] * v0[3])) + ((v1[0] * v1[0] + v1[1] * v1[1]) + (v1[2] * v1[2] + v1[3] * v1[3])); } }
+                if (ss) { s += __builtin_bit_cast(float, __builtin_amdgcn_ds_bpermute((lane ^ 16) << 2, __builtin_bit_cast(int, s))); s += __builtin_bit_cast(float, __builtin_amdgcn_ds_bpermute((lane ^ 32) << 2, __builtin_bit_cast(int, s)));
+                    if (fq == 0) atomicAdd(ss + row, s); } }
+            asm volatile("" ::: "memory"); }
     }
 };
 
@@ -592,14 +623,27 @@
 template <bool SCALE = false, bool F16 = false>
 __device__ __forceinline__ void transpose_item(const float* W, int ldw, int K, int nblk, bf16* WT, LAS float* scr, int item, int lane, const float* gk = nullptr) {
     const int kb = item / nblk, nb = item % nblk, k0 = 64 * kb, n0 = 32 * nb;
-#pragma unroll 8
-    for (int i = 0; i < 32; ++i) { const int kk = 2 * i + (lane >> 5); float w = W[(size_t)(k0 + kk) * ldw + n0 + (lane & 31)]; if (SCALE) w *= gk[k0 + kk]; scr[kk * 33 + (lane & 31)] = w; }
+#pragma unroll 1
+    for (int i0 = 0; i0 < 32; i0 += 8) {
+        float wv[8], gv[8];
+#pragma unroll
+        for (int j = 0; j < 8; ++j) { const int kk = 2 * (i0 + j) + (lane >> 5); wv[j] = W[(size_t)(k0 + kk) * ldw + n0 + (lane & 31)]; gv[j] = SCALE ? gk[k0 + kk] : 1.f; }
+        __builtin_amdgcn_sched_barrier(0);
+#pragma unroll
+        for (int j = 0; j < 8; ++j) { const int kk = 2 * (i0 + j) + (lane >> 5); scr[kk * 33 + (lane & 31)] = SCALE ? wv[j] * gv[j] : wv[j]; }
+    }
     LDS_WAIT(); asm volatile("" ::: "memory");
     const int c = lane & 7;
-#pragma unroll
-    for (int j = 0; j < 4; ++j) { const int n = (lane >> 3) + 8 * j; const LAS float* s = scr + (8 * c) * 33 + n;
-        v4u o; if (F16) { o.x = pg8::cvt_pk_f16(s[0 * 33], s[1 * 33]); o.y = pg8::cvt_pk_f16(s[2 * 33], s[3 * 33]); o.z = pg8::cvt_pk_f16(s[4 * 33], s[5 * 33]); o.w = pg8::cvt_pk_f16(s[6 * 33], s[7 * 33]); }
-        else { o.x = pk2(s[0 * 33], s[1 * 33]); o.y = pk2(s[2 * 33], s[3 * 33]); o.z = pk2(s[4 * 33], s[5 * 33]); o.w = pk2(s[6 * 33], s[7 * 33]); }
+    float tv[4][8];
+#pragma unroll
+    for (int j = 0; j < 4; ++j) { const int n = (lane >> 3) + 8 * j; const LAS float* s_ = scr + (8 * c) * 33 + n;
+#pragma unroll
+        for (int e = 0; e < 8; ++e) tv[j][e] = s_[e * 33]; }
+    __builtin_amdgcn_sched_barrier(0);
+#pragma unroll
+    for (int j = 0; j < 4; ++j) { const int n = (lane >> 3) + 8 * j; const float* s = tv[j];
+        v4u o; if (F16) { o.x = pg8::cvt_pk_f16(s[0], s[1]); o.y = pg8::cvt_pk_f16(s[2], s[3]); o.z = pg8::cvt_pk_f16(s[4], s[5]); o.w = pg8::cvt_pk_f16(s[6], s[7]); }
+        else { o.x = pk2(s[0], s[1]); o.y = pk2(s[2], s[3]); o.z = pk2(s[4], s[5]); o.w = pk2(s[6], s[7]); }
         *(v4u*)(WT + (size_t)(n0 + n) * K + k0 + 8 * c) = o; }
     LDS_WAIT(); asm volatile("" ::: "memory");
 }
@@ -951,6 +995,7 @@
         for (int u = 0; u < 3; ++u) { const int it = it0 + u * stride; cuv[u] = (u32x4){0u, 0u, 0u, 0u}; puv[u] = cuv[u];
             if (it < M * 24) { const int m = it / 24, p = it - m * 24; const int cc = p < 8 ? 8 * p : 128 + 8 * (p - 8);
                 cuv[u] = *(const u32x4*)(ZL + (size_t)m * 288 + cc); if ((m & (SEQ - 1)) != 0) puv[u] = *(const u32x4*)(ZL + (size_t)(m - 1) * 288 + cc); } }
+        __builtin_amdgcn_sched_barrier(0);
 #pragma unroll
         for (int u = 0; u < 3; ++u) { const int it = it0 + u * stride; if (it < M * 24) { const int m = it / 24, p = it - m * 24; const int cc = p < 8 ? 8 * p : 128 + 8 * (p - 8);
             const u32x4 cu = cuv[u], pu = puv[u];
@@ -1368,9 +1413,15 @@
     const int i0 = 16 * (wave & 3);
     {
         RK2_LANE();
-        if (tid < 64) { const int c = h * 64 + tid; VEC[V_W0 + tid] = P.w0[c]; VEC[V_A0 + tid] = P.a0[c]; VEC[V_KK + tid] = P.k_k[c]; VEC[V_KA + tid] = P.k_a[c]; VEC[V_RK + tid] = P.r_k[c];
-            VEC[V_LNG + tid] = P.ln_g[c]; VEC[V_LNB + tid] = P.ln_b[c]; VEC[V_MUR + tid] = P.mu[c]; VEC[V_MUR + 64 + tid] = P.mu[512 + c]; VEC[V_MUR + 128 + tid] = P.mu[1024 + c]; }
-        if (tid < 288) VEC[V_MUL + tid] = P.mu[1536 + tid];
+        {
+            float cv[10]; float ml = 0.f;
+            if (tid < 64) { const int c = h * 64 + tid; cv[0] = P.w0[c]; cv[1] = P.a0[c]; cv[2] = P.k_k[c]; cv[3] = P.k_a[c]; cv[4] = P.r_k[c]; cv[5] = P.ln_g[c]; cv[6] = P.ln_b[c]; cv[7] = P.mu[c]; cv[8] = P.mu[512 + c]; cv[9] = P.mu[1024 + c]; }
+            if (tid < 288) ml = P.mu[1536 + tid];
+            __builtin_amdgcn_sched_barrier(0);
+            if (tid < 64) { VEC[V_W0 + tid] = cv[0]; VEC[V_A0 + tid] = cv[1]; VEC[V_KK + tid] = cv[2]; VEC[V_KA + tid] = cv[3]; VEC[V_RK + tid] = cv[4];
+                VEC[V_LNG + tid] = cv[5]; VEC[V_LNB + tid] = cv[6]; VEC[V_MUR + tid] = cv[7]; VEC[V_MUR + 64 + tid] = cv[8]; VEC[V_MUR + 128 + tid] = cv[9]; }
+            if (tid < 288) VEC[V_MUL + tid] = ml;
+        }
 #pragma unroll
         for (int jt = 0; jt < 4; ++jt) Sreg[jt] = (f32x4){0.f, 0.f, 0.f, 0.f};
         if (PASS == 0) { if (wave >= 4) {
@@ -1399,12 +1450,17 @@
                         for (int e = 0; e < 4; ++e) { const float x0 = Sreg[2 * s + (e >> 1)][2 * (e & 1)], x1 = Sreg[2 * s + (e >> 1)][2 * (e & 1) + 1];
                             hi[e] = cvtpk(x0, x1); lo[e] = cvtpk(x0 - bf2f(hi[e] & 0xffffu), x1 - bf2f(hi[e] >> 16)); }
                         Sh[s] = __builtin_bit_cast(bf16x8, (u32x4){hi[0], hi[1], hi[2], hi[3]}); Sl[s] = __builtin_bit_cast(bf16x8, (u32x4){lo[0], lo[1], lo[2], lo[3]}); }
+                    f32x4 qv[4]; bf16x8 phv[4][2], plv[4][2];
+#pragma unroll
+                    for (int jt = 0; jt < 4; ++jt) { qv[jt] = *(const LAS f32x4*)(sl + ((wave * 4 + jt) * 64 + lane) * 16);
+#pragma unroll
+                        for (int s = 0; s < 2; ++s) { phv[jt][s] = *(const LAS bf16x8*)(sl + 16384 + ((jt * 2 + s) * 64 + lane) * 16); plv[jt][s] = *(const LAS bf16x8*)(sl + 24576 + ((jt * 2 + s) * 64 + lane) * 16); } }
+                    __builtin_amdgcn_sched_barrier(0);
 #pragma unroll
                     for (int jt = 0; jt < 4; ++jt) {
-                        f32x4 acc = *(const LAS f32x4*)(sl + ((wave * 4 + jt) * 64 + lane) * 16);
-#pragma unroll
-                        for (int s = 0; s < 2; ++s) { const bf16x8 ph = *(const LAS bf16x8*)(sl + 16384 + ((jt * 2 + s) * 64 + lane) * 16), pl = *(const LAS bf16x8*)(sl + 24576 + ((jt * 2 + s) * 64 + lane) * 16);
-                            acc = RK_MFMA(ph, Sh[s], acc); acc = RK_MFMA(ph, Sl[s], acc); acc = RK_MFMA(pl, Sh[s], acc); }
+                        f32x4 acc = qv[jt];
+#pragma unroll
+                        for (int s = 0; s < 2; ++s) { acc = RK_MFMA(phv[jt][s], Sh[s], acc); acc = RK_MFMA(phv[jt][s], Sl[s], acc); acc = RK_MFMA(plv[jt][s], Sh[s], acc); }
                         Sreg[jt] = acc;
                     }
                 }
@@ -1452,8 +1508,9 @@
                 if (cp < 40) *(LAS u32x4*)(L + O_TXW + (t * 72 + 8 * (cp - 32)) * 2) = pre[k][rr + 1]; else *(LAS u32x4*)(L + O_SG + (t * 168 + 8 * (cp - 40)) * 2) = pre[k][rr + 1]; } } } } while (0)
 #define RK2_S2W(cn) do { const int jn = 16 * (wave & 3) + fr; f32x4 aw[2]; \
         _Pragma("unroll") for (int mt = 0; mt < 2; ++mt) aw[mt] = (f32x4){0.f, 0.f, 0.f, 0.f}; \
-        _Pragma("unroll") for (int s = 0; s < 2; ++s) _Pragma("unroll") for (int mt = 0; mt < 2; ++mt) { \
-            const bf16x8 xw = *(const LAS bf16x8*)(L + O_TXW + ((16 * mt + fr) * 72 + 32 * s + 8 * fq) * 2); aw[mt] = RK_MFMA(xw, bw[s], aw[mt]); } \
+        { bf16x8 xwv[2][2]; _Pragma("unroll") for (int s = 0; s < 2; ++s) _Pragma("unroll") for (int mt = 0; mt < 2; ++mt) xwv[s][mt] = *(const LAS bf16x8*)(L + O_TXW + ((16 * mt + fr) * 72 + 32 * s + 8 * fq) * 2); \
+          __builtin_amdgcn_sched_barrier(0);     \
+          _Pragma("unroll") for (int s = 0; s < 2; ++s) _Pragma("unroll") for (int mt = 0; mt < 2; ++mt) aw[mt] = RK_MFMA(xwv[s][mt], bw[s], aw[mt]); } \
         const float w0 = VEC[V_W0 + jn]; \
         _Pragma("unroll") for (int mt = 0; mt < 2; ++mt) { float ldv[4]; \
             _Pragma("unroll") for (int r = 0; r < 4; ++r) ldv[r] = -0.8750387749145276f * __builtin_amdgcn_rcpf(1.f + __expf(-(aw[mt][r] + w0)));     \
@@ -1462,14 +1519,16 @@
             _Pragma("unroll") for (int r = 0; r < 4; ++r) ((LAS float*)(L + O_DEC))[(16 * mt + 4 * fq + r) * 64 + jn] = ldv[r] + excl; } } while (0)
 #define RK2_S2A(cn) do { const int jn = 16 * (wave & 3) + fr; f32x4 ai[2]; \
         _Pragma("unroll") for (int mt = 0; mt < 2; ++mt) ai[mt] = (f32x4){0.f, 0.f, 0.f, 0.f}; \
-        _Pragma("unroll") for (int s = 0; s < 2; ++s) _Pragma("unroll") for (int mt = 0; mt < 2; ++mt) { \
-            const bf16x8 xa = *(const LAS bf16x8*)(L + O_XA + ((16 * mt + fr) * 72 + 32 * s + 8 * fq) * 2); ai[mt] = RK_MFMA(xa, ba[s], ai[mt]); } \
+        { bf16x8 xav[2][2]; _Pragma("unroll") for (int s = 0; s < 2; ++s) _Pragma("unroll") for (int mt = 0; mt < 2; ++mt) xav[s][mt] = *(const LAS bf16x8*)(L + O_XA + ((16 * mt + fr) * 72 + 32 * s + 8 * fq) * 2); \
+          __builtin_amdgcn_sched_barrier(0); \
+          _Pragma("unroll") for (int s = 0; s < 2; ++s) _Pragma("unroll") for (int mt = 0; mt < 2; ++mt) ai[mt] = RK_MFMA(xav[s][mt], ba[s], ai[mt]); } \
         const float a0 = VEC[V_A0 + jn]; \
         _Pragma("unroll") for (int mt = 0; mt < 2; ++mt) _Pragma("unroll") for (int r = 0; r < 4; ++r) ((LAS float*)(L + O_AA))[(16 * mt + 4 * fq + r) * 64 + jn] = __builtin_amdgcn_rcpf(1.f + __expf(-(ai[mt][r] + a0))); } while (0)
 #define RK2_S2G(cn) do { const int jn = 16 * (wave & 3) + fr; f32x4 ag[2]; \
         _Pragma("unroll") for (int mt = 0; mt < 2; ++mt) ag[mt] = (f32x4){0.f, 0.f, 0.f, 0.f}; \
-        _Pragma("unroll") for (int s = 0; s < 5; ++s) _Pragma("unroll") for (int mt = 0; mt < 2; ++mt) { \
-            const bf16x8 xg = *(const LAS bf16x8*)(L + O_SG + ((16 * mt + fr) * 168 + 32 * s + 8 * fq) * 2); ag[mt] = RK_MFMA(xg, bg[s], ag[mt]); } \
+        { bf16x8 xgv[5][2]; _Pragma("unroll") for (int s = 0; s < 5; ++s) _Pragma("unroll") for (int mt = 0; mt < 2; ++mt) xgv[s][mt] = *(const LAS bf16x8*)(L + O_SG + ((16 * mt + fr) * 168 + 32 * s + 8 * fq) * 2); \
+          __builtin_amdgcn_sched_barrier(0); \
+          _Pragma("unroll") for (int s = 0; s < 5; ++s) _Pragma("unroll") for (int mt = 0; mt < 2; ++mt) ag[mt] = RK_MFMA(xgv[s][mt], bg[s], ag[mt]); } \
         _Pragma("unroll") for (int mt = 0; mt < 2; ++mt) _Pragma("unroll") for (int r = 0; r < 4; ++r) ((LAS float*)(L + O_GG + ((cn) % 3) * 8192))[(16 * mt + 4 * fq + r) * 64 + jn] = ag[mt][r]; } while (0)
 #define RK2_S7(cp_, t, iq) do { const int bufp = (cp_) & 1; \
         const f32x4 y = *(const LAS f32x4*)(L + O_YB + bufp * 8192 + ((t) * 64 + 4 * (iq)) * 4); float s1 = rk::row_sum16((y[0] + y[1]) + (y[2] + y[3])); \
@@ -1530,12 +1589,16 @@
 #pragma unroll
             for (int s = 0; s < 2; ++s) { const bf16x8 av = *(const LAS bf16x8*)(L + ao + ((16 * q + fr) * 72 + 32 * s + 8 * fq) * 2), bv = *(const LAS bf16x8*)(L + bo + ((16 * q + fr) * 72 + 32 * s + 8 * fq) * 2);
                 acc = RK_MFMA(av, bv, acc); }
-#pragma unroll
-            for (int r = 0; r < 4; ++r) { const int t = 4 * fq + r; const bool keep = (tile & 2) ? (fr <= t) : (fr < t); const float v = keep ? acc[r] : 0.f;
-                if (tile == 0) ((LAS float*)(L + O_NM))[q * 256 + fr * 16 + t] = v;
-                else if (tile == 1) ((LAS float*)(L + O_AAK))[q * 256 + t * 16 + fr] = v;
-                else if (tile == 2) ((LAS bf16*)(L + O_ARB))[q * 256 + t * 16 + fr] = (bf16)f2bf(v);
-                else ((LAS bf16*)(L + O_ARK))[q * 256 + t * 16 + fr] = (bf16)f2bf(v); }
+            float vv[4];
+#pragma unroll
+            for (int r = 0; r < 4; ++r) { const int t = 4 * fq + r; const bool keep = (tile & 2) ? (fr <= t) : (fr < t); vv[r] = keep ? acc[r] : 0.f; }
+            if (tile == 0) *(LAS f32x4*)((LAS float*)(L + O_NM) + q * 256 + fr * 16 + 4 * fq) = (f32x4){vv[0], vv[1], vv[2], vv[3]};
+            else if (tile == 1) {
+#pragma unroll
+                for (int r = 0; r < 4; ++r) ((LAS float*)(L + O_AAK))[q * 256 + (4 * fq + r) * 16 + fr] = vv[r]; }
+            else { LAS bf16* dst = (LAS bf16*)(L + (tile == 2 ? O_ARB : O_ARK)) + q * 256 + (4 * fq) * 16 + fr;
+                const unsigned p01 = cvtpk(vv[0], vv[1]), p23 = cvtpk(vv[2], vv[3]);
+                dst[0] = (bf16)(p01 & 0xffffu); dst[16] = (bf16)(p01 >> 16); dst[32] = (bf16)(p23 & 0xffffu); dst[48] = (bf16)(p23 >> 16); }
         }
         if (wave < 3 && ch + 1 < SEGLEN / T) { RK2_S1(0); if (ch + 2 < SEGLEN / T && (RK2_REP != 2 || rp2 == 2)) RK2_PREFETCH(0, tseg0 + (ch + 2) * T); }
         lds_barrier();
@@ -1554,7 +1617,8 @@
                     for (int e = 0; e < 4; ++e) if (4 * t4 + e > s) X[4 * t4 + e] += n4[e] * X[s]; }
             }
 #pragma unroll
-            for (int t = 0; t < 16; ++t) ((LAS bf16*)(L + O_AH))[(16 * q + t) * 72 + j] = (bf16)f2bf(X[t]);
+            for (int t = 0; t < 16; t += 2) { const unsigned pk = cvtpk(X[t], X[t + 1]);
+                ((LAS bf16*)(L + O_AH))[(16 * q + t) * 72 + j] = (bf16)(pk & 0xffffu); ((LAS bf16*)(L + O_AH))[(16 * q + t + 1) * 72 + j] = (bf16)(pk >> 16); }
         } else if (wave == 2) {
             const int q = (lane >> 4) & 1, sc = lane & 15; const LAS float* NT = (const LAS float*)(L + O_NM) + q * 256; const LAS float* Ak = (const LAS float*)(L + O_AAK) + q * 256;
             float X[16];
@@ -1569,48 +1633,54 @@
             }
             if (lane < 32) {
 #pragma unroll
-                for (int t = 0; t < 16; ++t) ((LAS bf16*)(L + O_AKH))[q * 256 + t * 16 + sc] = (bf16)f2bf(X[t]); }
-        } else if (wave >= 4 && ch + 1 < SEGLEN / T) {
+                for (int t = 0; t < 16; t += 2) { const unsigned pk = cvtpk(X[t], X[t + 1]);
+                    ((LAS bf16*)(L + O_AKH))[q * 256 + t * 16 + sc] = (bf16)(pk & 0xffffu); ((LAS bf16*)(L + O_AKH))[q * 256 + (t + 1) * 16 + sc] = (bf16)(pk >> 16); } }
+        } else if (PASS == 0 && wave >= 4 && ch + 1 < SEGLEN / T) {
             RK2_S2W(ch + 1);
         }
         if (wave >= 3 && ch + 1 < SEGLEN / T) { RK2_S1(0); if (ch + 2 < SEGLEN / T && (RK2_REP != 3 || rp3 == 2)) RK2_PREFETCH(0, tseg0 + (ch + 2) * T); }
         lds_barrier();
         }
         if (wave >= 4) {
-            if (PASS == 1 && ch > 0) { const int t2 = tid - 256; RK2_S7(ch - 1, t2 >> 4, t2 & 15); RK2_S7(ch - 1, 16 + (t2 >> 4), t2 & 15); }
-            if (ch + 1 < SEGLEN / T) { RK2_S2A(ch + 1); if (PASS == 1) RK2_S2G(ch + 1); }
+            if (ch + 1 < SEGLEN / T) { if (PASS == 1) RK2_S2W(ch + 1); RK2_S2A(ch + 1); if (PASS == 1) RK2_S2G(ch + 1); }
         }
         if (wave < 4 || PASS == 0) {
             const bool qpart = wave < 4;
+            u32x2 ahv[2][2][2], rtv[2][2][2], abv[2][2], akv[2], vvv[2], btv[2][4], ktv[2][4]; f32x4 wlv[2][4];
+#pragma unroll
+            for (int q = 0; q < 2; ++q) { const int rowA = (16 * q + fr) * 72;
+#pragma unroll
+                for (int s = 0; s < 2; ++s) { ahv[q][s][0] = *(const LAS u32x2*)(L + O_AH + (rowA + 32 * s + 4 * fq) * 2); ahv[q][s][1] = *(const LAS u32x2*)(L + O_AH + (rowA + 32 * s + 16 + 4 * fq) * 2);
+                    if (PASS == 1) { rtv[q][s][0] = *(const LAS u32x2*)(L + O_RT + (rowA + 32 * s + 4 * fq) * 2); rtv[q][s][1] = *(const LAS u32x2*)(L + O_RT + (rowA + 32 * s + 16 + 4 * fq) * 2); } }
+                vvv[q] = (u32x2){0u, 0u}; akv[q] = (u32x2){0u, 0u};
+                if (qpart) { vvv[q] = tr4(L + O_VB + buf * 4608, 16 * q, i0, fr, fq); akv[q] = *(const LAS u32x2*)(L + O_AKH + (q * 256 + fr * 16 + 4 * fq) * 2); }
+                if (PASS == 1) { abv[q][0] = *(const LAS u32x2*)(L + O_ARB + (q * 256 + fr * 16 + 4 * fq) * 2); abv[q][1] = *(const LAS u32x2*)(L + O_ARK + (q * 256 + fr * 16 + 4 * fq) * 2); }
+#pragma unroll
+                for (int jt = 0; jt < 4; ++jt) { btv[q][jt] = tr4(L + O_BT, 16 * q, 16 * jt, fr, fq); ktv[q][jt] = tr4(L + O_KT, 16 * q, 16 * jt, fr, fq); wlv[q][jt] = *(const LAS f32x4*)(L + O_WL + (q * 64 + 16 * jt + 4 * fq) * 4); } }
+            __builtin_amdgcn_sched_barrier(0);
 #pragma unroll
             for (int q = 0; q < 2; ++q) {
                 bf16x8 Sf[2];
 #pragma unroll
                 for (int s = 0; s < 2; ++s) Sf[s] = __builtin_bit_cast(bf16x8, (u32x4){cvtpk(Sreg[2 * s][0], Sreg[2 * s][1]), cvtpk(Sreg[2 * s][2], Sreg[2 * s][3]), cvtpk(Sreg[2 * s + 1][0], Sreg[2 * s + 1][1]), cvtpk(Sreg[2 * s + 1][2], Sreg[2 * s + 1][3])});
-                const int rowA = (16 * q + fr) * 72;
                 f32x4 U = (f32x4){0.f, 0.f, 0.f, 0.f};
 #pragma unroll
-                for (int s = 0; s < 2; ++s) { const bf16x8 af = mk8(*(const LAS u32x2*)(L + O_AH + (rowA + 32 * s + 4 * fq) * 2), *(const LAS u32x2*)(L + O_AH + (rowA + 32 * s + 16 + 4 * fq) * 2)); U = RK_MFMA(af, Sf[s], U); }
-                u32x2 vv = {0u, 0u};
-                if (qpart) { vv = tr4(L + O_VB + buf * 4608, 16 * q, i0, fr, fq);
-                    const bf16x8 akf = mk8(*(const LAS u32x2*)(L + O_AKH + (q * 256 + fr * 16 + 4 * fq) * 2), (u32x2){0u, 0u}); U = RK_MFMA(akf, mk8(vv, (u32x2){0u, 0u}), U); }
+                for (int s = 0; s < 2; ++s) U = RK_MFMA(mk8(ahv[q][s][0], ahv[q][s][1]), Sf[s], U);
+                const u32x2 vv = vvv[q];
+                if (qpart) U = RK_MFMA(mk8(akv[q], (u32x2){0u, 0u}), mk8(vv, (u32x2){0u, 0u}), U);
                 const bf16x8 UV = mk8((u32x2){cvtpk(U[0], U[1]), cvtpk(U[2], U[3])}, vv);
                 if (PASS == 1) {
                     f32x4 Y = (f32x4){0.f, 0.f, 0.f, 0.f};
 #pragma unroll
-                    for (int s = 0; s < 2; ++s) { const bf16x8 rf = mk8(*(const LAS u32x2*)(L + O_RT + (rowA + 32 * s + 4 * fq) * 2), *(const LAS u32x2*)(L + O_RT + (rowA + 32 * s + 16 + 4 * fq) * 2)); Y = RK_MFMA(rf, Sf[s], Y); }
-                    const bf16x8 abf = mk8(*(const LAS u32x2*)(L + O_ARB + (q * 256 + fr * 16 + 4 * fq) * 2), *(const LAS u32x2*)(L + O_ARK + (q * 256 + fr * 16 + 4 * fq) * 2)); Y = RK_MFMA(abf, UV, Y);
+                    for (int s = 0; s < 2; ++s) Y = RK_MFMA(mk8(rtv[q][s][0], rtv[q][s][1]), Sf[s], Y);
+                    Y = RK_MFMA(mk8(abv[q][0], abv[q][1]), UV, Y);
 #pragma unroll
                     for (int r = 0; r < 4; ++r) ((LAS float*)(L + O_YB + buf * 8192))[(16 * q + 4 * fq + r) * 64 + i0 + fr] = Y[r];
                 }
 #pragma unroll
-                for (int jt = 0; jt < 4; ++jt) {
-                    const bf16x8 bkf = mk8(tr4(L + O_BT, 16 * q, 16 * jt, fr, fq), tr4(L + O_KT, 16 * q, 16 * jt, fr, fq));
-                    Sreg[jt] = RK_MFMA(bkf, UV, Sreg[jt]);
-                    const f32x4 wl = *(const LAS f32x4*)(L + O_WL + (q * 64 + 16 * jt + 4 * fq) * 4);
-                    Sreg[jt] = Sreg[jt] * wl;
-                }
+                for (int jt = 0; jt < 4; ++jt) { Sreg[jt] = RK_MFMA(mk8(btv[q][jt], ktv[q][jt]), UV, Sreg[jt]); Sreg[jt] = Sreg[jt] * wlv[q][jt]; }
             }
+            if (PASS == 1 && ch > 0) { RK2_S7(ch - 1, tid >> 4, tid & 15); RK2_S7(ch - 1, 16 + (tid >> 4), tid & 15); }
         }
         lds_barrier();
     }
@@ -1765,8 +1835,16 @@
 __device__ __forceinline__ void bias_table(Frame& F, const float* relb, const float* qg, const float* kg) {
     LAS float* Lb = (LAS float*)(F.lds + O_LB);
     if (F.tid < 64) ((LAS float*)(F.lds + O_QKG))[F.tid] = qg[F.tid] * kg[F.tid] * (0.125f * 1.4426950408889634f);
-    for (int idx = F.tid; idx < 12 * 192; idx += NTHR) { const int hd = idx / 192, rel = idx - hd * 192 - 32, g = hd >> 2; const int dil = g == 0 ? 1 : (g == 1 ? 4 : 16);
-        Lb[idx] = (rel >= 0 && rel <= 128) ? relb[t5_bucket(rel * dil) * 12 + hd] * 1.4426950408889634f : -1e30f; }
+    {
+        float bv[5];
+#pragma unroll
+        for (int u = 0; u < 5; ++u) { const int idx = F.tid + u * NTHR; bv[u] = -1e30f;
+            if (idx < 12 * 192) { const int hd = idx / 192, rel = idx - hd * 192 - 32, g = hd >> 2; const int dil = g == 0 ? 1 : (g == 1 ? 4 : 16);
+                if (rel >= 0 && rel <= 128) bv[u] = relb[t5_bucket(rel * dil) * 12 + hd]; } }
+        __builtin_amdgcn_sched_barrier(0);
+#pragma unroll
+        for (int u = 0; u < 5; ++u) { const int idx = F.tid + u * NTHR; if (idx < 12 * 192) Lb[idx] = bv[u] > -1e29f ? bv[u] * 1.4426950408889634f : -1e30f; }
+    }
     lds_barrier();
 }
 struct Raw { u32x4 kv[4], v0[2], v1[2], q0, q1; };
@@ -1917,9 +1995,10 @@
         *(LAS u32x4*)(L + O_WAT + (j * 72 + ig * 8) * 2) = (u32x4){pg8::cvt_pk_bf16(va[0], va[1]), pg8::cvt_pk_bf16(va[2], va[3]), pg8::cvt_pk_bf16(va[4], va[5]), pg8::cvt_pk_bf16(va[6], va[7])};
         *(LAS u32x4*)(L + O_WXT + (j * 72 + ig * 8) * 2) = (u32x4){pg8::cvt_pk_bf16(vx[0], vx[1]), pg8::cvt_pk_bf16(vx[2], vx[3]), pg8::cvt_pk_bf16(vx[4], vx[5]), pg8::cvt_pk_bf16(vx[6], vx[7])};
         if (tid < 64) { const int ch = blk * 64 + tid;
-#pragma unroll
-            for (int i = 0; i < 4; ++i) VEC[V_CW + i * 64 + tid] = P.cw[i * 512 + ch];
-            VEC[V_CB + tid] = P.cb[ch]; VEC[V_BA + tid] = P.ba[ch]; VEC[V_BX + tid] = P.bx[ch]; VEC[V_SPL + tid] = softplusf_(-P.lam[ch]); }
+            const float c0 = P.cw[ch], c1 = P.cw[512 + ch], c2 = P.cw[1024 + ch], c3 = P.cw[1536 + ch], cbv = P.cb[ch], bav = P.ba[ch], bxv = P.bx[ch], xl = -P.lam[ch];
+            __builtin_amdgcn_sched_barrier(0);
+            VEC[V_CW + tid] = c0; VEC[V_CW + 64 + tid] = c1; VEC[V_CW + 128 + tid] = c2; VEC[V_CW + 192 + tid] = c3;
+            VEC[V_CB + tid] = cbv; VEC[V_BA + tid] = bav; VEC[V_BX + tid] = bxv; VEC[V_SPL + tid] = fmaxf(xl, 0.f) + __logf(1.f + __expf(-fabsf(xl))); }
     }
     float hcar = 0.f;
     if (PASS == 1) {
@@ -2029,6 +2108,7 @@
         for (int u = 0; u < 4; ++u) { const int it = it0 + u * stride; if (it < M * 32) { const int m = it >> 5, c8 = (it & 31) * 8, hh = c8 >> 6;
             l0[u] = LSE[(size_t)m * 12 + hh]; l1[u] = LSE[(size_t)m * 12 + 4 + hh]; l2[u] = LSE[(size_t)m * 12 + 8 + hh];
             a0[u] = *(const u32x4c*)(AQ + (size_t)m * 768 + c8); a1[u] = *(const u32x4c*)(AQ + (size_t)m * 768 + 256 + c8); a2[u] = *(const u32x4c*)(AQ + (size_t)m * 768 + 512 + c8); } }
+        __builtin_amdgcn_sched_barrier(0);
 #pragma unroll
         for (int u = 0; u < 4; ++u) { const int it = it0 + u * stride; if (it < M * 32) { const int m = it >> 5, c8 = (it & 31) * 8;
             const float mx = fmaxf(l0[u], fmaxf(l1[u], l2[u])); float e0 = __expf(l0[u] - mx), e1 = __expf(l1[u] - mx), e2 = __expf(l2[u] - mx); const float inv = 1.f / (e0 + e1 + e2);
```

New measurement: 1.730 ms. 4.3% less time.
